# Kernel optimization log

Measured on AMD Instinct MI355X. Metric: run time of the kernel, lower is better.

Reference implementation:

```python
"""Hybrid diffusion / flow-matching backbone: DEPTH layers over latent tokens with an un-noised context prefix.

Inputs:
  x      (BATCH, SEQ, D_MODEL)     noisy latent tokens, flattened GRID_W-wide latent grid
  c      (BATCH, D_MODEL)          per-sample conditioning vector (timestep + pooled condition)
  ctx    (BATCH, CTX_LEN, D_MODEL) context tokens (no grid, no position)
  c_ctx  (D_MODEL,)                learned constant modulation vector for context tokens
  per-layer weights stacked along a leading DEPTH axis (direction-specific state-space /
  retention parameters carry an extra axis of size 2: 0 = forward, 1 = backward).
Output:
  (BATCH, SEQ, D_MODEL) latent stream after DEPTH layers.

Each layer (same weights for context and latent tokens):
  adaLN-modulated RMSNorm -> one combined input projection whose columns feed four parallel
  token mixers (A: multi-head latent attention, B: FNet 2-D Fourier mixing, C: bidirectional
  S5 diagonal state space + GLU, D: bidirectional chunkwise retention) -> each branch projected
  to D_MODEL, per-channel sigmoid gates (one per branch) -> sum -> output projection -> gated
  residual; then adaLN-modulated RMSNorm -> squared-ReLU MLP -> gated residual.
  Context tokens read only context tokens; latent tokens read context + latent tokens.
"""
import math
import jax
import jax.numpy as jnp
from jax import lax
import numpy as np

D_MODEL = 1024
BATCH = 8
SEQ = 2048
DEPTH = 2

GRID_W = 64
CTX_LEN = 256
N_BRANCH = 4
BRANCH_W = 256
NORM_EPS = 1e-6
ROPE_BASE = 10000.0
Q_BLOCK = 128
ADA_CHUNKS = 6
ADA_INIT = 0.3

MLA_HEADS = 4
MLA_NOPE = 64
MLA_ROPE = 32
MLA_QK = MLA_NOPE + MLA_ROPE
MLA_V = 64
Q_LORA = 256
KV_LORA = 128

FNET_GROUPS = 4
FNET_GW = BRANCH_W // FNET_GROUPS

S5_GROUP_CH = 16
S5_GROUPS = BRANCH_W // S5_GROUP_CH
S5_STATE = 64
S5_DT_MIN = 0.001
S5_DT_MAX = 0.1

RET_HEADS = 4
RET_HD = BRANCH_W // RET_HEADS
RET_CHUNK = 128

D_FF = 4 * D_MODEL

STATE_SIZES = (KV_LORA, MLA_ROPE, BRANCH_W, BRANCH_W, BRANCH_W)
MAIN_SIZES = (Q_LORA, BRANCH_W, BRANCH_W, BRANCH_W, N_BRANCH * D_MODEL)
STATE_COLS = sum(STATE_SIZES)
IN_COLS = STATE_COLS + sum(MAIN_SIZES)


def split_cols(z, sizes):
    return jnp.split(z, np.cumsum(sizes)[:-1].tolist(), axis=-1)


def rms_norm(x, w):
    xf = x.astype(jnp.float32)
    y = xf * lax.rsqrt(jnp.mean(xf * xf, axis=-1, keepdims=True) + NORM_EPS)
    return (y * w.astype(jnp.float32)).astype(x.dtype)


def ada_rms(x, w, shift, scale):
    return rms_norm(x, w) * (1.0 + scale) + shift


def rotary(x, pos):
    half = x.shape[-1] // 2
    freqs = ROPE_BASE ** (-jnp.arange(half, dtype=jnp.float32) / half)
    ang = pos.astype(jnp.float32)[:, None] * freqs
    cos = jnp.cos(ang)[:, None, :]
    sin = jnp.sin(ang)[:, None, :]
    xf = x.astype(jnp.float32)
    x1, x2 = xf[..., :half], xf[..., half:]
    return jnp.concatenate([x1 * cos - x2 * sin, x1 * sin + x2 * cos], axis=-1).astype(x.dtype)


def axial_rotary(x, rows, cols):
    h = x.shape[-1] // 2
    return jnp.concatenate([rotary(x[..., :h], rows), rotary(x[..., h:], cols)], axis=-1)


def mla_keys(kv_c, k_r, kv_norm, w_ukv, qk_k, rows, cols):
    B, L, _ = kv_c.shape
    kv = (rms_norm(kv_c, kv_norm) @ w_ukv).reshape(B, L, MLA_HEADS, MLA_NOPE + MLA_V)
    k_nope, v = kv[..., :MLA_NOPE], kv[..., MLA_NOPE:]
    k_r = jnp.broadcast_to(k_r[:, :, None, :], (B, L, MLA_HEADS, MLA_ROPE))
    k = rms_norm(jnp.concatenate([k_nope, k_r], axis=-1), qk_k)
    if rows is not None:
        k = jnp.concatenate([k[..., :MLA_NOPE], axial_rotary(k[..., MLA_NOPE:], rows, cols)], axis=-1)
    return k, v


def mla_queries(q_c, q_norm, w_uq, qk_q, rows, cols):
    B, L, _ = q_c.shape
    q = (rms_norm(q_c, q_norm) @ w_uq).reshape(B, L, MLA_HEADS, MLA_QK)
    q = rms_norm(q, qk_q)
    if rows is None:
        return q
    return jnp.concatenate([q[..., :MLA_NOPE], axial_rotary(q[..., MLA_NOPE:], rows, cols)], axis=-1)


def block_softmax_attention(q, k, v):
    B, Lq, H, dk = q.shape
    dv = v.shape[-1]
    nb = Lq // Q_BLOCK
    scale = dk ** -0.5
    qb = q.reshape(B, nb, Q_BLOCK, H, dk).swapaxes(0, 1)

    def attend(qi):
        s = jnp.einsum('bqhd,bkhd->bhqk', qi, k).astype(jnp.float32) * scale
        p = jax.nn.softmax(s, axis=-1).astype(v.dtype)
        return jnp.einsum('bhqk,bkhd->bqhd', p, v)

    o = lax.map(attend, qb)
    return o.swapaxes(0, 1).reshape(B, Lq, H * dv)


def fourier_mix(u):
    B, L, _ = u.shape
    ug = u.astype(jnp.float32).reshape(B, L, FNET_GROUPS, FNET_GW)
    y = jnp.fft.fft2(ug, axes=(1, 3), norm='ortho').real
    return y.reshape(B, L, BRANCH_W).astype(u.dtype)


def s5_discretise(lam_re, lam_im, log_step, b_re, b_im):
    lam = lax.complex(lam_re.astype(jnp.float32), lam_im.astype(jnp.float32))
    step = jnp.exp(log_step.astype(jnp.float32))[:, None]
    lam_bar = jnp.exp(lam * step)
    b = lax.complex(b_re.astype(jnp.float32), b_im.astype(jnp.float32))
    b_bar = ((lam_bar - 1.0) / lam)[..., None] * b
    return lam_bar, b_bar


def linear_recurrence_op(left, right):
    a_l, b_l = left
    a_r, b_r = right
    return a_l * a_r, a_r * b_l + b_r


def s5_scan(u, lam_bar, b_bar, x0, reverse):
    B, L, _ = u.shape
    ug = u.astype(jnp.float32).reshape(B, L, S5_GROUPS, S5_GROUP_CH).astype(jnp.complex64)
    bu = jnp.einsum('blgh,gph->blgp', ug, b_bar)
    if reverse:
        bu = jnp.flip(bu, axis=1)
    if x0 is not None:
        bu = bu.at[:, 0].add(lam_bar * x0)
    a = jnp.broadcast_to(lam_bar, bu.shape)
    _, xs = lax.associative_scan(linear_recurrence_op, (a, bu), axis=1)
    return jnp.flip(xs, axis=1) if reverse else xs


def s5_readout(u, xs_f, xs_b, c_f, c_b, d, w_glu):
    B, L, _ = u.shape
    y = (jnp.einsum('blgp,ghp->blgh', xs_f, c_f).real
         + jnp.einsum('blgp,ghp->blgh', xs_b, c_b).real)
    y = y.reshape(B, L, BRANCH_W).astype(u.dtype) + d * u
    y = jax.nn.gelu(y)
    val, gate = jnp.split(y @ w_glu, 2, axis=-1)
    return val * jax.nn.sigmoid(gate)


def retention_heads(t, pos):
    B, L, _ = t.shape
    t = t.reshape(B, L, RET_HEADS, RET_HD)
    if pos is not None:
        t = rotary(t, pos)
    return t.transpose(0, 2, 1, 3)


def retention_chunkwise(q, k, v, log_g, s0):
    B, H, L, dk = q.shape
    n = L // RET_CHUNK
    idx = jnp.arange(RET_CHUNK, dtype=jnp.float32)
    diff = idx[:, None] - idx[None, :]
    intra = jnp.where(diff >= 0, jnp.exp(log_g[:, None, None] * jnp.maximum(diff, 0.0)), 0.0)
    q_dec = jnp.exp(log_g[:, None] * (idx + 1.0))
    k_dec = jnp.exp(log_g[:, None] * (RET_CHUNK - 1.0 - idx))
    chunk_dec = jnp.exp(log_g * RET_CHUNK)

    def blocks(t):
        return t.astype(jnp.float32).reshape(B, H, n, RET_CHUNK, t.shape[-1]).transpose(2, 0, 1, 3, 4)

    def step(s, qkv):
        qi, ki, vi = qkv
        att = jnp.einsum('bhqd,bhkd->bhqk', qi, ki) * intra
        o = (jnp.einsum('bhqk,bhkv->bhqv', att, vi)
             + jnp.einsum('bhqd,bhdv->bhqv', qi * q_dec[..., None], s))
        s = s * chunk_dec[:, None, None] + jnp.einsum('bhkd,bhkv->bhdv', ki * k_dec[..., None], vi)
        return s, o

    s, o = lax.scan(step, s0, (blocks(q), blocks(k), blocks(v)))
    return o.transpose(1, 2, 0, 3, 4).reshape(B, H, L, -1), s


def retention_final_state(k, v, log_g):
    L = k.shape[2]
    w = jnp.exp(log_g[:, None] * (L - 1.0 - jnp.arange(L, dtype=jnp.float32)))
    return jnp.einsum('bhld,bhlv,hl->bhdv', k.astype(jnp.float32), v.astype(jnp.float32), w)


def retention_bidir(q, k, v, log_g_f, log_g_b, s0_f, s0_b):
    o_f, s_f = retention_chunkwise(q, k, v, log_g_f, s0_f)
    o_b, s_b = retention_chunkwise(jnp.flip(q, 2), jnp.flip(k, 2), jnp.flip(v, 2), log_g_b, s0_b)
    return o_f + jnp.flip(o_b, 2), s_f, s_b


def retention_output(o, g, gn_w):
    B, H, L, dv = o.shape
    of = o.astype(jnp.float32).transpose(0, 2, 1, 3)
    mu = jnp.mean(of, axis=-1, keepdims=True)
    var = jnp.mean(jnp.square(of - mu), axis=-1, keepdims=True)
    y = ((of - mu) * lax.rsqrt(var + NORM_EPS)).reshape(B, L, H * dv) * gn_w.astype(jnp.float32)
    return (jax.nn.silu(g.astype(jnp.float32)) * y).astype(g.dtype)


def merge_branches(o_a, o_b, o_c, o_d, gates, w_branch, w_out):
    B, L, _ = gates.shape
    o = jnp.stack([o_a.astype(gates.dtype), o_b.astype(gates.dtype),
                   o_c.astype(gates.dtype), o_d.astype(gates.dtype)], axis=2)
    y = jnp.einsum('blnw,nwd->blnd', o, w_branch)
    g = jax.nn.sigmoid(gates.reshape(B, L, N_BRANCH, D_MODEL).astype(jnp.float32)).astype(y.dtype)
    return jnp.sum(g * y, axis=2) @ w_out


def sq_relu_mlp(h, w1, w2):
    return jnp.square(jax.nn.relu(h @ w1)) @ w2


def setup_inputs(seed: int = 0) -> dict:
    key = jax.random.key(seed)
    ks = jax.random.split(key, 30)
    f32 = jnp.float32

    def nrm(i, shape, scale):
        return jax.random.normal(ks[i], shape, f32) * scale

    def gain(i, shape):
        return 1.0 + 0.01 * jax.random.normal(ks[i], shape, f32)

    Ld = DEPTH
    n_idx = jnp.arange(S5_STATE, dtype=f32)
    gamma0 = 1.0 - 2.0 ** (-5.0 - np.arange(RET_HEADS))
    logit0 = jnp.asarray(np.log(gamma0 / (1.0 - gamma0)), dtype=f32)
    s5_shape = (Ld, 2, S5_GROUPS, S5_STATE)
    return {
        'x': nrm(0, (BATCH, SEQ, D_MODEL), 1.0),
        'c': nrm(1, (BATCH, D_MODEL), 1.0),
        'ctx': nrm(2, (BATCH, CTX_LEN, D_MODEL), 1.0),
        'c_ctx': nrm(3, (D_MODEL,), 1.0),
        'ada_w': nrm(4, (Ld, D_MODEL, ADA_CHUNKS * D_MODEL), ADA_INIT * D_MODEL ** -0.5),
        'ada_b': nrm(5, (Ld, ADA_CHUNKS * D_MODEL), 0.01),
        'norm_mix_w': gain(6, (Ld, D_MODEL)),
        'norm_ffn_w': gain(7, (Ld, D_MODEL)),
        'w_in': nrm(8, (Ld, D_MODEL, IN_COLS), D_MODEL ** -0.5),
        'mla_q_norm': gain(9, (Ld, Q_LORA)),
        'mla_w_uq': nrm(10, (Ld, Q_LORA, MLA_HEADS * MLA_QK), Q_LORA ** -0.5),
        'mla_kv_norm': gain(11, (Ld, KV_LORA)),
        'mla_w_ukv': nrm(12, (Ld, KV_LORA, MLA_HEADS * (MLA_NOPE + MLA_V)), KV_LORA ** -0.5),
        'mla_qk_norm_q': gain(13, (Ld, MLA_QK)),
        'mla_qk_norm_k': gain(14, (Ld, MLA_QK)),
        's5_lam_re': -0.5 + nrm(15, s5_shape, 0.01),
        's5_lam_im': math.pi * n_idx + nrm(16, s5_shape, 0.01),
        's5_log_step': jax.random.uniform(ks[17], (Ld, 2, S5_GROUPS), f32,
                                          math.log(S5_DT_MIN), math.log(S5_DT_MAX)),
        's5_b_re': nrm(18, (Ld, 2, S5_GROUPS, S5_STATE, S5_GROUP_CH), (2 * S5_GROUP_CH) ** -0.5),
        's5_b_im': nrm(19, (Ld, 2, S5_GROUPS, S5_STATE, S5_GROUP_CH), (2 * S5_GROUP_CH) ** -0.5),
        's5_c_re': nrm(20, (Ld, 2, S5_GROUPS, S5_GROUP_CH, S5_STATE), (2 * S5_STATE) ** -0.5),
        's5_c_im': nrm(21, (Ld, 2, S5_GROUPS, S5_GROUP_CH, S5_STATE), (2 * S5_STATE) ** -0.5),
        's5_d': nrm(22, (Ld, BRANCH_W), 1.0),
        's5_w_glu': nrm(23, (Ld, BRANCH_W, 2 * BRANCH_W), BRANCH_W ** -0.5),
        'ret_decay_logit': logit0 + nrm(24, (Ld, 2, RET_HEADS), 0.01),
        'ret_gn_w': gain(25, (Ld, BRANCH_W)),
        'w_branch': nrm(26, (Ld, N_BRANCH, BRANCH_W, D_MODEL), BRANCH_W ** -0.5),
        'w_out': nrm(27, (Ld, D_MODEL, D_MODEL), D_MODEL ** -0.5),
        'ffn_w1': nrm(28, (Ld, D_MODEL, D_FF), D_MODEL ** -0.5),
        'ffn_w2': nrm(29, (Ld, D_FF, D_MODEL), D_FF ** -0.5),
    }


def reference(x, c, ctx, c_ctx, ada_w, ada_b, norm_mix_w, norm_ffn_w, w_in,
              mla_q_norm, mla_w_uq, mla_kv_norm, mla_w_ukv, mla_qk_norm_q, mla_qk_norm_k,
              s5_lam_re, s5_lam_im, s5_log_step, s5_b_re, s5_b_im, s5_c_re, s5_c_im,
              s5_d, s5_w_glu, ret_decay_logit, ret_gn_w, w_branch, w_out, ffn_w1, ffn_w2):
    f32 = jnp.float32
    B, L, _ = x.shape
    ROWS = L // GRID_W
    rows = jnp.repeat(jnp.arange(ROWS, dtype=f32), GRID_W)
    cols = jnp.tile(jnp.arange(GRID_W, dtype=f32), ROWS)
    pos = jnp.arange(L, dtype=f32)
    ret_scale = RET_HD ** -0.5
    zero_ret = jnp.zeros((B, RET_HEADS, RET_HD, RET_HD), f32)
    full_sizes = STATE_SIZES + MAIN_SIZES

    xl, xc = x, ctx
    for l in range(DEPTH):
        last = l == DEPTH - 1
        mod_l = (jax.nn.silu(c) @ ada_w[l] + ada_b[l])[:, None, :]
        mod_c = (jax.nn.silu(c_ctx) @ ada_w[l] + ada_b[l])[None, None, :]
        sh1, sc1, g1, sh2, sc2, g2 = jnp.split(mod_l, ADA_CHUNKS, axis=-1)
        csh1, csc1, cg1, csh2, csc2, cg2 = jnp.split(mod_c, ADA_CHUNKS, axis=-1)

        lam_f, bbar_f = s5_discretise(s5_lam_re[l, 0], s5_lam_im[l, 0], s5_log_step[l, 0],
                                      s5_b_re[l, 0], s5_b_im[l, 0])
        lam_b, bbar_b = s5_discretise(s5_lam_re[l, 1], s5_lam_im[l, 1], s5_log_step[l, 1],
                                      s5_b_re[l, 1], s5_b_im[l, 1])
        cmat_f = lax.complex(s5_c_re[l, 0].astype(f32), s5_c_im[l, 0].astype(f32))
        cmat_b = lax.complex(s5_c_re[l, 1].astype(f32), s5_c_im[l, 1].astype(f32))
        log_g_f = jax.nn.log_sigmoid(ret_decay_logit[l, 0].astype(f32))
        log_g_b = jax.nn.log_sigmoid(ret_decay_logit[l, 1].astype(f32))

        hc = ada_rms(xc, norm_mix_w[l], csh1, csc1)
        if last:
            zc = split_cols(hc @ w_in[l][:, :STATE_COLS], STATE_SIZES)
        else:
            zc = split_cols(hc @ w_in[l], full_sizes)
        k_ctx, v_ctx = mla_keys(zc[0], zc[1], mla_kv_norm[l], mla_w_ukv[l], mla_qk_norm_k[l], None, None)
        xs_cf = s5_scan(zc[2], lam_f, bbar_f, None, False)
        xs_cb = s5_scan(zc[2], lam_b, bbar_b, None, True)
        rk_c = retention_heads(zc[3], None) * ret_scale
        rv_c = retention_heads(zc[4], None)
        if last:
            s_f = retention_final_state(rk_c, rv_c, log_g_f)
            s_b = retention_final_state(jnp.flip(rk_c, 2), jnp.flip(rv_c, 2), log_g_b)
        else:
            rq_c = retention_heads(zc[7], None)
            o_ret_c, s_f, s_b = retention_bidir(rq_c, rk_c, rv_c, log_g_f, log_g_b, zero_ret, zero_ret)

        hl = ada_rms(xl, norm_mix_w[l], sh1, sc1)
        zl = split_cols(hl @ w_in[l], full_sizes)
        k_l, v_l = mla_keys(zl[0], zl[1], mla_kv_norm[l], mla_w_ukv[l], mla_qk_norm_k[l], rows, cols)
        q_l = mla_queries(zl[5], mla_q_norm[l], mla_w_uq[l], mla_qk_norm_q[l], rows, cols)
        o_a = block_softmax_attention(q_l, jnp.concatenate([k_ctx, k_l], axis=1),
                                      jnp.concatenate([v_ctx, v_l], axis=1))
        o_b = fourier_mix(zl[6])
        xs_f = s5_scan(zl[2], lam_f, bbar_f, xs_cf[:, -1], False)
        xs_b = s5_scan(zl[2], lam_b, bbar_b, xs_cb[:, 0], True)
        o_c = s5_readout(zl[2], xs_f, xs_b, cmat_f, cmat_b, s5_d[l], s5_w_glu[l])
        rq = retention_heads(zl[7], pos)
        rk = retention_heads(zl[3], pos) * ret_scale
        rv = retention_heads(zl[4], None)
        o_ret, _, _ = retention_bidir(rq, rk, rv, log_g_f, log_g_b, s_f, s_b)
        o_d = retention_output(o_ret, zl[8], ret_gn_w[l])
        xl_new = xl + g1 * merge_branches(o_a, o_b, o_c, o_d, zl[9], w_branch[l], w_out[l])
        xl_new = xl_new + g2 * sq_relu_mlp(ada_rms(xl_new, norm_ffn_w[l], sh2, sc2), ffn_w1[l], ffn_w2[l])

        if not last:
            q_cx = mla_queries(zc[5], mla_q_norm[l], mla_w_uq[l], mla_qk_norm_q[l], None, None)
            oc_a = block_softmax_attention(q_cx, k_ctx, v_ctx)
            oc_b = fourier_mix(zc[6])
            oc_c = s5_readout(zc[2], xs_cf, xs_cb, cmat_f, cmat_b, s5_d[l], s5_w_glu[l])
            oc_d = retention_output(o_ret_c, zc[8], ret_gn_w[l])
            xc = xc + cg1 * merge_branches(oc_a, oc_b, oc_c, oc_d, zc[9], w_branch[l], w_out[l])
            xc = xc + cg2 * sq_relu_mlp(ada_rms(xc, norm_ffn_w[l], csh2, csc2), ffn_w1[l], ffn_w2[l])
        xl = xl_new
    return xl
```

## Files before the change

kernel.hip:

```cpp
#include <hip/hip_runtime.h>
#include <cstdint>
#include <cstring>
#include <cstdio>

typedef unsigned short bf16_t;
typedef short bf16x8 __attribute__((ext_vector_type(8)));
typedef float f32x4 __attribute__((ext_vector_type(4)));

constexpr int DM = 1024, NB = 8, SEQ = 2048, CTX = 256, DEPTH = 2;
constexpr int RL = NB * SEQ;
constexpr int RC = NB * CTX;
constexpr int RT = RL + RC;
constexpr int INC = 6048;
constexpr int ZW = 2048;
constexpr int C_KVC = 0, C_KR = 128, C_S5 = 160, C_RK = 416, C_RV = 672, C_QC = 928, C_FU = 1184, C_RQ = 1440, C_RG = 1696, C_GATE = 1952;
constexpr int C_OC = C_RK;
constexpr int DFF = 4096;
constexpr int TCH = 64;
constexpr int NCH = RT / TCH;
constexpr float EPS = 1e-6f;
#define PI_D 3.14159265358979323846

__device__ __forceinline__ float bf2f(bf16_t v) { return __uint_as_float(((unsigned)v) << 16); }
__device__ __forceinline__ bf16_t f2bf(float f) { unsigned u = __float_as_uint(f); return (bf16_t)((u + 0x7fffu + ((u >> 16) & 1u)) >> 16); }
// ... 69 lines not shown
            const int e = ht + i * 256;
            { const int m = e >> 5, k = e & 31; float v = 0.f; if (valid && m0 + m < M && k0 + k < K) v = A(b, m0 + m, k0 + k); sA[m][k] = f2bf(v); }
            { const int k = e >> 6, n = e & 63; float v = 0.f; if (valid && n0 + n < N && k0 + k < K) v = B(b, k0 + k, n0 + n); sB[n][k] = f2bf(v); }
        }
        __syncthreads();
        bf16x8 af[2], bfr[2];
#pragma unroll
        for (int i = 0; i < 2; ++i) { af[i] = *(const bf16x8*)&sA[wm + i * 16 + fr][fq * 8]; bfr[i] = *(const bf16x8*)&sB[wn + i * 16 + fr][fq * 8]; }
#pragma unroll
        for (int i = 0; i < 2; ++i)
#pragma unroll
            for (int j = 0; j < 2; ++j) accm[i][j] = __builtin_amdgcn_mfma_f32_16x16x32_bf16(af[i], bfr[j], accm[i][j], 0, 0, 0);
    }
    if (valid) {
#pragma unroll
        for (int i = 0; i < 2; ++i)
#pragma unroll
            for (int j = 0; j < 2; ++j)
#pragma unroll
                for (int rr = 0; rr < 4; ++rr) {
                    const int m = m0 + wm + i * 16 + fq * 4 + rr, n = n0 + wn + j * 16 + fr;
                    if (m < M && n < N) E(b, m, n, accm[i][j][rr]);
                }
    }
}
template <class AF, class BF, class EF>
__device__ __forceinline__ void gemm_phase(unsigned char* lds, const AF& A, const BF& B, const EF& E, int nbatch, int M, int N, int K) {
    PH_IDS; const int tid = tid_, half = tid >> 8, ht = tid & 255;
    bf16_t (*sA)[40] = (bf16_t (*)[40])(lds + half * 10240);
    bf16_t (*sB)[40] = (bf16_t (*)[40])(lds + half * 10240 + 5120);
    const int tm = (M + 63) >> 6, tn = (N + 63) >> 6, total = nbatch * tm * tn;
    for (int it0 = bid_ * 2; it0 < total; it0 += G_ * 2) {
        const int it = it0 + half; const bool valid = it < total;
        const int itc = valid ? it : 0;
        const int b = itc / (tm * tn), r = itc % (tm * tn), m0 = (r / tn) * 64, n0 = (r % tn) * 64;
        gemm_tile(A, B, E, valid, b, m0, n0, M, N, K, sA, sB, ht);
    }
    __syncthreads();
}
template <class T> static T zeroed() { T t; memset((void*)&t, 0, sizeof(T)); return t; }

struct A_bf16 { const bf16_t* p; long long ld; long long coff;
    __device__ float operator()(int, int m, int k) const { return bf2f(p[(size_t)m * ld + coff + k]); } };
struct A_bf16_scaled { const bf16_t* p; long long ld; long long coff; const float* rs; long long rsi; const float* w;
    __device__ float operator()(int, int m, int k) const { return bf2f(p[(size_t)m * ld + coff + k]) * rs[(size_t)m * 2 + rsi] * w[k]; } };
struct B_f32 { const float* p; long long ld; long long coff;
    __device__ float operator()(int, int k, int n) const { return p[(size_t)k * ld + coff + n]; } };
struct E_bf16 { bf16_t* p; long long ld; long long coff;
    __device__ void operator()(int, int m, int n, float v) const { p[(size_t)m * ld + coff + n] = f2bf(v); } };

#define XB_TMO      128
#define XB_XCNT(j)  (256  + 64 * (j))
#define XB_XSUB(j)  (1280 + 64 * (j))
#define XB_XGEN(j)  (2304 + 64 * (j))
#define XB_TOP      3328
#define XB_TOPGEN   3392
#define XCD_BAR_WORDS 3456
#define XB_SPIN_CAP (1u << 18)
__device__ __forceinline__ unsigned xb_ld(unsigned* p)              { return __hip_atomic_load(p, __ATOMIC_RELAXED, __HIP_MEMORY_SCOPE_AGENT); }
__device__ __forceinline__ unsigned xb_add(unsigned* p, unsigned v) { return __hip_atomic_fetch_add(p, v, __ATOMIC_RELAXED, __HIP_MEMORY_SCOPE_AGENT); }
__device__ __forceinline__ unsigned xb_xcc_id() { return (unsigned)__builtin_amdgcn_s_getreg((3 << 11) | 20) & 0xFu; }
#define XB_SPIN(cond, bar) do { unsigned _sp = 0; while (cond) { __builtin_amdgcn_s_sleep(1); \
    if ((++_sp & 255u) == 0u) { if (xb_ld(&(bar)[XB_TMO])) break; if (_sp > XB_SPIN_CAP) { atomicAdd(&(bar)[XB_TMO], 1u); break; } } } } while (0)
struct XcdBarrier { unsigned* bar; unsigned x; volatile LAS unsigned* st; };
__device__ __forceinline__ XcdBarrier xcd_barrier_post(unsigned* bar, volatile LAS unsigned* st) {
    XcdBarrier b; b.bar = bar; b.x = xb_xcc_id(); b.st = st;
    if (threadIdx.x == 0) (void)xb_add(&bar[XB_XCNT(b.x)], 1u);
    return b;
}
__device__ __forceinline__ void xcd_barrier_complete(unsigned* bar, unsigned x, unsigned& nloc, unsigned& nx) {
    const unsigned G = gridDim.x * gridDim.y * gridDim.z;
    unsigned sum, cnt, mine, sp = 0u;
    for (;;) {
        sum = 0u; cnt = 0u; mine = 0u;
#pragma unroll
        for (unsigned j = 0; j < 16; ++j) { const unsigned c = xb_ld(&bar[XB_XCNT(j)]); sum += c; cnt += (c > 0u) ? 1u : 0u; mine = (j == x) ? c : mine; }
        if (sum == G) break;
        __builtin_amdgcn_s_sleep(1);
        if ((++sp & 255u) == 0u) { if (xb_ld(&bar[XB_TMO])) break; if (sp > XB_SPIN_CAP) { atomicAdd(&bar[XB_TMO], 1u); break; } }
    }
    nloc = mine > 0u ? mine : 1u; nx = cnt > 0u ? cnt : 1u;
}
__device__ __forceinline__ void xcd_barrier(const XcdBarrier& b) {
    asm volatile("s_waitcnt vmcnt(0)" ::: "memory");
    __syncthreads();
    if (threadIdx.x == 0) {
        unsigned* bar = b.bar;
        __builtin_amdgcn_s_waitcnt(0);
        unsigned nloc = b.st[0], nx = b.st[1];
        if (nloc == 0u) { xcd_barrier_complete(bar, b.x, nloc, nx); b.st[0] = nloc; b.st[1] = nx; }
        const unsigned old = xb_add(&bar[XB_XSUB(b.x)], 1u);
        const unsigned gen = old / nloc;
        if (old + 1u == (gen + 1u) * nloc) {
            __builtin_amdgcn_fence(__ATOMIC_RELEASE, "agent");
            asm volatile("s_waitcnt vmcnt(0)" ::: "memory");
            const unsigned og = xb_add(&bar[XB_TOP], 1u);
            const unsigned tg = og / nx;
            if (og + 1u == (tg + 1u) * nx) xb_add(&bar[XB_TOPGEN], 1u);
            else XB_SPIN(xb_ld(&bar[XB_TOPGEN]) == tg, bar);
            __builtin_amdgcn_fence(__ATOMIC_ACQUIRE, "agent");
            xb_add(&bar[XB_XGEN(b.x)], 1u);
            asm volatile("s_waitcnt vmcnt(0)" ::: "memory");
        } else {
            XB_SPIN(xb_ld(&bar[XB_XGEN(b.x)]) == gen, bar);
            __builtin_amdgcn_fence(__ATOMIC_ACQUIRE, "agent");
            asm volatile("s_waitcnt vmcnt(0)" ::: "memory");
        }
    }
    __syncthreads();
}

__device__ __forceinline__ void dep_signal_x(unsigned* ctr, unsigned* sub, unsigned nloc) {
    asm volatile("s_waitcnt vmcnt(0)" ::: "memory");
    __syncthreads();
    if (threadIdx.x == 0) { const unsigned old = xb_add(sub, 1u);
        if (old + 1u == nloc) { __builtin_amdgcn_fence(__ATOMIC_RELEASE, "agent"); asm volatile("s_waitcnt vmcnt(0)" ::: "memory"); (void)xb_add(ctr, nloc); } }
}
__device__ __forceinline__ void dep_spin(unsigned* ctr, unsigned need, unsigned* bar) {
    XB_SPIN(xb_ld(ctr) < need, bar);
    __builtin_amdgcn_fence(__ATOMIC_ACQUIRE, "agent");
    asm volatile("s_waitcnt vmcnt(0)" ::: "memory");
}
namespace pg8 {
typedef unsigned u32x4 __attribute__((ext_vector_type(4)));
constexpr int BM = 256, BK = 64, HALF = 128, HTB = HALF * BK * 2, STAGE_BYTES = 8 * HTB, NXCD = 8, WGM = 8;
__device__ __forceinline__ int lds_byte(int r, int c) { const int st = (r >> 4) * 2 + (c >> 5), rr = r & 15, cc = c & 31, ob = rr * 64 + cc * 2; return st * 1024 + (ob ^ (((ob >> 9) & 1) << 5)); }
__device__ __forceinline__ void stage_rc(int b, int& R, int& C) { const int st = b / 1024, sb = b % 1024, swz = sb ^ (((sb >> 9) & 1) << 5); R = (st >> 1) * 16 + swz / 64; C = (st & 1) * 32 + (swz % 64) / 2; }
__device__ __forceinline__ int perm32(int rho) { const int n = rho >> 4, i = rho & 15; return 8 * (i >> 2) + 4 * n + (i & 3); }
struct Unit { const char* A; const char* B; unsigned lda, ldb; int nt, pm, pn, kind, aux; };
__device__ __forceinline__ unsigned cvt_pk_bf16(float lo, float hi) { unsigned r; asm volatile("v_cvt_pk_bf16_f32 %0, %1, %2" : "=v"(r) : "v"(lo), "v"(hi)); return r; }
__device__ __forceinline__ bool static_tile(int nM, int nN, int G, int c, int i, int& pm, int& pn) {
    const int nwg = nM * nN; const long L = (long)i * G + c; if (L >= nwg) return false;
    int wgid = (int)L; { const int q = nwg / NXCD, r = nwg % NXCD, xcd = wgid % NXCD, off = wgid / NXCD; wgid = (xcd < r ? xcd * (q + 1) : r * (q + 1) + (xcd - r) * q) + off; }
    const int nig = WGM * nN, gid = wgid / nig, fm = gid * WGM, gsz = (nM - fm) < WGM ? (nM - fm) : WGM;
    pm = fm + ((wgid % nig) % gsz); pn = (wgid % nig) / gsz; return true;
}
template <class Epi, class Sched>
__device__ __forceinline__ void gemm_phase(LAS unsigned char* lds, const Sched& S, const Epi& E) {
    const int tid = l_tid(), wid = __builtin_amdgcn_readfirstlane(tid >> 6), lane = tid & 63, wr = wid >> 2, wc = wid & 3, fr = lane & 15, fq = lane >> 4;
    int sR0, sC20;
    { int R, C; stage_rc(tid * 16, R, C); sR0 = R; sC20 = C * 2; }
#define PG8_R(i) (sR0 + 64 * (i))
#define PG8_RB(i) ((PG8_R(i) & ~31) + perm32(PG8_R(i) & 31))
    const size_t kstep = (size_t)(BK * 2);
    const unsigned ldsw = (unsigned)wid * 1024u;
    const int aoff = lds_byte(wr * 64 + fr, fq * 8), boff = lds_byte(wc * 32 + fr, fq * 8);
#define PG8_SA(b, h) (((b) * 2 + (h)) * HTB)
#define PG8_SB(b, h) ((4 + (b) * 2 + (h)) * HTB)
#define PG8_STAGE_A(bufoff, gbase, ld) do { \
        __builtin_amdgcn_global_load_lds((const unsigned*)((const char*)(gbase) + (unsigned)(PG8_R(0) * (ld) + sC20)), (LAS unsigned*)(lds + (bufoff) + ldsw), 16, 0, 0); \
        __builtin_amdgcn_global_load_lds((const unsigned*)((const char*)(gbase) + (unsigned)(PG8_R(1) * (ld) + sC20)), (LAS unsigned*)(lds + (bufoff) + ldsw + 8192), 16, 0, 0); } while (0)
#define PG8_STAGE_B(bufoff, gbase, ld) do { \
        __builtin_amdgcn_global_load_lds((const unsigned*)((const char*)(gbase) + (unsigned)(PG8_RB(0) * (ld) + sC20)), (LAS unsigned*)(lds + (bufoff) + ldsw), 16, 0, 0); \
        __builtin_amdgcn_global_load_lds((const unsigned*)((const char*)(gbase) + (unsigned)(PG8_RB(1) * (ld) + sC20)), (LAS unsigned*)(lds + (bufoff) + ldsw + 8192), 16, 0, 0); } while (0)
#define PG8_LDA(dst, b, h) do { _Pragma("unroll") for (int m = 0; m < 4; ++m) _Pragma("unroll") for (int k = 0; k < 2; ++k) dst[m][k] = *(const LAS bf16x8*)(lds + PG8_SA(b, h) + aoff + m * 2048 + k * 1024); } while (0)
#define PG8_LDB(dst, b, h) do { _Pragma("unroll") for (int n = 0; n < 2; ++n) _Pragma("unroll") for (int k = 0; k < 2; ++k) dst[n][k] = *(const LAS bf16x8*)(lds + PG8_SB(b, h) + boff + n * 2048 + k * 1024); } while (0)
#define PG8_MMA(ai, bj, At, Bt) do { __builtin_amdgcn_s_setprio(1); _Pragma("unroll") for (int m = 0; m < 4; ++m) _Pragma("unroll") for (int n = 0; n < 2; ++n) _Pragma("unroll") for (int k = 0; k < 2; ++k) \
        acc[ai][bj][m][n] = __builtin_amdgcn_mfma_f32_16x16x32_bf16(Bt[n][k], At[m][k], acc[ai][bj][m][n], 0, 0, 0); __builtin_amdgcn_s_setprio(0); } while (0)
#define PG8_WAIT_V(n) asm volatile("s_waitcnt vmcnt(" #n ")" ::: "memory")
#define PG8_WAIT_L(n) asm volatile("s_waitcnt lgkmcnt(" #n ")" ::: "memory")
#define PG8_BAR __builtin_amdgcn_s_barrier()
#define PG8_SCHED __builtin_amdgcn_sched_barrier(0)
    Unit cur, nxt; int ui = 0;
    if (!S.next(0, cur)) return;
    f32x4 prev_;
    if constexpr (Epi::PRE) { E.pre_issue(cur, tid, prev_); E.pre_commit(tid, 0, prev_); }
    f32x4 acc[2][2][4][2];
#pragma unroll
    for (int a = 0; a < 2; ++a)
#pragma unroll
        for (int b = 0; b < 2; ++b)
#pragma unroll
            for (int m = 0; m < 4; ++m)
#pragma unroll
                for (int n = 0; n < 2; ++n) acc[a][b][m][n] = (f32x4){0.f, 0.f, 0.f, 0.f};
    bf16x8 At[4][2], B0[2][2], B1[2][2];
    const char* cA = cur.A; const char* cB = cur.B;
    int clda = cur.lda, cldb = cur.ldb;
    PG8_STAGE_B(PG8_SB(0, 0), cB, cldb); PG8_STAGE_B(PG8_SB(0, 1), cB + (size_t)HALF * cldb, cldb); PG8_STAGE_A(PG8_SA(0, 0), cA, clda); PG8_STAGE_A(PG8_SA(0, 1), cA + (size_t)HALF * clda, clda);
    if (wr == 1) PG8_BAR;
    PG8_WAIT_V(2); PG8_BAR;
    PG8_STAGE_B(PG8_SB(1, 0), cB + kstep, cldb); PG8_STAGE_A(PG8_SA(1, 0), cA + kstep, clda); PG8_STAGE_B(PG8_SB(1, 1), cB + (size_t)HALF * cldb + kstep, cldb);
    PG8_WAIT_V(6); PG8_BAR;
    for (;;) {
        const bool has_next = S.next(ui + 1, nxt);
        const char* nA = has_next ? nxt.A : cA; const char* nB = has_next ? nxt.B : cB;
        const int nlda = has_next ? (int)nxt.lda : clda, nldb = has_next ? (int)nxt.ldb : cldb;
        const int nt = cur.nt;
        for (int t = 0; t < nt; t += 2) {
            const bool last = (t == nt - 2);
            const char* a1 = cA + (size_t)(t + 1) * kstep;
            const char* a2 = last ? nA : cA + (size_t)(t + 2) * kstep; const char* b2 = last ? nB : cB + (size_t)(t + 2) * kstep;
            const char* a3 = a2 + kstep; const char* b3 = b2 + kstep;
            const int lda2 = last ? nlda : clda, ldb2 = last ? nldb : cldb;
            PG8_LDB(B0, 0, 0); PG8_LDB(B1, 0, 1); PG8_SCHED; PG8_LDA(At, 0, 0); PG8_STAGE_A(PG8_SA(1, 1), a1 + (size_t)HALF * clda, clda);
            PG8_WAIT_V(8); PG8_WAIT_L(0); PG8_BAR; PG8_MMA(0, 0, At, B0); PG8_MMA(0, 1, At, B1); PG8_BAR; PG8_SCHED;
            PG8_LDA(At, 0, 1); PG8_STAGE_B(PG8_SB(0, 0), b2, ldb2); PG8_STAGE_B(PG8_SB(0, 1), b2 + (size_t)HALF * ldb2, ldb2); PG8_STAGE_A(PG8_SA(0, 0), a2, lda2);
            PG8_WAIT_V(8); PG8_WAIT_L(0); PG8_BAR; PG8_MMA(1, 0, At, B0); PG8_MMA(1, 1, At, B1); PG8_BAR; PG8_SCHED;
            PG8_LDB(B0, 1, 0); PG8_LDB(B1, 1, 1); PG8_SCHED; PG8_LDA(At, 1, 0); PG8_STAGE_A(PG8_SA(0, 1), a2 + (size_t)HALF * lda2, lda2);
            PG8_WAIT_V(8); PG8_WAIT_L(0); PG8_BAR; PG8_MMA(0, 0, At, B0); PG8_MMA(0, 1, At, B1); PG8_BAR; PG8_SCHED;
            PG8_LDA(At, 1, 1); PG8_STAGE_B(PG8_SB(1, 0), b3, ldb2); PG8_STAGE_B(PG8_SB(1, 1), b3 + (size_t)HALF * ldb2, ldb2); PG8_STAGE_A(PG8_SA(1, 0), a3, lda2);
            PG8_WAIT_V(8); PG8_WAIT_L(0); PG8_BAR; PG8_MMA(1, 0, At, B0); PG8_MMA(1, 1, At, B1); PG8_BAR; PG8_SCHED;
        }
        if (wr == 0) PG8_BAR;
        if constexpr (Epi::PRE) { if (has_next) E.pre_issue(nxt, tid, prev_); E(acc, cur, wr, wc, fr, fq, ui & 1); if (has_next) E.pre_commit(tid, (ui + 1) & 1, prev_); }
        else E(acc, cur, wr, wc, fr, fq);
        if (!has_next) break;
#pragma unroll
        for (int a = 0; a < 2; ++a)
#pragma unroll
            for (int b = 0; b < 2; ++b)
#pragma unroll
                for (int m = 0; m < 4; ++m)
#pragma unroll
                    for (int n = 0; n < 2; ++n) acc[a][b][m][n] = (f32x4){0.f, 0.f, 0.f, 0.f};
        cur = nxt; cA = nA; cB = nB; clda = nlda; cldb = nldb; ++ui;
        if (wr == 1) PG8_BAR;
    }
    PG8_WAIT_V(0);
    PG8_BAR;
#undef PG8_SA
#undef PG8_SB
#undef PG8_STAGE_A
#undef PG8_RB
#undef PG8_R
#undef PG8_STAGE_B
#undef PG8_LDA
#undef PG8_LDB
#undef PG8_MMA
#undef PG8_WAIT_V
#undef PG8_WAIT_L
#undef PG8_BAR
#undef PG8_SCHED
}
}

__device__ __forceinline__ pg8::u32x4 pack8(const f32x4 a, const f32x4 b) { pg8::u32x4 w; w.x = pg8::cvt_pk_bf16(a[0], a[1]); w.y = pg8::cvt_pk_bf16(a[2], a[3]); w.z = pg8::cvt_pk_bf16(b[0], b[1]); w.w = pg8::cvt_pk_bf16(b[2], b[3]); return w; }
__device__ __forceinline__ void unpack8(const pg8::u32x4 w, f32x4& a, f32x4& b) {
    a[0] = __uint_as_float(w.x << 16); a[1] = __uint_as_float(w.x & 0xffff0000u); a[2] = __uint_as_float(w.y << 16); a[3] = __uint_as_float(w.y & 0xffff0000u);
    b[0] = __uint_as_float(w.z << 16); b[1] = __uint_as_float(w.z & 0xffff0000u); b[2] = __uint_as_float(w.w << 16); b[3] = __uint_as_float(w.w & 0xffff0000u); }
namespace fa {
typedef float f32x16 __attribute__((ext_vector_type(16)));
typedef short s16x4 __attribute__((ext_vector_type(4)));
typedef unsigned u32x4 __attribute__((ext_vector_type(4)));
typedef unsigned u32x2 __attribute__((ext_vector_type(2)));
__device__ __forceinline__ s16x4 vtr(const LAS char* p) { return __builtin_bit_cast(s16x4, __builtin_amdgcn_ds_read_tr16_b64_v4i16((LAS s16x4*)p)); }
__device__ __forceinline__ unsigned pk2(float lo, float hi) { unsigned r; asm volatile("v_cvt_pk_bf16_f32 %0, %1, %2" : "=v"(r) : "v"(lo), "v"(hi)); return r; }
typedef __bf16 bf16v2_t __attribute__((ext_vector_type(2)));
typedef float f32v2_t __attribute__((ext_vector_type(2)));
__device__ __forceinline__ unsigned pk2n(float lo, float hi) { return __builtin_bit_cast(unsigned, __builtin_convertvector((f32v2_t){lo, hi}, bf16v2_t)); }
__device__ __forceinline__ bf16x8 pack_p(const f32x16& p, int base) { u32x4 w; w.x = pk2(p[base], p[base + 1]); w.y = pk2(p[base + 2], p[base + 3]); w.z = pk2(p[base + 4], p[base + 5]); w.w = pk2(p[base + 6], p[base + 7]); return __builtin_bit_cast(bf16x8, w); }
__device__ __forceinline__ int crow(int r, int hi) { return (r & 3) + 8 * (r >> 2) + 4 * hi; }
__device__ __forceinline__ void pv_tile(f32x16& o0, f32x16& o1, const LAS char* vb, const bf16x8 (&pf)[4]) {
#pragma unroll
    for (int ks = 0; ks < 4; ++ks) {
        const s16x4 a0 = vtr(vb + ks * 1024), a1 = vtr(vb + ks * 1024 + 512), b0 = vtr(vb + 4096 + ks * 1024), b1 = vtr(vb + 4096 + ks * 1024 + 512);
        const bf16x8 v0 = (bf16x8){a0[0], a0[1], a0[2], a0[3], a1[0], a1[1], a1[2], a1[3]}, v1 = (bf16x8){b0[0], b0[1], b0[2], b0[3], b1[0], b1[1], b1[2], b1[3]};
        o0 = __builtin_amdgcn_mfma_f32_32x32x16_bf16(v0, pf[ks], o0, 0, 0, 0);
        o1 = __builtin_amdgcn_mfma_f32_32x32x16_bf16(v1, pf[ks], o1, 0, 0, 0);
    }
}
constexpr int KP_A = 208, KT_A = 64 * KP_A, VT = 8192, BUF_A = KT_A + VT;
constexpr int KP_R = 144, KT_R = 64 * KP_R, BUF_R = KT_R + VT;
}

#define GSTRIDE(gi, total) for (int gi = bid_ * NT + tid_; gi < (total); gi += G_ * NT)
__device__ __forceinline__ void ph_mod(unsigned char* lds, const float* c, const float* c_ctx, const float* ada_w, const float* ada_b, float* mod) { PH_IDS;
    LAS float* sl = (LAS float*)lds;
    LAS float* red = sl + 9 * 1024;
    for (int e = tid_; e < 9 * 1024; e += NT) { const int j = e >> 10, k = e & 1023; const float v = j < 8 ? c[j * 1024 + k] : c_ctx[k]; sl[e] = siluf_(v); }
    __syncthreads();
    const int nn = tid_ & 63, ks = tid_ >> 6;
    for (int u = bid_; u < 2 * 96; u += G_) {
        const int l = u / 96, n = (u % 96) * 64 + nn;
        float acc[9];
#pragma unroll
        for (int j = 0; j < 9; ++j) acc[j] = 0.f;
        const float* w = ada_w + ((size_t)l * 1024 + ks * 128) * 6144 + n;
#pragma unroll 4
        for (int k4 = 0; k4 < 32; ++k4) {
            const float w0 = w[(size_t)(4 * k4) * 6144], w1 = w[(size_t)(4 * k4 + 1) * 6144], w2 = w[(size_t)(4 * k4 + 2) * 6144], w3 = w[(size_t)(4 * k4 + 3) * 6144];
#pragma unroll
            for (int j = 0; j < 9; ++j) { const f32x4 s4 = *(const LAS f32x4*)(sl + j * 1024 + ks * 128 + 4 * k4); acc[j] += s4[0] * w0 + s4[1] * w1 + s4[2] * w2 + s4[3] * w3; } }
        __syncthreads();
#pragma unroll
        for (int j = 0; j < 9; ++j) red[(ks * 9 + j) * 64 + nn] = acc[j];
        __syncthreads();
        for (int e = tid_; e < 9 * 64; e += NT) { const int j = e >> 6, q = e & 63; float sum = 0.f;
#pragma unroll
            for (int r = 0; r < 8; ++r) sum += red[(r * 9 + j) * 64 + q];
            const int col = (u % 96) * 64 + q; mod[((size_t)l * 9 + j) * 6144 + col] = sum + ada_b[l * 6144 + col]; }
    }
    __syncthreads();
}
__device__ __forceinline__ void ph_trig(float* trig, bf16_t* d64) { PH_IDS; GSTRIDE(i, 2048) { const float xx = (float)i * (1.f / 1024.f); trig[i] = cospif(xx); trig[2048 + i] = sinpif(xx); }
    GSTRIDE(i, 128 * 64) { const int n = i >> 6, c = i & 63, m = n & 63; const float xx = (float)((m * c) & 63) * (1.f / 32.f); d64[i] = f2bf(n < 64 ? cospif(xx) : sinpif(xx)); } }
__device__ __forceinline__ double2 lam_pow(double re, double im, double dt, int k) {
    const double m = (double)__expf((float)(re * dt * k));
    double xx = im * dt * (double)k * 0.318309886183790671538;
    xx -= 2.0 * rint(xx * 0.5);
    const float xf = (float)xx;
    return make_double2(m * (double)cospif(xf), m * (double)sinpif(xf));
}
__device__ __forceinline__ void ph_s5_lp(int l, const float* lam_re, const float* lam_im, const float* log_step, const float* b_re, const float* b_im, float2* LP, float2* BB, float* lamT) { PH_IDS;
    GSTRIDE(it, 2 * 16 * 64 * 81) {
        const int i = it / 81, k = it % 81;
        const int d = i / 1024, g = (i / 64) % 16, p = i % 64;
        const size_t li = ((size_t)(l * 2 + d) * 16 + g) * 64 + p;
        const double re = lam_re[li], im = lam_im[li], dt = (double)expf(log_step[(l * 2 + d) * 16 + g]);
        if (k <= 64) {
            const double2 v = lam_pow(re, im, dt, k); LP[(size_t)i * 65 + k] = make_float2((float)v.x, (float)v.y);
            if (k == 64) { lamT[((size_t)(g * 2 + d) * 64 + p) * 2 + 0] = (float)v.x; lamT[((size_t)(g * 2 + d) * 64 + p) * 2 + 1] = (float)v.y; }
        } else {
            const int h = k - 65;
            const double2 l1 = lam_pow(re, im, dt, 1);
            const double nr = l1.x - 1.0, ni = l1.y, den = re * re + im * im;
            const double fr = (nr * re + ni * im) / den, fi = (ni * re - nr * im) / den;
            const double br = b_re[li * 16 + h], bi = b_im[li * 16 + h]; BB[(size_t)i * 16 + h] = make_float2((float)(fr * br - fi * bi), (float)(fr * bi + fi * br));
        }
    }
}
__device__ __forceinline__ void ph_s5_tz(unsigned char* lds_, int l, const float2* LP, const float2* BB, const float* c_re, const float* c_im, float* TZD, int vb, int vg) { PH_IDS;
    typedef float f32x2_ __attribute__((ext_vector_type(2)));
    LAS f32x2_* sC = (LAS f32x2_*)lds_;
    LAS f32x2_* sL = sC + 16 * 64;
    LAS f32x2_* sB = sL + 64 * 8;
    for (int it = vb; it < 256; it += vg) {
        const int u = it >> 3, ts = it & 7, g = u >> 1, d = u & 1;
        const size_t cb = (((size_t)(l * 2 + d) * 16 + g) * 16) * 64, gb = (size_t)d * 16 + g;
        const float cr0 = c_re[cb + tid_], ci0 = c_im[cb + tid_], cr1 = c_re[cb + NT + tid_], ci1 = c_im[cb + NT + tid_];
        const float2 lpv = LP[gb * 64 * 65 + (size_t)(tid_ >> 3) * 65 + ts * 8 + (tid_ & 7)];
        const float2 bb0 = BB[gb * 64 * 16 + tid_], bb1 = BB[gb * 64 * 16 + NT + tid_];
        __syncthreads();
        sC[tid_] = (f32x2_){cr0, ci0}; sC[NT + tid_] = (f32x2_){cr1, ci1}; sL[tid_] = (f32x2_){lpv.x, lpv.y}; sB[tid_] = (f32x2_){bb0.x, bb0.y}; sB[NT + tid_] = (f32x2_){bb1.x, bb1.y};
        __syncthreads();
        const int pair = tid_ & 127, tl = pair >> 4, h = pair & 15, qg = tid_ >> 7;
        f32x4 acc = (f32x4){0.f, 0.f, 0.f, 0.f};
#pragma unroll 4
        for (int p = 0; p < 64; ++p) {
            const f32x2_ c = sC[h * 64 + p], lp = sL[p * 8 + tl];
            const float er = c.x * lp.x - c.y * lp.y, ei = c.x * lp.y + c.y * lp.x;
            const f32x4 b01 = *(const LAS f32x4*)&sB[p * 16 + 4 * qg], b23 = *(const LAS f32x4*)&sB[p * 16 + 4 * qg + 2];
            acc[0] += er * b01[0] - ei * b01[1]; acc[1] += er * b01[2] - ei * b01[3]; acc[2] += er * b23[0] - ei * b23[1]; acc[3] += er * b23[2] - ei * b23[3];
        }
        *(f32x4*)(TZD + (((gb * 64) + ts * 8 + tl) * 16 + h) * 16 + 4 * qg) = acc;
    }
    __syncthreads();
}
__device__ __forceinline__ void ph_s5_ms(const float2* LP, const float2* BB, bf16_t* MST, int vb, int vg) { PH_IDS;
    for (int i0 = vb * NT + tid_; i0 < 16 * 256 * 128; i0 += 3 * vg * NT) {
        float2 lp[3]; f32x4 bb[3][4];
#pragma unroll
        for (int k = 0; k < 3; ++k) { const int i = i0 + k * vg * NT;
            if (i < 16 * 256 * 128) { const int g = i / (256 * 128), n = (i / 128) % 256, sh0 = (i % 128) * 8, d = n >> 7, p = n & 63, s = sh0 >> 4, hp0 = sh0 & 15;
                const size_t gi = ((size_t)d * 16 + g) * 64 + p;
                lp[k] = LP[gi * 65 + (d == 0 ? 63 - s : s)];
#pragma unroll
                for (int q = 0; q < 4; ++q) bb[k][q] = *(const f32x4*)(BB + gi * 16 + hp0 + 2 * q); } }
#pragma unroll
        for (int k = 0; k < 3; ++k) { const int i = i0 + k * vg * NT;
            if (i < 16 * 256 * 128) { const int g = i / (256 * 128), n = (i / 128) % 256, sh0 = (i % 128) * 8, im = (n >> 6) & 1;
                float v[8];
#pragma unroll
                for (int q = 0; q < 4; ++q) { v[2 * q] = im ? lp[k].x * bb[k][q][1] + lp[k].y * bb[k][q][0] : lp[k].x * bb[k][q][0] - lp[k].y * bb[k][q][1];
                    v[2 * q + 1] = im ? lp[k].x * bb[k][q][3] + lp[k].y * bb[k][q][2] : lp[k].x * bb[k][q][2] - lp[k].y * bb[k][q][3]; }
                *(pg8::u32x4*)(MST + ((size_t)g * 256 + n) * 1024 + sh0) = pack8((f32x4){v[0], v[1], v[2], v[3]}, (f32x4){v[4], v[5], v[6], v[7]}); } }
    }
}
__device__ __forceinline__ void ph_s5_qo(int l, const float2* LP, const float* c_re, const float* c_im, bf16_t* QOT, int vb, int vg) { PH_IDS;
    for (int i = vb * NT + tid_; i < 16 * 1024 * 32; i += vg * NT) {
        const int g = i / (1024 * 32), th = (i / 32) % 1024, j0 = (i % 32) * 8, d = j0 >> 7, im = (j0 >> 6) & 1, p0 = j0 & 63, t = th >> 4, h = th & 15;
        const size_t ci = (((size_t)(l * 2 + d) * 16 + g) * 16 + h) * 64 + p0;
        const int e = d == 0 ? t + 1 : 64 - t;
        float v[8];
#pragma unroll
        for (int q = 0; q < 8; ++q) { const float cr = c_re[ci + q], cim = c_im[ci + q]; const float2 lp = LP[(((size_t)d * 16 + g) * 64 + p0 + q) * 65 + e]; v[q] = im ? -(cr * lp.y + cim * lp.x) : cr * lp.x - cim * lp.y; }
        *(pg8::u32x4*)(QOT + ((size_t)g * 1024 + th) * 256 + j0) = pack8((f32x4){v[0], v[1], v[2], v[3]}, (f32x4){v[4], v[5], v[6], v[7]});
    }
}
__device__ __forceinline__ void ph_wmf(const float* w, const float* mod, float* wmf) { PH_IDS;
    GSTRIDE(i, 9 * 1024) { const int b = i >> 10, c = i & 1023; wmf[i] = w[c] * (1.f + mod[(size_t)b * 6144 + 4 * 1024 + c]); }
}
__device__ __forceinline__ void ph_cf_mfma(unsigned char* lds_, const bf16_t* W1T, const float* mod, float* cf, int vb, int vg) {
    const int tid = l_tid(), lane = tid & 63, kk = __builtin_amdgcn_readfirstlane(tid >> 6), i16 = lane & 15, kq = lane >> 4;
    LAS float* red = (LAS float*)lds_;
    for (int nt = vb; nt < 256; nt += vg) {
        f32x4 acc = (f32x4){0.f, 0.f, 0.f, 0.f};
#pragma unroll
        for (int s4 = 0; s4 < 4; ++s4) { const int k0 = kk * 128 + s4 * 32 + kq * 8;
            pg8::u32x4 aw = (pg8::u32x4){0u, 0u, 0u, 0u};
            if (i16 < 9) { const float* sp = mod + (size_t)i16 * 6144 + 3 * 1024 + k0; aw = pack8(*(const f32x4*)sp, *(const f32x4*)(sp + 4)); }
            const bf16x8 bw = *(const bf16x8*)(W1T + (size_t)(nt * 16 + i16) * 1024 + k0);
            acc = __builtin_amdgcn_mfma_f32_16x16x32_bf16(__builtin_bit_cast(bf16x8, aw), bw, acc, 0, 0, 0); }
        __syncthreads();
#pragma unroll
        for (int r = 0; r < 4; ++r) red[(kk * 16 + 4 * kq + r) * 16 + i16] = acc[r];
        __syncthreads();
        if (tid < 144) { float a = 0.f;
#pragma unroll
            for (int w = 0; w < 8; ++w) a += red[w * 256 + tid];
            cf[(size_t)(tid >> 4) * DFF + nt * 16 + (tid & 15)] = a; }
    }
    __syncthreads();
}
template <int XIN>
__device__ __forceinline__ void ph_adarms(const void* xlat, const void* xctx, const float* w, const float* mod, int sh_chunk, int sc_chunk, bf16_t* out, int nrows) { PH_IDS;
    const int wave = (bid_ * NT + tid_) >> 6, lane = tid_ & 63, nw = (G_ * NT) >> 6;
    f32x4 wv[4];
#pragma unroll
    for (int j = 0; j < 4; ++j) wv[j] = *(const f32x4*)(w + j * 256 + lane * 4);
    for (int row0 = wave; row0 < nrows; row0 += 3 * nw) {
        f32x4 v[3][4], sc[3][4], sh[3][4];
#pragma unroll
        for (int k = 0; k < 3; ++k) { const int row = row0 + k * nw;
            if (row < nrows) {
                if constexpr (XIN == 0) { const float* x = row < RL ? (const float*)xlat + (size_t)row * DM : (const float*)xctx + (size_t)(row - RL) * DM;
#pragma unroll
                    for (int j = 0; j < 4; ++j) v[k][j] = *(const f32x4*)(x + j * 256 + lane * 4); }
                else { const bf16_t* x = row < RL ? (const bf16_t*)xlat + (size_t)row * DM : (const bf16_t*)xctx + (size_t)(row - RL) * DM;
#pragma unroll
                    for (int j = 0; j < 4; ++j) { const fa::u32x2 r = *(const fa::u32x2*)(x + j * 256 + lane * 4); v[k][j] = (f32x4){__uint_as_float(r.x << 16), __uint_as_float(r.x & 0xffff0000u), __uint_as_float(r.y << 16), __uint_as_float(r.y & 0xffff0000u)}; } }
                const float* mrow = mod + (size_t)row_modidx(row) * 6144;
#pragma unroll
                for (int j = 0; j < 4; ++j) { const int c0 = j * 256 + lane * 4; sc[k][j] = *(const f32x4*)(mrow + sc_chunk * 1024 + c0); sh[k][j] = *(const f32x4*)(mrow + sh_chunk * 1024 + c0); }
            } }
#pragma unroll
        for (int k = 0; k < 3; ++k) { const int row = row0 + k * nw;
            if (row < nrows) {
                float ss = 0.f;
#pragma unroll
                for (int j = 0; j < 4; ++j) ss += v[k][j][0] * v[k][j][0] + v[k][j][1] * v[k][j][1] + v[k][j][2] * v[k][j][2] + v[k][j][3] * v[k][j][3];
#pragma unroll
                for (int o = 1; o < 64; o <<= 1) ss += __shfl_xor(ss, o);
                const float rstd = rsqrtf(ss * (1.f / DM) + EPS);
#pragma unroll
                for (int j = 0; j < 4; ++j) { const int c0 = j * 256 + lane * 4;
                    const f32x4 y = v[k][j] * rstd * wv[j] * (sc[k][j] + 1.f) + sh[k][j];
                    fa::u32x2 o; o.x = fa::pk2(y[0], y[1]); o.y = fa::pk2(y[2], y[3]);
                    *(fa::u32x2*)(out + (size_t)row * DM + c0) = o; }
            } }
    }
}
__device__ __forceinline__ void ph_mla_stats(const bf16_t* Z, float* rs) { PH_IDS;
    const int wave = (bid_ * NT + tid_) >> 6, lane = tid_ & 63, nw = (G_ * NT) >> 6;
    for (int row = wave; row < RT; row += nw) {
        const bf16_t* z = Z + (size_t)row * ZW; float sq = 0.f, sk = 0.f;
#pragma unroll
        for (int j = 0; j < 4; ++j) { const float v = bf2f(z[C_QC + j * 64 + lane]); sq += v * v; }
#pragma unroll
        for (int j = 0; j < 2; ++j) { const float v = bf2f(z[C_KVC + j * 64 + lane]); sk += v * v; }
#pragma unroll
        for (int o = 1; o < 64; o <<= 1) { sq += __shfl_xor(sq, o); sk += __shfl_xor(sk, o); }
        if (lane == 0) { rs[(size_t)row * 2] = rsqrtf(sq * (1.f / 256) + EPS); rs[(size_t)row * 2 + 1] = rsqrtf(sk * (1.f / 128) + EPS); }
    }
}
__device__ __forceinline__ void ph_mla_post(const bf16_t* Z, const bf16_t* qraw, const bf16_t* kvraw, const float* qkq, const float* qkk, bf16_t* Q, bf16_t* Kb, bf16_t* Vb) { PH_IDS;
    GSTRIDE(gi, RT * 8) {
        const int row = gi >> 3, h = (gi >> 1) & 3, isk = gi & 1;
        const bool lat = row < RL; const int b = row_batch(row), t = lat ? (row & 2047) : ((row - RL) & 255);
        const int qi = lat ? t : 2048 + t, ki = lat ? 256 + t : t;
        float v[96];
        float ss = 0.f;
        if (!isk) {
#pragma unroll
            for (int i = 0; i < 96; ++i) v[i] = bf2f(qraw[(size_t)row * 384 + h * 96 + i]);
        } else {
#pragma unroll
            for (int i = 0; i < 64; ++i) v[i] = bf2f(kvraw[(size_t)row * 512 + h * 128 + i]);
#pragma unroll
            for (int i = 0; i < 32; ++i) v[64 + i] = bf2f(Z[(size_t)row * ZW + C_KR + i]);
        }
#pragma unroll
        for (int i = 0; i < 96; ++i) ss += v[i] * v[i];
        const float rr = rsqrtf(ss * (1.f / 96) + EPS) * (isk ? 1.f : 0.14724727430627066f);
        const float* wv = isk ? qkk : qkq;
#pragma unroll
        for (int i = 0; i < 96; ++i) v[i] = v[i] * rr * wv[i];
        if (lat) {
            const float prow = (float)(t >> 6), pcol = (float)(t & 63);
#pragma unroll
            for (int part = 0; part < 2; ++part) { const float pos = part ? pcol : prow; const int base = 64 + part * 16;
#pragma unroll
                for (int j = 0; j < 8; ++j) { const float fr = exp2f(-(float)j * (13.287712379549449f / 8.f)), a = pos * fr, cs = __cosf(a), sn = __sinf(a);
                    const float x1 = v[base + j], x2 = v[base + 8 + j]; v[base + j] = x1 * cs - x2 * sn; v[base + 8 + j] = x1 * sn + x2 * cs; } }
        }
        bf16_t* o = isk ? Kb + ((size_t)(b * 4 + h) * 2304 + ki) * 96 : Q + ((size_t)(b * 4 + h) * 2304 + qi) * 96;
#pragma unroll
        for (int i = 0; i < 96; ++i) o[i] = f2bf(v[i]);
        if (isk) { bf16_t* vo = Vb + ((size_t)(b * 4 + h) * 2304 + ki) * 64; for (int i = 0; i < 64; ++i) vo[i] = kvraw[(size_t)row * 512 + h * 128 + 64 + i]; }
    }
}
__device__ __forceinline__ void ph_attn(unsigned char* lds, const bf16_t* Q, const bf16_t* Kb, const bf16_t* Vb, bf16_t* Z, int with_ctx) { PH_IDS;
    float (*sK)[96] = (float (*)[96])lds; float (*sV)[64] = (float (*)[64])(lds + 32 * 96 * 4);
    const int nunits = 32 * (8 + (with_ctx ? 1 : 0));
    const int qt = tid_ & 255, dh = (tid_ >> 8) * 32;
    for (int u = bid_; u < nunits; u += G_) {
        const int bh = u % 32, qb = u / 32;
        const bool lat = qb < 8;
        const int qi = qb * 256 + qt, nkeys = lat ? 2304 : 256;
        float q[96], o[32];
        const bf16_t* qp = Q + ((size_t)bh * 2304 + qi) * 96;
#pragma unroll
        for (int i = 0; i < 96; ++i) q[i] = bf2f(qp[i]) * 0.10206207261596577f;
#pragma unroll
        for (int i = 0; i < 32; ++i) o[i] = 0.f;
        float mx = -1e30f, l = 0.f;
        for (int k0 = 0; k0 < nkeys; k0 += 32) {
            __syncthreads();
            for (int e = tid_; e < 32 * 96; e += NT) sK[e / 96][e % 96] = bf2f(Kb[((size_t)bh * 2304 + k0) * 96 + e]);
            for (int e = tid_; e < 32 * 64; e += NT) sV[e / 64][e % 64] = bf2f(Vb[((size_t)bh * 2304 + k0) * 64 + e]);
            __syncthreads();
#pragma unroll 1
            for (int j = 0; j < 32; ++j) { float a = 0.f;
#pragma unroll
                for (int i = 0; i < 96; ++i) a += q[i] * sK[j][i];
                if (a > mx) { const float corr = __expf(mx - a); mx = a; l *= corr;
#pragma unroll
                    for (int i = 0; i < 32; ++i) o[i] *= corr; }
                const float p = __expf(a - mx); l += p;
#pragma unroll
                for (int i = 0; i < 32; ++i) o[i] += p * sV[j][dh + i]; }
        }
        const int b = bh >> 2, h = bh & 3;
        const int row = lat ? b * 2048 + qi : RL + b * 256 + (qi - 2048);
        const float inv = 1.f / l;
#pragma unroll
        for (int i = 0; i < 32; ++i) Z[(size_t)row * ZW + C_QC + h * 64 + dh + i] = f2bf(o[i] * inv);
    }
    __syncthreads();
}
__device__ __forceinline__ void ph_f1(const bf16_t* Z, const float* trig, bf16_t* F1lat, bf16_t* F1ctx) { PH_IDS;
    GSTRIDE(gi, RT * 256) {
        const int row = gi >> 8, gm = gi & 255, g = gm >> 6, m = gm & 63;
        float a = 0.f, bsum = 0.f;
        const bf16_t* u = Z + (size_t)row * ZW + C_FU + g * 64;
        for (int c = 0; c < 64; ++c) { const float v = bf2f(u[c]); const int idx = ((m * c) & 63) * 32; a += v * trig[idx]; bsum += v * trig[2048 + idx]; }
        if (row < RL) { const int b = row >> 11, t = row & 2047; bf16_t* o = F1lat + ((size_t)(b * 256 + gm) * 2) * 2048; o[t] = f2bf(a); o[2048 + t] = f2bf(bsum); }
        else { const int r = row - RL, b = r >> 8, t = r & 255; bf16_t* o = F1ctx + ((size_t)(b * 256 + gm) * 2) * 256; o[t] = f2bf(a); o[256 + t] = f2bf(bsum); }
    }
}
struct A_dft { const float* trig; long long L; long long mul;
    __device__ float operator()(int, int k, int kk) const { const int part = kk >= (int)L, t = part ? kk - (int)L : kk; const int idx = (int)(((long long)k * t) & (L - 1)) * (int)mul; return part ? -trig[2048 + idx] : trig[idx]; } };
struct B_f1t { const bf16_t* p; long long L;
    __device__ float operator()(int b, int kk, int n) const { return bf2f(p[((size_t)(b * 256 + n)) * 2 * L + kk]); } };
struct E_fourier { bf16_t* Z; long long rowbase; long long L; double scale;
    __device__ void operator()(int b, int m, int n, float v) const { Z[((size_t)rowbase + (size_t)b * L + m) * ZW + C_FU + n] = f2bf(v * (float)scale); } };

struct A_s5u { const bf16_t* Z;
    __device__ float operator()(int g, int rc, int k) const { return bf2f(Z[((size_t)rc * 64 + (k >> 4)) * ZW + C_S5 + g * 16 + (k & 15)]); } };
struct B_ms { const bf16_t* MS; __device__ float operator()(int g, int k, int n) const { return bf2f(MS[((size_t)g * 1024 + k) * 256 + n]); } };
struct E_sloc { float* S; __device__ void operator()(int g, int rc, int n, float v) const { S[((size_t)rc * 16 + g) * 256 + n] = v; } };
__device__ __forceinline__ void ph_s5_scan(const float* SLOC, const float* lamT, float* XP) { PH_IDS;
    GSTRIDE(i, 8 * 16 * 2 * 64) {
        const int b = i / 2048, g = (i / 128) % 16, d = (i / 64) % 2, p = i % 64;
        const float lr = lamT[((size_t)(g * 2 + d) * 64 + p) * 2], li = lamT[((size_t)(g * 2 + d) * 64 + p) * 2 + 1];
        float xr = 0.f, xi = 0.f;
        for (int step = 0; step < 36; ++step) {
            int rc;
            if (d == 0) rc = step < 4 ? 256 + b * 4 + step : b * 32 + (step - 4);
            else rc = step < 4 ? 256 + b * 4 + (3 - step) : b * 32 + (31 - (step - 4));
            const size_t o = ((size_t)rc * 16 + g) * 256 + d * 128;
            XP[o + p] = xr; XP[o + 64 + p] = xi;
            const float sr = SLOC[o + p], si = SLOC[o + 64 + p];
            const float nr = lr * xr - li * xi + sr, ni = lr * xi + li * xr + si; xr = nr; xi = ni;
        }
    }
}
struct A_s5out { const bf16_t* Z; const float* XP;
    __device__ float operator()(int g, int rc, int k) const { return k < 1024 ? bf2f(Z[((size_t)rc * 64 + (k >> 4)) * ZW + C_S5 + g * 16 + (k & 15)]) : XP[((size_t)rc * 16 + g) * 256 + (k - 1024)]; } };
struct B_s5out { const float* TZ; const bf16_t* QO;
    __device__ float operator()(int g, int k, int n) const { if (k < 1024) { const int s = k >> 4, hp = k & 15, t = n >> 4, h = n & 15; return TZ[(((size_t)g * 127 + (t - s + 63)) * 16 + hp) * 16 + h]; } return bf2f(QO[((size_t)g * 256 + (k - 1024)) * 1024 + n]); } };
struct E_s5out { bf16_t* YG; __device__ void operator()(int g, int rc, int n, float v) const { YG[((size_t)rc * 64 + (n >> 4)) * 256 + g * 16 + (n & 15)] = f2bf(geluf_(v)); } };
__device__ __forceinline__ void ph_glu(const bf16_t* GL, bf16_t* Z) { PH_IDS;
    GSTRIDE(gi, RT * 256) {
        const int row = gi >> 8, j = gi & 255;
        const float val = bf2f(GL[(size_t)row * 512 + j]), gate = bf2f(GL[(size_t)row * 512 + 256 + j]);
        Z[(size_t)row * ZW + C_S5 + j] = f2bf(val * sigmoidf_(gate));
    }
}
__device__ __forceinline__ void ph_ret_prep(bf16_t* Z) { PH_IDS;
    GSTRIDE(gi, RT * 4 * 32) {
        const int row = gi >> 7, h = (gi >> 5) & 3, j = gi & 31;
        bf16_t* z = Z + (size_t)row * ZW;
        if (row < RL) {
            const int t = row & 2047; const float fr = exp2f(-(float)j * (13.287712379549449f / 32.f)), a = (float)t * fr, cs = cosf(a), sn = sinf(a);
            { const float x1 = bf2f(z[C_RQ + h * 64 + j]), x2 = bf2f(z[C_RQ + h * 64 + 32 + j]); z[C_RQ + h * 64 + j] = f2bf(x1 * cs - x2 * sn); z[C_RQ + h * 64 + 32 + j] = f2bf(x1 * sn + x2 * cs); }
            { const float x1 = bf2f(z[C_RK + h * 64 + j]), x2 = bf2f(z[C_RK + h * 64 + 32 + j]); z[C_RK + h * 64 + j] = f2bf((x1 * cs - x2 * sn) * 0.125f); z[C_RK + h * 64 + 32 + j] = f2bf((x1 * sn + x2 * cs) * 0.125f); }
        } else {
            z[C_RK + h * 64 + j] = f2bf(bf2f(z[C_RK + h * 64 + j]) * 0.125f); z[C_RK + h * 64 + 32 + j] = f2bf(bf2f(z[C_RK + h * 64 + 32 + j]) * 0.125f);
        }
    }
}
__device__ __forceinline__ void ph_ret(unsigned char* lds, bf16_t* Z, const float* decay_logit, const float* gn_w, int with_ctx) { PH_IDS;
    float (*sK)[64] = (float (*)[64])lds; float (*sV)[64] = (float (*)[64])(lds + 32 * 64 * 4);
    float* sred = (float*)(lds + 2 * 32 * 64 * 4);
    const int nunits = 32 * (8 + (with_ctx ? 1 : 0));
    const int qt = tid_ & 255, hh = tid_ >> 8, dh = hh * 32;
    for (int u = bid_; u < nunits; u += G_) {
        const int bh = u % 32, qb = u / 32, b = bh >> 2, h = bh & 3;
        const bool lat = qb < 8;
        const int qpos = lat ? qb * 256 + qt : qt;
        const int qrow = lat ? b * 2048 + qpos : RL + b * 256 + qpos;
        const float lgf = -log1pf(__expf(-decay_logit[h])) * 1.4426950408889634f, lgb = -log1pf(__expf(-decay_logit[4 + h])) * 1.4426950408889634f;
        float q[64], o[32];
#pragma unroll
        for (int i = 0; i < 64; ++i) q[i] = bf2f(Z[(size_t)qrow * ZW + C_RQ + h * 64 + i]);
#pragma unroll
        for (int i = 0; i < 32; ++i) o[i] = 0.f;
        const int nkeys = lat ? 2560 : 256;
        for (int k0 = 0; k0 < nkeys; k0 += 32) {
            int krow0, kpos0;
            if (lat) { if (k0 < 256) { krow0 = RL + b * 256 + k0; kpos0 = k0 - 256; } else if (k0 < 2304) { krow0 = b * 2048 + (k0 - 256); kpos0 = k0 - 256; } else { krow0 = RL + b * 256 + (k0 - 2304); kpos0 = 2048 + (k0 - 2304); } }
            else { krow0 = RL + b * 256 + k0; kpos0 = k0; }
            __syncthreads();
            for (int e = tid_; e < 32 * 64; e += NT) { const int j = e >> 6, i = e & 63; sK[j][i] = bf2f(Z[(size_t)(krow0 + j) * ZW + C_RK + h * 64 + i]); sV[j][i] = bf2f(Z[(size_t)(krow0 + j) * ZW + C_RV + h * 64 + i]); }
            __syncthreads();
#pragma unroll 1
            for (int j = 0; j < 32; ++j) { float a = 0.f;
#pragma unroll
                for (int i = 0; i < 64; ++i) a += q[i] * sK[j][i];
                const int dpos = qpos - (kpos0 + j);
                const float dec = dpos > 0 ? exp2f(lgf * (float)dpos) : (dpos < 0 ? exp2f(lgb * (float)(-dpos)) : 2.f);
                a *= dec;
#pragma unroll
                for (int i = 0; i < 32; ++i) o[i] += a * sV[j][dh + i]; }
        }
        float s1 = 0.f;
#pragma unroll
        for (int i = 0; i < 32; ++i) s1 += o[i];
        __syncthreads();
        sred[hh * 256 + qt] = s1;
        __syncthreads();
        const float mu = (sred[qt] + sred[256 + qt]) * (1.f / 64);
        float s2 = 0.f;
#pragma unroll
        for (int i = 0; i < 32; ++i) { const float d = o[i] - mu; s2 += d * d; }
        __syncthreads();
        sred[hh * 256 + qt] = s2;
        __syncthreads();
        const float rstd = rsqrtf((sred[qt] + sred[256 + qt]) * (1.f / 64) + EPS);
#pragma unroll
        for (int i = 0; i < 32; ++i) { const float gte = bf2f(Z[(size_t)qrow * ZW + C_RG + h * 64 + dh + i]); const float y = (o[i] - mu) * rstd * gn_w[h * 64 + dh + i];
            Z[(size_t)qrow * ZW + C_RQ + h * 64 + dh + i] = f2bf(siluf_(gte) * y); }
    }
    __syncthreads();
}
struct E_merge { const bf16_t* stash; bf16_t* MMp; long long first;
    __device__ void operator()(int, int m, int n, float v) const { const size_t i = (size_t)m * DM + n; const float t = sigmoidf_(v) * bf2f(stash[i]); MMp[i] = f2bf(first ? t : bf2f(MMp[i]) + t); } };
struct E_resid { const float* xlat; const float* xctx; float* olat; float* octx; const float* mod; long long gchunk;
    __device__ void operator()(int, int m, int n, float v) const {
        const float g = mod[(size_t)row_modidx(m) * 6144 + gchunk * 1024 + n];
        if (m < RL) olat[(size_t)m * DM + n] = xlat[(size_t)m * DM + n] + g * v; else octx[(size_t)(m - RL) * DM + n] = xctx[(size_t)(m - RL) * DM + n] + g * v; } };
struct E_relu2 { bf16_t* H; __device__ void operator()(int, int m, int n, float v) const { const float r = fmaxf(v, 0.f); H[(size_t)m * DFF + n] = f2bf(r * r); } };


__device__ __forceinline__ void ph_s5_sloc(unsigned char* lds_, const bf16_t* Z, const bf16_t* MST, float* SLOC) { PH_IDS;
    const int lane = tid_ & 63, wid = __builtin_amdgcn_readfirstlane(tid_ >> 6), c16 = lane & 15, kq = lane >> 4;
    LAS char* sm = (LAS char*)lds_;
    constexpr int CP = 64 * 32 + 16;
    for (int u = bid_; u < 256; u += G_) {
        const int g = u >> 4, nh = (u >> 3) & 1, sl = u & 7;
        const bf16_t* mp0 = MST + ((size_t)g * 256 + nh * 128 + wid * 16 + c16) * 1024 + 8 * kq;
        bf16x8 a[32];
#pragma unroll
        for (int ks = 0; ks < 32; ++ks) a[ks] = *(const bf16x8*)(mp0 + 32 * ks);
        pg8::u32x4 st[4];
#define SLOC_ISSUE(blk_) do { _Pragma("unroll") for (int i = 0; i < 4; ++i) { const int p = tid_ + NT * i, r = p >> 1, hf = p & 1; \
            st[i] = *(const pg8::u32x4*)(Z + ((size_t)(blk_) * 1024 + r) * ZW + C_S5 + g * 16 + 8 * hf); } } while (0)
        SLOC_ISSUE(sl);
        for (int blk = sl; blk < 18; blk += 8) {
            const int rcbase = blk * 16;
            __syncthreads();
#pragma unroll
            for (int i = 0; i < 4; ++i) { const int p = tid_ + NT * i, r = p >> 1, hf = p & 1; *(LAS pg8::u32x4*)(sm + (r >> 6) * CP + (r & 63) * 32 + hf * 16) = st[i]; }
            if (blk + 8 < 18) SLOC_ISSUE(blk + 8);
            __syncthreads();
            const LAS char* bp = sm + c16 * CP + (kq >> 1) * 32 + (kq & 1) * 16;
            f32x4 acc0 = (f32x4){0.f, 0.f, 0.f, 0.f}, acc1 = acc0;
#pragma unroll
            for (int ks = 0; ks < 32; ks += 2) {
                const bf16x8 b0 = *(const LAS bf16x8*)(bp + ks * 64), b1 = *(const LAS bf16x8*)(bp + (ks + 1) * 64);
                acc0 = __builtin_amdgcn_mfma_f32_16x16x32_bf16(a[ks], b0, acc0, 0, 0, 0);
                acc1 = __builtin_amdgcn_mfma_f32_16x16x32_bf16(a[ks + 1], b1, acc1, 0, 0, 0);
            }
            *(f32x4*)(SLOC + ((size_t)(rcbase + c16) * 16 + g) * 256 + nh * 128 + wid * 16 + 4 * kq) = acc0 + acc1;
        }
#undef SLOC_ISSUE
    }
    __syncthreads();
}
__device__ __forceinline__ void ph_s5_tzb(int l, const float* TZD, const float* s5d, bf16_t* TZB, const float* c_re, const float* c_im, bf16_t* CQ) { PH_IDS;
    GSTRIDE(e, 16 * 16 * 256) { const int g = e >> 12, h = (e >> 8) & 15, n = e & 255, d = n >> 7, im = (n >> 6) & 1, p = n & 63;
        const size_t ci = ((((size_t)(l * 2 + d) * 16 + g) * 16 + h) * 64) + p; CQ[e] = f2bf(im ? -c_im[ci] : c_re[ci]); }
    GSTRIDE(e, 16 * 127 * 64) { const int g = e / (127 * 64), r = e % (127 * 64), dd = r >> 6, h = (r >> 2) & 15, q4 = (r & 3) * 4;
        f32x4 v = (f32x4){0.f, 0.f, 0.f, 0.f};
        if (dd >= 63) v += *(const f32x4*)(TZD + ((((size_t)0 * 16 + g) * 64 + (dd - 63)) * 16 + h) * 16 + q4);
        if (dd <= 63) v += *(const f32x4*)(TZD + ((((size_t)1 * 16 + g) * 64 + (63 - dd)) * 16 + h) * 16 + q4);
        if (dd == 63 && (h >> 2) == (q4 >> 2)) v[h & 3] += s5d[g * 16 + h];
        fa::u32x2 w; w.x = fa::pk2(v[0], v[1]); w.y = fa::pk2(v[2], v[3]);
        *(fa::u32x2*)(TZB + ((size_t)(g * 127 + dd) * 16 + h) * 16 + (((q4 >> 3) ^ (h >> 3)) * 8 + (q4 & 7))) = w; }
}
__device__ __forceinline__ void ph_s5_out(unsigned char* lds_, const bf16_t* Z, const bf16_t* TZB, const bf16_t* CQ, const float2* LP, const float* SLOC, const float* lamT, bf16_t* YG, int nrct, int u0, int ustep) { PH_IDS;
    LAS char* sm = (LAS char*)lds_;
    constexpr int O_TZ = 0, O_XP = 65536, O_U = 73728, UP = 2064, O_SL = O_U + 16 * UP;
    const int lane = tid_ & 63, wid = __builtin_amdgcn_readfirstlane(tid_ >> 6), c16 = lane & 15, kq = lane >> 4;
    for (int u = u0; u < 16 * nrct; u += ustep) {
        const int g = u / nrct, rct = u % nrct, rcbase = rct * 16;
        const bool lat = rct < 16; const int b = rcbase >> 5, c0 = rcbase & 31;
        const int nsl = lat ? 36 : 16;
        pg8::u32x4 sT[8], sU[4]; f32x4 sS[5];
        { const pg8::u32x4* tsrc = (const pg8::u32x4*)(TZB + (size_t)g * 127 * 256);
#pragma unroll
          for (int i_ = 0; i_ < 8; ++i_) { const int e = tid_ + NT * i_; if (e < 127 * 32) sT[i_] = tsrc[e]; }
#pragma unroll
          for (int i_ = 0; i_ < 4; ++i_) { const int e = tid_ + NT * i_, rc = e >> 7, s_ = (e >> 1) & 63, hh = e & 1; sU[i_] = *(const pg8::u32x4*)(Z + ((size_t)(rcbase + rc) * 64 + s_) * ZW + C_S5 + g * 16 + hh * 8); }
#pragma unroll
          for (int i_ = 0; i_ < 5; ++i_) { const int e = tid_ + NT * i_, r = e >> 6, q4 = e & 63; const int rc = lat ? (r < 4 ? 256 + b * 4 + r : b * 32 + (r - 4)) : rcbase + r;
              if (e < nsl * 64) sS[i_] = *(const f32x4*)(SLOC + ((size_t)rc * 16 + g) * 256 + q4 * 4); } }
        typedef float f32x2v __attribute__((ext_vector_type(2)));
        f32x2v sLq[3]; pg8::u32x4 sCq = *(const pg8::u32x4*)(CQ + (size_t)g * 4096 + tid_ * 8);
#pragma unroll
        for (int i_ = 0; i_ < 3; ++i_) { const int e = tid_ + NT * i_;
            if (e < 1152) { const int e2 = e - 128, d_ = e < 128 ? (e >> 6) : ((e2 >> 6) & 1), p_ = e & 63, w_ = e2 >> 7, k_ = e < 128 ? 1 : (d_ == 0 ? 8 * w_ + 1 : 57 - 8 * w_);
                const float2 t_ = LP[(((size_t)d_ * 16 + g) * 64 + p_) * 65 + k_]; sLq[i_] = (f32x2v){t_.x, t_.y}; } }
// ... 94 lines not shown
        v[r] = on ? rot : v[r];
    }
}
__device__ __forceinline__ void ph_prep(bf16_t* Z, const bf16_t* WUQ, const bf16_t* WUKV, const bf16_t* D64, const float* qkq, const float* qkk,
                                        bf16_t* Q, bf16_t* Kb, bf16_t* Vb, bf16_t* F1lat, bf16_t* F1ctx, unsigned char* lds_) { PH_IDS;
    const int lane = tid_ & 63, wid = __builtin_amdgcn_readfirstlane(tid_ >> 6), c16 = lane & 15, kq = lane >> 4;
    LAS char* sm = (LAS char*)lds_;
    constexpr int P_KV = 336, P_QC = 528, O_KV = 0, O_QC = 24576, O_FU = 63488;
    for (int blk = bid_; blk < RT / 72; blk += G_) {
        const int row0 = blk * 72;
        __syncthreads();
#pragma unroll 1
        for (int hf = 0; hf < 3; ++hf) { pg8::u32x4 st[4];
#pragma unroll
          for (int i = 0; i < 4; ++i) { const int e = tid_ + NT * (4 * hf + i);
              if (e < 1440) st[i] = *(const pg8::u32x4*)(Z + (size_t)(row0 + e / 20) * ZW + C_KVC + (e % 20) * 8);
              else if (e < 3744) st[i] = *(const pg8::u32x4*)(Z + (size_t)(row0 + ((e - 1440) >> 5)) * ZW + C_QC + ((e - 1440) & 31) * 8);
              else if (e < 6048) st[i] = *(const pg8::u32x4*)(Z + (size_t)(row0 + ((e - 3744) >> 5)) * ZW + C_FU + ((e - 3744) & 31) * 8); }
#pragma unroll
          for (int i = 0; i < 4; ++i) { const int e = tid_ + NT * (4 * hf + i);
              if (e < 1440) *(LAS pg8::u32x4*)(sm + O_KV + (e / 20) * P_KV + (e % 20) * 16) = st[i];
              else if (e < 3744) *(LAS pg8::u32x4*)(sm + O_QC + ((e - 1440) >> 5) * P_QC + ((e - 1440) & 31) * 16) = st[i];
              else if (e < 6048) *(LAS pg8::u32x4*)(sm + O_FU + ((e - 3744) >> 5) * P_QC + ((e - 3744) & 31) * 16) = st[i]; } }
        __syncthreads();
#pragma unroll 1
      for (int pass3 = 0; pass3 < 2; ++pass3) {
        int rowc[3], rl[3]; bool valid[3];
#pragma unroll
        for (int tt = 0; tt < 3; ++tt) { const int o = 16 * (3 * pass3 + tt) + c16; valid[tt] = o < 72; rl[tt] = valid[tt] ? o : 71; rowc[tt] = row0 + rl[tt]; }
        if (wid < 4) {
            const int h = wid;
            f32x4 acc[6][3]; float ssq[3];
#pragma unroll
            for (int tt = 0; tt < 3; ++tt) { ssq[tt] = 0.f;
#pragma unroll
                for (int nt = 0; nt < 6; ++nt) acc[nt][tt] = (f32x4){0.f, 0.f, 0.f, 0.f}; }
#pragma unroll 4
            for (int ks = 0; ks < 8; ++ks) {
                bf16x8 bq[3], aw[6];
#pragma unroll
                for (int tt = 0; tt < 3; ++tt) { bq[tt] = *(const LAS bf16x8*)(sm + O_QC + rl[tt] * P_QC + (32 * ks + 8 * kq) * 2);
#pragma unroll
                    for (int e = 0; e < 8; ++e) { const float f = bf2f((bf16_t)bq[tt][e]); ssq[tt] += f * f; } }
#pragma unroll
                for (int nt = 0; nt < 6; ++nt) aw[nt] = *(const bf16x8*)(WUQ + (size_t)(h * 96 + 16 * nt + c16) * 256 + 32 * ks + 8 * kq);
#pragma unroll
                for (int nt = 0; nt < 6; ++nt)
#pragma unroll
                    for (int tt = 0; tt < 3; ++tt) acc[nt][tt] = __builtin_amdgcn_mfma_f32_16x16x32_bf16(aw[nt], bq[tt], acc[nt][tt], 0, 0, 0);
            }
#pragma unroll
            for (int tt = 0; tt < 3; ++tt) {
                float s1 = ssq[tt]; s1 += __shfl_xor(s1, 16); s1 += __shfl_xor(s1, 32);
                const float rstd = rsqrtf(s1 * (1.f / 256) + EPS);
                float ss = 0.f;
#pragma unroll
                for (int nt = 0; nt < 6; ++nt)
#pragma unroll
                    for (int r = 0; r < 4; ++r) ss += acc[nt][tt][r] * acc[nt][tt][r];
                ss += __shfl_xor(ss, 16); ss += __shfl_xor(ss, 32);
                const float fac = rstd * rsqrtf(rstd * rstd * ss * (1.f / 96) + EPS) * 0.14724727430627066f;
                const int row = rowc[tt]; const bool lat = row < RL; const int b = row_batch(row), t = lat ? (row & 2047) : ((row - RL) & 255), qi = lat ? t : 2048 + t;
                bf16_t* qo = Q + ((size_t)(b * 4 + h) * 2304 + qi) * 96 + 4 * kq;
#pragma unroll
                for (int nt = 0; nt < 6; ++nt) {
                    const f32x4 w = *(const f32x4*)(qkq + 16 * nt + 4 * kq);
                    float v[4];
#pragma unroll
                    for (int r = 0; r < 4; ++r) v[r] = acc[nt][tt][r] * fac * w[r];
                    if (nt >= 4) rope16(v, kq, nt == 4 ? (float)(t >> 6) : (float)(t & 63), lat);
                    fa::u32x2 o; o.x = fa::pk2(v[0], v[1]); o.y = fa::pk2(v[2], v[3]);
                    if (valid[tt]) *(fa::u32x2*)(qo + 16 * nt) = o;
                }
            }
        } else {
            const int h = wid - 4;
            float ssq[3], rstd[3];
#pragma unroll
            for (int tt = 0; tt < 3; ++tt) ssq[tt] = 0.f;
#pragma unroll 1
            for (int pass = 0; pass < 2; ++pass) {
                f32x4 acc[4][3];
#pragma unroll
                for (int tt = 0; tt < 3; ++tt)
#pragma unroll
                    for (int nt = 0; nt < 4; ++nt) acc[nt][tt] = (f32x4){0.f, 0.f, 0.f, 0.f};
#pragma unroll
                for (int ks = 0; ks < 4; ++ks) {
                    bf16x8 bq[3], aw[4];
#pragma unroll
                    for (int tt = 0; tt < 3; ++tt) { bq[tt] = *(const LAS bf16x8*)(sm + O_KV + rl[tt] * P_KV + (32 * ks + 8 * kq) * 2);
                        if (pass == 0) {
#pragma unroll
                            for (int e = 0; e < 8; ++e) { const float f = bf2f((bf16_t)bq[tt][e]); ssq[tt] += f * f; } } }
#pragma unroll
                    for (int nt = 0; nt < 4; ++nt) aw[nt] = *(const bf16x8*)(WUKV + (size_t)(h * 128 + pass * 64 + 16 * nt + c16) * 128 + 32 * ks + 8 * kq);
#pragma unroll
                    for (int nt = 0; nt < 4; ++nt)
#pragma unroll
                        for (int tt = 0; tt < 3; ++tt) acc[nt][tt] = __builtin_amdgcn_mfma_f32_16x16x32_bf16(aw[nt], bq[tt], acc[nt][tt], 0, 0, 0);
                }
#pragma unroll
                for (int tt = 0; tt < 3; ++tt) {
                    const int row = rowc[tt]; const bool lat = row < RL; const int b = row_batch(row), t = lat ? (row & 2047) : ((row - RL) & 255), ki = lat ? 256 + t : t;
                    if (pass == 0) {
                        float s1 = ssq[tt]; s1 += __shfl_xor(s1, 16); s1 += __shfl_xor(s1, 32);
                        rstd[tt] = rsqrtf(s1 * (1.f / 128) + EPS);
                        float kr[2][4];
#pragma unroll
                        for (int e = 0; e < 2; ++e) { const fa::u32x2 w = *(const LAS fa::u32x2*)(sm + O_KV + rl[tt] * P_KV + (128 + 16 * e + 4 * kq) * 2);
                            kr[e][0] = __uint_as_float(w.x << 16); kr[e][1] = __uint_as_float(w.x & 0xffff0000u); kr[e][2] = __uint_as_float(w.y << 16); kr[e][3] = __uint_as_float(w.y & 0xffff0000u); }
                        float ss = 0.f;
#pragma unroll
                        for (int nt = 0; nt < 4; ++nt)
#pragma unroll
                            for (int r = 0; r < 4; ++r) { acc[nt][tt][r] *= rstd[tt]; ss += acc[nt][tt][r] * acc[nt][tt][r]; }
#pragma unroll
                        for (int e = 0; e < 2; ++e)
#pragma unroll
                            for (int r = 0; r < 4; ++r) ss += kr[e][r] * kr[e][r];
                        ss += __shfl_xor(ss, 16); ss += __shfl_xor(ss, 32);
                        const float fac = rsqrtf(ss * (1.f / 96) + EPS);
                        bf16_t* ko = Kb + ((size_t)(b * 4 + h) * 2304 + ki) * 96 + 4 * kq;
#pragma unroll
                        for (int nt = 0; nt < 6; ++nt) {
                            const f32x4 w = *(const f32x4*)(qkk + 16 * nt + 4 * kq);
                            float v[4];
#pragma unroll
                            for (int r = 0; r < 4; ++r) v[r] = (nt < 4 ? acc[nt < 4 ? nt : 0][tt][r] : kr[nt < 4 ? 0 : nt - 4][r]) * fac * w[r];
                            if (nt >= 4) rope16(v, kq, nt == 4 ? (float)(t >> 6) : (float)(t & 63), lat);
                            fa::u32x2 o; o.x = fa::pk2(v[0], v[1]); o.y = fa::pk2(v[2], v[3]);
                            if (valid[tt]) *(fa::u32x2*)(ko + 16 * nt) = o;
                        }
                    } else {
                        bf16_t* vo = Vb + ((size_t)(b * 4 + h) * 2304 + ki) * 64 + 4 * kq;
#pragma unroll
                        for (int nt = 0; nt < 4; ++nt) { fa::u32x2 o; o.x = fa::pk2(acc[nt][tt][0] * rstd[tt], acc[nt][tt][1] * rstd[tt]); o.y = fa::pk2(acc[nt][tt][2] * rstd[tt], acc[nt][tt][3] * rstd[tt]);
                            if (valid[tt]) *(fa::u32x2*)(vo + 16 * nt) = o; }
                    }
                }
            }
        }
        {
            const int g = wid >> 1, part = wid & 1;
            f32x4 acc[4][3];
#pragma unroll
            for (int tt = 0; tt < 3; ++tt)
#pragma unroll
                for (int nt = 0; nt < 4; ++nt) acc[nt][tt] = (f32x4){0.f, 0.f, 0.f, 0.f};
#pragma unroll
            for (int ks = 0; ks < 2; ++ks) {
                bf16x8 au[3], bd[4];
#pragma unroll
                for (int tt = 0; tt < 3; ++tt) au[tt] = *(const LAS bf16x8*)(sm + O_FU + rl[tt] * P_QC + (g * 64 + 32 * ks + 8 * kq) * 2);
#pragma unroll
                for (int nt = 0; nt < 4; ++nt) bd[nt] = *(const bf16x8*)(D64 + (size_t)(part * 64 + 16 * nt + c16) * 64 + 32 * ks + 8 * kq);
#pragma unroll
                for (int nt = 0; nt < 4; ++nt)
#pragma unroll
                    for (int tt = 0; tt < 3; ++tt) acc[nt][tt] = __builtin_amdgcn_mfma_f32_16x16x32_bf16(au[tt], bd[nt], acc[nt][tt], 0, 0, 0);
            }
#pragma unroll
            for (int tt = 0; tt < 3; ++tt) {
                const int o4 = 16 * (3 * pass3 + tt) + 4 * kq; const int trow = row0 + o4;
                if (o4 < 72) {
                    const bool lat = trow < RL;
#pragma unroll
                    for (int nt = 0; nt < 4; ++nt) {
                        const int gm = g * 64 + 16 * nt + c16;
                        fa::u32x2 o; o.x = fa::pk2(acc[nt][tt][0], acc[nt][tt][1]); o.y = fa::pk2(acc[nt][tt][2], acc[nt][tt][3]);
                        if (lat) { const int b = trow >> 11, t0 = trow & 2047; *(fa::u32x2*)(F1lat + ((size_t)(b * 256 + gm) * 2 + part) * 2048 + t0) = o; }
                        else { const int rr = trow - RL, b = rr >> 8, t0 = rr & 255; *(fa::u32x2*)(F1ctx + ((size_t)(b * 256 + gm) * 2 + part) * 256 + t0) = o; }
                    }
                }
            }
        }
      }
#pragma unroll 1
        for (int it = tid_; it < 72 * 16; it += NT) {
            const int row = row0 + (it >> 4), h = (it >> 2) & 3, jg = it & 3;
            bf16_t* zq = Z + (size_t)row * ZW + C_RQ + h * 64 + 8 * jg; bf16_t* zk = Z + (size_t)row * ZW + C_RK + h * 64 + 8 * jg;
            const fa::u32x4 k1 = *(const fa::u32x4*)zk, k2 = *(const fa::u32x4*)(zk + 32);
            f32x4 ka, kb, kc, kd; unpack8(k1, ka, kb); unpack8(k2, kc, kd);
            if (row < RL) {
                const fa::u32x4 q1 = *(const fa::u32x4*)zq, q2 = *(const fa::u32x4*)(zq + 32);
                f32x4 qa, qb, qc, qd; unpack8(q1, qa, qb); unpack8(q2, qc, qd);
                const float tpos = (float)(row & 2047);
                float x1q[8] = {qa[0], qa[1], qa[2], qa[3], qb[0], qb[1], qb[2], qb[3]}, x2q[8] = {qc[0], qc[1], qc[2], qc[3], qd[0], qd[1], qd[2], qd[3]};
                float x1k[8] = {ka[0], ka[1], ka[2], ka[3], kb[0], kb[1], kb[2], kb[3]}, x2k[8] = {kc[0], kc[1], kc[2], kc[3], kd[0], kd[1], kd[2], kd[3]};
#pragma unroll
                for (int e = 0; e < 8; ++e) {
                    float rev = tpos * (__builtin_amdgcn_exp2f(-(float)(8 * jg + e) * (13.287712379549449f / 32.f)) * 0.15915494309189535f); rev -= floorf(rev);
                    const float cs = __builtin_amdgcn_cosf(rev), sn = __builtin_amdgcn_sinf(rev);
                    const float a = x1q[e], c = x2q[e]; x1q[e] = a * cs - c * sn; x2q[e] = a * sn + c * cs;
                    const float a2 = x1k[e], c2 = x2k[e]; x1k[e] = (a2 * cs - c2 * sn) * 0.125f; x2k[e] = (a2 * sn + c2 * cs) * 0.125f;
                }
                *(fa::u32x4*)zq = pack8((f32x4){x1q[0], x1q[1], x1q[2], x1q[3]}, (f32x4){x1q[4], x1q[5], x1q[6], x1q[7]});
                *(fa::u32x4*)(zq + 32) = pack8((f32x4){x2q[0], x2q[1], x2q[2], x2q[3]}, (f32x4){x2q[4], x2q[5], x2q[6], x2q[7]});
                *(fa::u32x4*)zk = pack8((f32x4){x1k[0], x1k[1], x1k[2], x1k[3]}, (f32x4){x1k[4], x1k[5], x1k[6], x1k[7]});
                *(fa::u32x4*)(zk + 32) = pack8((f32x4){x2k[0], x2k[1], x2k[2], x2k[3]}, (f32x4){x2k[4], x2k[5], x2k[6], x2k[7]});
            } else {
                *(fa::u32x4*)zk = pack8(ka * 0.125f, kb * 0.125f); *(fa::u32x4*)(zk + 32) = pack8(kc * 0.125f, kd * 0.125f);
            }
        }
    }
}

__device__ __forceinline__ void attn_tile(const LAS char* sm, int r32, int hi, int vrd, int buf, bool first, const bf16x8 (&qf)[6], fa::f32x16& negm, float& mrun, float& lsum, fa::f32x16& o0, fa::f32x16& o1) {
    using namespace fa;
    const LAS char* kb = sm + buf + r32 * KP_A + 16 * hi;
    f32x16 p0 = negm, p1 = negm;
#pragma unroll
    for (int st = 0; st < 6; ++st) {
        const bf16x8 k0 = *(const LAS bf16x8*)(kb + 32 * st), k1 = *(const LAS bf16x8*)(kb + 32 * KP_A + 32 * st);
        p0 = __builtin_amdgcn_mfma_f32_32x32x16_bf16(k0, qf[st], p0, 0, 0, 0);
        p1 = __builtin_amdgcn_mfma_f32_32x32x16_bf16(k1, qf[st], p1, 0, 0, 0);
    }
    float ta = fmaxf(fmaxf(p0[0], p0[1]), p1[0]), tb = fmaxf(fmaxf(p0[2], p0[3]), p1[1]);
    ta = fmaxf(fmaxf(ta, p1[2]), p1[3]);
#pragma unroll
    for (int r = 4; r < 16; r += 4) { ta = fmaxf(fmaxf(ta, p0[r]), p0[r + 1]); tb = fmaxf(fmaxf(tb, p0[r + 2]), p0[r + 3]); ta = fmaxf(fmaxf(ta, p1[r]), p1[r + 1]); tb = fmaxf(fmaxf(tb, p1[r + 2]), p1[r + 3]); }
    float tm = fmaxf(ta, tb);
    tm = fmaxf(tm, __shfl_xor(tm, 32));
    if (first || __any(tm > 0.f)) {
        const float dl = first ? tm : fmaxf(tm, 0.f), alpha = first ? 1.f : __builtin_amdgcn_exp2f(-dl);
        mrun += dl; lsum *= alpha;
#pragma unroll
        for (int r = 0; r < 16; ++r) { p0[r] -= dl; p1[r] -= dl; o0[r] *= alpha; o1[r] *= alpha; negm[r] = -mrun; }
    }
    float ps = 0.f, ps2 = 0.f;
#pragma unroll
    for (int r = 0; r < 16; ++r) { p0[r] = __builtin_amdgcn_exp2f(p0[r]); p1[r] = __builtin_amdgcn_exp2f(p1[r]); ps += p0[r]; ps2 += p1[r]; }
    lsum += ps + ps2;
    bf16x8 pf[4]; pf[0] = pack_p(p0, 0); pf[1] = pack_p(p0, 8); pf[2] = pack_p(p1, 0); pf[3] = pack_p(p1, 8);
    pv_tile(o0, o1, sm + buf + vrd, pf);
}
__device__ __forceinline__ void attn_pair(const LAS char* sm, int r32, int hi, int vrd, int bufA, int bufB, bool first, const bf16x8 (&qf)[6], fa::f32x16& negm, float& mrun, float& lsum, fa::f32x16& o0, fa::f32x16& o1) {
    using namespace fa;
    const LAS char* ka = sm + bufA + r32 * KP_A + 16 * hi; const LAS char* kb = sm + bufB + r32 * KP_A + 16 * hi;
    f32x16 a0 = negm, a1 = negm, b0 = negm, b1 = negm;
#pragma unroll
    for (int st = 0; st < 6; ++st) {
        const bf16x8 k0 = *(const LAS bf16x8*)(ka + 32 * st), k1 = *(const LAS bf16x8*)(ka + 32 * KP_A + 32 * st);
        a0 = __builtin_amdgcn_mfma_f32_32x32x16_bf16(k0, qf[st], a0, 0, 0, 0);
        a1 = __builtin_amdgcn_mfma_f32_32x32x16_bf16(k1, qf[st], a1, 0, 0, 0);
    }
    float carry = 0.f;
    {
        float ta = fmaxf(fmaxf(a0[0], a0[1]), a1[0]), tb = fmaxf(fmaxf(a0[2], a0[3]), a1[1]);
        ta = fmaxf(fmaxf(ta, a1[2]), a1[3]);
#pragma unroll
        for (int r = 4; r < 16; r += 4) { ta = fmaxf(fmaxf(ta, a0[r]), a0[r + 1]); tb = fmaxf(fmaxf(tb, a0[r + 2]), a0[r + 3]); ta = fmaxf(fmaxf(ta, a1[r]), a1[r + 1]); tb = fmaxf(fmaxf(tb, a1[r + 2]), a1[r + 3]); }
        float tm = fmaxf(ta, tb);
        tm = fmaxf(tm, __shfl_xor(tm, 32));
        if (first || __any(tm > 0.f)) {
            const float dl = first ? tm : fmaxf(tm, 0.f), alpha = first ? 1.f : __builtin_amdgcn_exp2f(-dl);
            mrun += dl; lsum *= alpha; carry = dl;
#pragma unroll
            for (int r = 0; r < 16; ++r) { a0[r] -= dl; a1[r] -= dl; o0[r] *= alpha; o1[r] *= alpha; negm[r] = -mrun; }
        }
    }
#pragma unroll
    for (int st = 0; st < 6; ++st) {
        const bf16x8 k0 = *(const LAS bf16x8*)(kb + 32 * st), k1 = *(const LAS bf16x8*)(kb + 32 * KP_A + 32 * st);
        b0 = __builtin_amdgcn_mfma_f32_32x32x16_bf16(k0, qf[st], b0, 0, 0, 0);
        b1 = __builtin_amdgcn_mfma_f32_32x32x16_bf16(k1, qf[st], b1, 0, 0, 0);
    }
    float ps = 0.f, ps2 = 0.f;
#pragma unroll
    for (int r = 0; r < 16; ++r) { a0[r] = __builtin_amdgcn_exp2f(a0[r]); a1[r] = __builtin_amdgcn_exp2f(a1[r]); ps += a0[r]; ps2 += a1[r]; }
    lsum += ps + ps2;
    bf16x8 pf[4]; pf[0] = pack_p(a0, 0); pf[1] = pack_p(a0, 8); pf[2] = pack_p(a1, 0); pf[3] = pack_p(a1, 8);
    pv_tile(o0, o1, sm + bufA + vrd, pf);
    {
        float ta = fmaxf(fmaxf(b0[0], b0[1]), b1[0]), tb = fmaxf(fmaxf(b0[2], b0[3]), b1[1]);
        ta = fmaxf(fmaxf(ta, b1[2]), b1[3]);
#pragma unroll
        for (int r = 4; r < 16; r += 4) { ta = fmaxf(fmaxf(ta, b0[r]), b0[r + 1]); tb = fmaxf(fmaxf(tb, b0[r + 2]), b0[r + 3]); ta = fmaxf(fmaxf(ta, b1[r]), b1[r + 1]); tb = fmaxf(fmaxf(tb, b1[r + 2]), b1[r + 3]); }
        float tm = fmaxf(ta, tb) - carry;
        tm = fmaxf(tm, __shfl_xor(tm, 32));
        if (__any(tm > 0.f) || __any(carry != 0.f)) {
            const float dl = fmaxf(tm, 0.f), alpha = __builtin_amdgcn_exp2f(-dl), sh = carry + dl;
            mrun += dl; lsum *= alpha;
#pragma unroll
            for (int r = 0; r < 16; ++r) { b0[r] -= sh; b1[r] -= sh; o0[r] *= alpha; o1[r] *= alpha; negm[r] = -mrun; }
        }
    }
    ps = 0.f; ps2 = 0.f;
#pragma unroll
    for (int r = 0; r < 16; ++r) { b0[r] = __builtin_amdgcn_exp2f(b0[r]); b1[r] = __builtin_amdgcn_exp2f(b1[r]); ps += b0[r]; ps2 += b1[r]; }
    lsum += ps + ps2;
    pf[0] = pack_p(b0, 0); pf[1] = pack_p(b0, 8); pf[2] = pack_p(b1, 0); pf[3] = pack_p(b1, 8);
    pv_tile(o0, o1, sm + bufB + vrd, pf);
}
__device__ __forceinline__ float vadd1(float a, float b) { float r; asm("v_add_f32 %0, %1, %2" : "=v"(r) : "v"(a), "v"(b)); return r; }
__device__ __forceinline__ float att_max(const fa::f32x16& p0, const fa::f32x16& p1) {
    float ta = fmaxf(fmaxf(p0[0], p0[1]), p1[0]), tb = fmaxf(fmaxf(p0[2], p0[3]), p1[1]);
    ta = fmaxf(fmaxf(ta, p1[2]), p1[3]);
#pragma unroll
    for (int r = 4; r < 16; r += 4) { ta = fmaxf(fmaxf(ta, p0[r]), p0[r + 1]); tb = fmaxf(fmaxf(tb, p0[r + 2]), p0[r + 3]); ta = fmaxf(fmaxf(ta, p1[r]), p1[r + 1]); tb = fmaxf(fmaxf(tb, p1[r + 2]), p1[r + 3]); }
    return fmaxf(ta, tb);
}
__device__ __forceinline__ void att_shift(float tm, bool first, float& mrun, float& lsum, fa::f32x16& o0, fa::f32x16& o1) {
    tm = fmaxf(tm, __shfl_xor(tm, 32));
    if (first || __any(tm > mrun + 8.f)) {
        const float dl = first ? 0.f : fmaxf(tm - mrun, 0.f), alpha = __builtin_amdgcn_exp2f(-dl);
        mrun = first ? tm : mrun + dl; lsum *= alpha;
#pragma unroll
        for (int r = 0; r < 16; ++r) { o0[r] *= alpha; o1[r] *= alpha; }
    }
}
__device__ __forceinline__ void att_qk_exp(const LAS char* kb, const bf16x8 (&qf)[6], float nm, fa::f32x16& n0, fa::f32x16& n1, fa::f32x16& p0, fa::f32x16& p1, float& lsum, bf16x8 (&pf)[4]) {
    const fa::f32x16 zero = {0.f, 0.f, 0.f, 0.f, 0.f, 0.f, 0.f, 0.f, 0.f, 0.f, 0.f, 0.f, 0.f, 0.f, 0.f, 0.f};
    bf16x8 kc0 = *(const LAS bf16x8*)kb, kc1 = *(const LAS bf16x8*)(kb + 32 * fa::KP_A);
    float ps = 0.f, ps2 = 0.f;
#pragma unroll
    for (int st = 0; st < 6; ++st) {
        bf16x8 kn0 = kc0, kn1 = kc1;
        if (st < 5) { kn0 = *(const LAS bf16x8*)(kb + 32 * (st + 1)); kn1 = *(const LAS bf16x8*)(kb + 32 * fa::KP_A + 32 * (st + 1)); }
        n0 = __builtin_amdgcn_mfma_f32_32x32x16_bf16(kc0, qf[st], st == 0 ? zero : n0, 0, 0, 0);
        n1 = __builtin_amdgcn_mfma_f32_32x32x16_bf16(kc1, qf[st], st == 0 ? zero : n1, 0, 0, 0);
        constexpr int lo[7] = {0, 2, 6, 8, 10, 14, 16};
#pragma unroll
        for (int r = lo[st]; r < lo[st + 1]; ++r) {
            p0[r] = __builtin_amdgcn_exp2f(vadd1(p0[r], nm)); p1[r] = __builtin_amdgcn_exp2f(vadd1(p1[r], nm));
            ps += p0[r]; ps += p1[r]; }
        kc0 = kn0; kc1 = kn1;
        __builtin_amdgcn_sched_barrier(0);
    }
    lsum += ps + ps2;
    pf[0] = fa::pack_p(p0, 0); pf[1] = fa::pack_p(p0, 8); pf[2] = fa::pack_p(p1, 0); pf[3] = fa::pack_p(p1, 8);
}
__device__ __forceinline__ void att_exp_pack(fa::f32x16& p0, fa::f32x16& p1, float nm, float& lsum, bf16x8 (&pf)[4]) {
    float ps = 0.f, ps2 = 0.f;
#pragma unroll
    for (int r = 0; r < 16; ++r) { p0[r] = __builtin_amdgcn_exp2f(vadd1(p0[r], nm)); p1[r] = __builtin_amdgcn_exp2f(vadd1(p1[r], nm)); ps += p0[r]; ps += p1[r]; }
    lsum += ps + ps2;
    pf[0] = fa::pack_p(p0, 0); pf[1] = fa::pack_p(p0, 8); pf[2] = fa::pack_p(p1, 0); pf[3] = fa::pack_p(p1, 8);
}
__device__ __forceinline__ float att_pv_max(fa::f32x16& o0, fa::f32x16& o1, const LAS char* vb, const bf16x8 (&pf)[4], const fa::f32x16& n0, const fa::f32x16& n1) {
    using namespace fa;
    float ta = n0[0], tb = n1[0];
    s16x4 a0 = vtr(vb), a1 = vtr(vb + 512), b0 = vtr(vb + 4096), b1 = vtr(vb + 4096 + 512);
#pragma unroll
    for (int ks = 0; ks < 4; ++ks) {
        s16x4 na0 = a0, na1 = a1, nb0 = b0, nb1 = b1;
        if (ks < 3) { na0 = vtr(vb + (ks + 1) * 1024); na1 = vtr(vb + (ks + 1) * 1024 + 512); nb0 = vtr(vb + 4096 + (ks + 1) * 1024); nb1 = vtr(vb + 4096 + (ks + 1) * 1024 + 512); }
        const bf16x8 v0 = (bf16x8){a0[0], a0[1], a0[2], a0[3], a1[0], a1[1], a1[2], a1[3]}, v1 = (bf16x8){b0[0], b0[1], b0[2], b0[3], b1[0], b1[1], b1[2], b1[3]};
        o0 = __builtin_amdgcn_mfma_f32_32x32x16_bf16(v0, pf[ks], o0, 0, 0, 0);
        o1 = __builtin_amdgcn_mfma_f32_32x32x16_bf16(v1, pf[ks], o1, 0, 0, 0);
#pragma unroll
        for (int r = 4 * ks; r < 4 * ks + 4; ++r) { ta = fmaxf(ta, n0[r]); tb = fmaxf(tb, n1[r]); }
        a0 = na0; a1 = na1; b0 = nb0; b1 = nb1;
        __builtin_amdgcn_sched_barrier(0);
    }
    return fmaxf(ta, tb);
}
__device__ __forceinline__ void ph_attn_mfma(unsigned char* lds_, const bf16_t* Q, const bf16_t* Kb, const bf16_t* Vb, bf16_t* Z, int with_ctx, int u0, int ustep) { PH_IDS;
    using namespace fa;
    LAS char* sm = (LAS char*)lds_;
    const int lane = tid_ & 63, wid = __builtin_amdgcn_readfirstlane(tid_ >> 6), r32 = lane & 31, hi = lane >> 5;
    const int nunits = 256 + (with_ctx ? 32 : 0);
    const int koff0 = (tid_ / 12) * KP_A + (tid_ % 12) * 16, koff1 = ((tid_ + 512) / 12) * KP_A + ((tid_ + 512) % 12) * 16;
    const int voff = KT_A + ((tid_ & 7) >> 2) * 4096 + (tid_ >> 3) * 64 + (tid_ & 3) * 16;
    const int vrd = KT_A + ((lane >> 4) & 1) * 32 + (lane & 3) * 8 + (4 * hi + ((lane & 15) >> 2)) * 64;
    for (int u = u0; u < nunits; u += ustep) {
        const bool lat = u < 256; const int bh = lat ? (u >> 3) : (u - 256), qb = lat ? (u & 7) : 8;
        const int ntile = lat ? 36 : 4;
        const char* Kg = (const char*)(Kb + (size_t)bh * 2304 * 96); const char* Vg = (const char*)(Vb + (size_t)bh * 2304 * 64);
        const bf16_t* Qg = Q + ((size_t)bh * 2304 + qb * 256 + wid * 32 + r32) * 96;
        bf16x8 qf[6];
#pragma unroll
        for (int st = 0; st < 6; ++st) qf[st] = *(const bf16x8*)(Qg + 16 * st + 8 * hi);
        f32x16 o0, o1;
#pragma unroll
        for (int r = 0; r < 16; ++r) { o0[r] = 0.f; o1[r] = 0.f; }
        float mrun = 0.f, lsum = 0.f;
        f32x16 negm;
#pragma unroll
        for (int r = 0; r < 16; ++r) negm[r] = 0.f;
        u32x4 ka0, ka1, va, kb0, kb1, vb;
#define ATT_LOAD(k0_, k1_, v_, tt) do { const char* kg_ = Kg + (size_t)(tt) * 12288; const char* vg_ = Vg + (size_t)(tt) * 8192; \
            k0_ = *(const u32x4*)(kg_ + tid_ * 16); if (tid_ < 256) k1_ = *(const u32x4*)(kg_ + (tid_ + 512) * 16); v_ = *(const u32x4*)(vg_ + tid_ * 16); } while (0)
#define ATT_WRITE(k0_, k1_, v_, bo) do { *(LAS u32x4*)(sm + (bo) + koff0) = k0_; if (tid_ < 256) *(LAS u32x4*)(sm + (bo) + koff1) = k1_; *(LAS u32x4*)(sm + (bo) + voff) = v_; } while (0)
        ka1 = (u32x4){0u, 0u, 0u, 0u}; kb1 = ka1;
        const int npair = ntile >> 1;
        ATT_LOAD(ka0, ka1, va, 0); ATT_LOAD(kb0, kb1, vb, 1);
        __syncthreads();
        ATT_WRITE(ka0, ka1, va, 0); ATT_WRITE(kb0, kb1, vb, BUF_A);
        if (npair > 1) { ATT_LOAD(ka0, ka1, va, 2); ATT_LOAD(kb0, kb1, vb, 3); }
        __syncthreads();
        f32x16 a0, a1, b0, b1;
#pragma unroll
        for (int r = 0; r < 16; ++r) { a0[r] = 0.f; a1[r] = 0.f; }
        { const LAS char* kq0 = sm + r32 * KP_A + 16 * hi;
#pragma unroll
          for (int st = 0; st < 6; ++st) { const bf16x8 k0 = *(const LAS bf16x8*)(kq0 + 32 * st), k1 = *(const LAS bf16x8*)(kq0 + 32 * KP_A + 32 * st);
              a0 = __builtin_amdgcn_mfma_f32_32x32x16_bf16(k0, qf[st], a0, 0, 0, 0); a1 = __builtin_amdgcn_mfma_f32_32x32x16_bf16(k1, qf[st], a1, 0, 0, 0); } }
        float tmA = att_max(a0, a1);
        int cur = 0;
        for (int p = 0; p < npair; ++p) {
            const int nxt = cur == 4 * BUF_A ? 0 : cur + 2 * BUF_A;
            const bool more = p + 1 < npair;
            if (more) { ATT_WRITE(ka0, ka1, va, nxt); ATT_WRITE(kb0, kb1, vb, nxt + BUF_A); }
            if (p + 2 < npair) { ATT_LOAD(ka0, ka1, va, 2 * p + 4); ATT_LOAD(kb0, kb1, vb, 2 * p + 5); }
            bf16x8 pf[4];
            att_shift(tmA, p == 0, mrun, lsum, o0, o1);
            att_qk_exp(sm + cur + BUF_A + r32 * KP_A + 16 * hi, qf, -mrun, b0, b1, a0, a1, lsum, pf);
            const float tmB = att_pv_max(o0, o1, sm + cur + vrd, pf, b0, b1);
            att_shift(tmB, false, mrun, lsum, o0, o1);
            __syncthreads();
            if (more) {
                att_qk_exp(sm + nxt + r32 * KP_A + 16 * hi, qf, -mrun, a0, a1, b0, b1, lsum, pf);
                tmA = att_pv_max(o0, o1, sm + cur + BUF_A + vrd, pf, a0, a1);
            } else {
                att_exp_pack(b0, b1, -mrun, lsum, pf);
                pv_tile(o0, o1, sm + cur + BUF_A + vrd, pf);
            }
            cur = nxt;
        }
#undef ATT_LOAD
#undef ATT_WRITE
        lsum += __shfl_xor(lsum, 32);
        const float inv = 1.f / lsum;
        const int b = bh >> 2, h = bh & 3;
        const int row = (lat ? b * 2048 + qb * 256 : RL + b * 256) + wid * 32 + r32;
        bf16_t* op = Z + (size_t)row * ZW + C_QC + h * 64 + 4 * hi;
#pragma unroll
        for (int g = 0; g < 4; ++g) {
            u32x2 w0, w1; w0.x = pk2(o0[4 * g] * inv, o0[4 * g + 1] * inv); w0.y = pk2(o0[4 * g + 2] * inv, o0[4 * g + 3] * inv);
            w1.x = pk2(o1[4 * g] * inv, o1[4 * g + 1] * inv); w1.y = pk2(o1[4 * g + 2] * inv, o1[4 * g + 3] * inv);
            *(u32x2*)(op + 8 * g) = w0; *(u32x2*)(op + 32 + 8 * g) = w1;
        }
    }
    __syncthreads();
}

__device__ __forceinline__ void ret_tile(const LAS char* sm, int r32, int hi, int vrd, int buf, int kp0, int qw0, int qpos, float lgf, float lgb, float cf32, float cb32,
                                         const float (&ckf)[16], const float (&ckb)[16], const bf16x8 (&qf)[4], fa::f32x16& o0, fa::f32x16& o1) {
    using namespace fa;
    const LAS char* kb = sm + buf + r32 * KP_R + 16 * hi;
    f32x16 p0, p1;
#pragma unroll
    for (int r = 0; r < 16; ++r) { p0[r] = 0.f; p1[r] = 0.f; }
#pragma unroll
    for (int st = 0; st < 4; ++st) {
        const bf16x8 k0 = *(const LAS bf16x8*)(kb + 32 * st), k1 = *(const LAS bf16x8*)(kb + 32 * KP_R + 32 * st);
        p0 = __builtin_amdgcn_mfma_f32_32x32x16_bf16(k0, qf[st], p0, 0, 0, 0);
        p1 = __builtin_amdgcn_mfma_f32_32x32x16_bf16(k1, qf[st], p1, 0, 0, 0);
    }
    if (kp0 + 63 < qw0) {
        const float sq = __builtin_amdgcn_exp2f(lgf * (float)(qpos - kp0)), sq1 = sq * cf32;
#pragma unroll
        for (int r = 0; r < 16; ++r) { p0[r] = p0[r] * ckf[r] * sq; p1[r] = p1[r] * ckf[r] * sq1; }
    } else if (kp0 > qw0 + 31) {
        const float sq = __builtin_amdgcn_exp2f(lgb * (float)(kp0 - qpos)), sq1 = sq * cb32;
#pragma unroll
        for (int r = 0; r < 16; ++r) { p0[r] = p0[r] * ckb[r] * sq; p1[r] = p1[r] * ckb[r] * sq1; }
    } else {
        const int d0 = qpos - kp0 - 4 * hi;
#pragma unroll
        for (int r = 0; r < 16; ++r) {
            const float f0 = (float)(d0 - ((r & 3) + 8 * (r >> 2))), f1 = f0 - 32.f;
            const float w0 = __builtin_amdgcn_exp2f(lgf * fmaxf(f0, 0.f) + lgb * fmaxf(-f0, 0.f)) * (2.f - fminf(fabsf(f0), 1.f));
            const float w1 = __builtin_amdgcn_exp2f(lgf * fmaxf(f1, 0.f) + lgb * fmaxf(-f1, 0.f)) * (2.f - fminf(fabsf(f1), 1.f));
            p0[r] *= w0; p1[r] *= w1;
        }
    }
    bf16x8 pf[4]; pf[0] = pack_p(p0, 0); pf[1] = pack_p(p0, 8); pf[2] = pack_p(p1, 0); pf[3] = pack_p(p1, 8);
    pv_tile(o0, o1, sm + buf + vrd, pf);
}
__device__ __forceinline__ void ret_qk(const LAS char* sm, int r32, int hi, int buf, const bf16x8 (&qf)[4], fa::f32x16& p0, fa::f32x16& p1) {
    const LAS char* kb = sm + buf + r32 * fa::KP_R + 16 * hi;
#pragma unroll
    for (int r = 0; r < 16; ++r) { p0[r] = 0.f; p1[r] = 0.f; }
#pragma unroll
    for (int st = 0; st < 4; ++st) {
        const bf16x8 k0 = *(const LAS bf16x8*)(kb + 32 * st), k1 = *(const LAS bf16x8*)(kb + 32 * fa::KP_R + 32 * st);
        p0 = __builtin_amdgcn_mfma_f32_32x32x16_bf16(k0, qf[st], p0, 0, 0, 0);
        p1 = __builtin_amdgcn_mfma_f32_32x32x16_bf16(k1, qf[st], p1, 0, 0, 0);
    }
}
__device__ __forceinline__ void ret_tile_gen(const LAS char* sm, int r32, int hi, int vrd, int buf, int kp0, int qpos, float lgf, float lgb, const bf16x8 (&qf)[4], fa::f32x16& o0, fa::f32x16& o1) {
    using namespace fa;
    const LAS char* kb = sm + buf + r32 * KP_R + 16 * hi;
    f32x16 p0, p1;
#pragma unroll
    for (int r = 0; r < 16; ++r) { p0[r] = 0.f; p1[r] = 0.f; }
#pragma unroll
    for (int st = 0; st < 4; ++st) {
        const bf16x8 k0 = *(const LAS bf16x8*)(kb + 32 * st), k1 = *(const LAS bf16x8*)(kb + 32 * KP_R + 32 * st);
        p0 = __builtin_amdgcn_mfma_f32_32x32x16_bf16(k0, qf[st], p0, 0, 0, 0);
        p1 = __builtin_amdgcn_mfma_f32_32x32x16_bf16(k1, qf[st], p1, 0, 0, 0);
    }
    int d0 = qpos - kp0 - 4 * hi;
    asm volatile("" : "+v"(d0) : "v"(p0[15]), "v"(p1[15]));
#pragma unroll
    for (int r = 0; r < 16; ++r) {
        const float f0 = (float)(d0 - ((r & 3) + 8 * (r >> 2))), f1 = f0 - 32.f;
        const float w0 = __builtin_amdgcn_exp2f(lgf * fmaxf(f0, 0.f) + lgb * fmaxf(-f0, 0.f)) * (2.f - fminf(fabsf(f0), 1.f));
        const float w1 = __builtin_amdgcn_exp2f(lgf * fmaxf(f1, 0.f) + lgb * fmaxf(-f1, 0.f)) * (2.f - fminf(fabsf(f1), 1.f));
        p0[r] *= w0; p1[r] *= w1;
    }
    bf16x8 pf[4]; pf[0] = pack_p(p0, 0); pf[1] = pack_p(p0, 8); pf[2] = pack_p(p1, 0); pf[3] = pack_p(p1, 8);
    pv_tile(o0, o1, sm + buf + vrd, pf);
}
__device__ __forceinline__ void ph_ret_kv(unsigned char* lds_, const bf16_t* Z, const float* decay_logit, bf16_t* KVF, bf16_t* KVB, int vb, int vg) { PH_IDS;
    using namespace fa;
    LAS char* sm = (LAS char*)lds_;
    const int lane = tid_ & 63, wid = __builtin_amdgcn_readfirstlane(tid_ >> 6), r32 = lane & 31, hi = lane >> 5;
    const int vrd = ((lane >> 4) & 1) * 32 + (lane & 3) * 8 + (4 * hi + ((lane & 15) >> 2)) * 64;
    u32x4 pk[2], pv[2];
#define KV_ISSUE(uu) do { const int bh_ = (uu) / 18, ci_ = (uu) % 18, b_ = bh_ >> 2, h_ = bh_ & 3; const int r0_ = ci_ < 2 ? RL + b_ * 256 + 128 * ci_ : b_ * 2048 + 128 * (ci_ - 2); \
        _Pragma("unroll") for (int i = 0; i < 2; ++i) { const int p = tid_ + NT * i; const bf16_t* zr = Z + (size_t)(r0_ + (p >> 3)) * ZW + h_ * 64 + (p & 7) * 8; pk[i] = *(const u32x4*)(zr + C_RK); pv[i] = *(const u32x4*)(zr + C_RV); } } while (0)
    if (vb >= 0 && vb < 32 * 18) KV_ISSUE(vb);
    for (int u = vb >= 0 ? vb : 32 * 18; u < 32 * 18; u += vg) {
        const int bh = u / 18, h = bh & 3;
        const float lgf = -log1pf(__expf(-decay_logit[h])) * 1.4426950408889634f, lgb = -log1pf(__expf(-decay_logit[4 + h])) * 1.4426950408889634f;
        __syncthreads();
#pragma unroll
        for (int i = 0; i < 2; ++i) {
            const int p = tid_ + NT * i, row = p >> 3, c = p & 7, tile = row >> 6, key = row & 63;
            const int off = tile * 8192 + (c >> 2) * 4096 + key * 64 + (c & 3) * 16;
            *(LAS u32x4*)(sm + off) = pk[i];
            f32x4 va, vb; unpack8(pv[i], va, vb);
            const float wf = __builtin_amdgcn_exp2f(lgf * (float)(127 - row)), wb = __builtin_amdgcn_exp2f(lgb * (float)row);
            *(LAS u32x4*)(sm + 16384 + off) = pack8(va * wf, vb * wf);
            *(LAS u32x4*)(sm + 32768 + off) = pack8(va * wb, vb * wb);
        }
        if (u + vg < 32 * 18) KV_ISSUE(u + vg);
        __syncthreads();
        const int dir = wid >> 2, bd = (wid >> 1) & 1, be = wid & 1;
        f32x16 acc;
#pragma unroll
        for (int r = 0; r < 16; ++r) acc[r] = 0.f;
        const LAS char* ka = sm + bd * 4096 + vrd; const LAS char* vv = sm + 16384 + dir * 16384 + be * 4096 + vrd;
#pragma unroll
        for (int tile = 0; tile < 2; ++tile)
#pragma unroll
            for (int ks = 0; ks < 4; ++ks) {
                const s16x4 a0 = vtr(ka + tile * 8192 + ks * 1024), a1 = vtr(ka + tile * 8192 + ks * 1024 + 512), b0 = vtr(vv + tile * 8192 + ks * 1024), b1 = vtr(vv + tile * 8192 + ks * 1024 + 512);
                acc = __builtin_amdgcn_mfma_f32_32x32x16_bf16((bf16x8){a0[0], a0[1], a0[2], a0[3], a1[0], a1[1], a1[2], a1[3]}, (bf16x8){b0[0], b0[1], b0[2], b0[3], b1[0], b1[1], b1[2], b1[3]}, acc, 0, 0, 0);
            }
        bf16_t* o = (dir ? KVB : KVF) + ((size_t)u * 64 + be * 32 + r32) * 64 + bd * 32 + 4 * hi;
#pragma unroll
        for (int g = 0; g < 4; ++g) { u32x2 w; w.x = pk2n(acc[4 * g], acc[4 * g + 1]); w.y = pk2n(acc[4 * g + 2], acc[4 * g + 3]); *(u32x2*)(o + 8 * g) = w; }
    }
    __syncthreads();
}
#undef KV_ISSUE
__device__ __forceinline__ void ph_ret_chunk(unsigned char* lds_, bf16_t* Z, const bf16_t* KVF, const bf16_t* KVB, const float* decay_logit, const float* gn_w, int with_ctx, int u0, int ustep, unsigned* kvc, unsigned* barw) { PH_IDS;
    using namespace fa;
    LAS char* sm = (LAS char*)lds_;
    constexpr int ST_OFF = 4 * BUF_R, ST_SZ = 64 * KP_R;
    const int lane = tid_ & 63, wid = __builtin_amdgcn_readfirstlane(tid_ >> 6), r32 = lane & 31, hi = lane >> 5;
    const int nunits = 256 + (with_ctx ? 32 : 0);
    const int prow = tid_ >> 3, pc = tid_ & 7;
    const int koff = prow * KP_R + pc * 16;
    const int voff = KT_R + (pc >> 2) * 4096 + prow * 64 + (pc & 3) * 16;
    const int vrd = KT_R + ((lane >> 4) & 1) * 32 + (lane & 3) * 8 + (4 * hi + ((lane & 15) >> 2)) * 64;
    for (int u = u0; u < nunits; u += ustep) {
        const bool lat = u < 256; const int bh = lat ? (u >> 3) : (u - 256), qb = lat ? (u & 7) : 0, b = bh >> 2, h = bh & 3;
        const float lgf = -log1pf(__expf(-decay_logit[h])) * 1.4426950408889634f, lgb = -log1pf(__expf(-decay_logit[4 + h])) * 1.4426950408889634f;
        const int qw0 = qb * 256 + wid * 32, qpos = qw0 + r32;
        const int qrow = (lat ? b * 2048 : RL + b * 256) + qpos;
        bf16_t* zq = Z + (size_t)qrow * ZW;
        u32x4 sK[4], sV[4]; bf16x8 qf[4];
        { const size_t rb = (lat ? (size_t)b * 2048 + qb * 256 : (size_t)RL + b * 256);
#pragma unroll
          for (int j = 0; j < 4; ++j) { const bf16_t* zr = Z + (rb + 64 * j + prow) * ZW + h * 64 + pc * 8; sK[j] = *(const u32x4*)(zr + C_RK); sV[j] = *(const u32x4*)(zr + C_RV); } }
#pragma unroll
        for (int st = 0; st < 4; ++st) qf[st] = *(const bf16x8*)(zq + C_RQ + h * 64 + 16 * st + 8 * hi);
        if (kvc != nullptr && tid_ == 0) dep_spin(kvc, (unsigned)G_, barw);
        __syncthreads();
#pragma unroll
        for (int j = 0; j < 4; ++j) { *(LAS u32x4*)(sm + j * BUF_R + koff) = sK[j]; *(LAS u32x4*)(sm + j * BUF_R + voff) = sV[j]; }
        {
            const float g128f = __builtin_amdgcn_exp2f(lgf * 128.f), g128b = __builtin_amdgcn_exp2f(lgb * 128.f);
            const bf16_t* kf = KVF + (size_t)bh * 18 * 4096 + tid_ * 8; const bf16_t* kb = KVB + (size_t)bh * 18 * 4096 + tid_ * 8;
            LAS char* sto = sm + ST_OFF + (tid_ >> 3) * KP_R + (tid_ & 7) * 16;
            f32x4 sa = (f32x4){0.f, 0.f, 0.f, 0.f}, sb = sa, ta, tb;
#define ST_PUT(k) (*(LAS u32x4*)(sto + (k) * ST_SZ) = pack8(sa, sb))
#define ST_STEP(ptr, ci_, g_) do { unpack8(*(const u32x4*)((ptr) + (size_t)(ci_) * 4096), ta, tb); sa = sa * (g_) + ta; sb = sb * (g_) + tb; } while (0)
            if (lat) {
                const int cA = 2 * qb, n1 = 2 + cA, nb = 16 - cA;
                u32x4 Lq[9], Lr[9]; f32x4 sc = (f32x4){0.f, 0.f, 0.f, 0.f}, sd = sc;
#define ST_PUTB(k) (*(LAS u32x4*)(sto + (k) * ST_SZ) = pack8(sc, sd))
#pragma unroll
                for (int hf = 0; hf < 2; ++hf) {
#pragma unroll
                    for (int k = 0; k < 9; ++k) { const int kk = 9 * hf + k;
                        if (kk <= n1 && kk < 17) Lq[k] = *(const u32x4*)(kf + (size_t)kk * 4096);
                        if (kk <= nb && kk < 17) Lr[k] = *(const u32x4*)(kb + (size_t)(kk == 0 ? 1 : (kk == 1 ? 0 : 19 - kk)) * 4096); }
#pragma unroll
                    for (int k = 0; k < 9; ++k) { const int kk = 9 * hf + k;
                        if (kk == n1) ST_PUT(0); if (kk <= n1 && kk < 17) { unpack8(Lq[k], ta, tb); sa = sa * g128f + ta; sb = sb * g128f + tb; }
                        if (kk == nb) ST_PUTB(3); if (kk <= nb && kk < 17) { unpack8(Lr[k], ta, tb); sc = sc * g128b + ta; sd = sd * g128b + tb; } }
                    asm volatile("" ::: "memory"); }
                ST_PUT(1); ST_PUTB(2);
#undef ST_PUTB
            } else {
                ST_PUT(0); ST_PUT(3);
                ST_STEP(kf, 0, g128f); ST_PUT(1);
                sa = (f32x4){0.f, 0.f, 0.f, 0.f}; sb = sa; ST_STEP(kb, 1, g128b); ST_PUT(2);
            }
#undef ST_PUT
#undef ST_STEP
        }
        __syncthreads();
        u32x2 gtv[8]; f32x4 gwv[8];
#pragma unroll
        for (int g = 0; g < 4; ++g)
#pragma unroll
            for (int blk = 0; blk < 2; ++blk) { const int d = blk * 32 + 8 * g + 4 * hi; gtv[2 * g + blk] = *(const u32x2*)(zq + C_RG + h * 64 + d); gwv[2 * g + blk] = *(const f32x4*)(gn_w + h * 64 + d); }
        f32x16 o0, o1;
#pragma unroll
        for (int r = 0; r < 16; ++r) { o0[r] = 0.f; o1[r] = 0.f; }
        const int cl = wid >> 2, c0 = qb * 256 + 128 * cl;
        ret_tile_gen(sm, r32, hi, vrd, (2 * cl) * BUF_R, c0, qpos, lgf, lgb, qf, o0, o1);
        __builtin_amdgcn_sched_barrier(0);
        ret_tile_gen(sm, r32, hi, vrd, (2 * cl + 1) * BUF_R, c0 + 64, qpos, lgf, lgb, qf, o0, o1);
        __builtin_amdgcn_sched_barrier(0);
        { f32x16 p0, p1;
          ret_qk(sm, r32, hi, ST_OFF + cl * ST_SZ, qf, p0, p1);
          const float sf = __builtin_amdgcn_exp2f(lgf * (float)(qpos - c0 + 1));
#pragma unroll
          for (int r = 0; r < 16; ++r) { o0[r] += p0[r] * sf; o1[r] += p1[r] * sf; }
          ret_qk(sm, r32, hi, ST_OFF + (2 + cl) * ST_SZ, qf, p0, p1);
          const float sbk = __builtin_amdgcn_exp2f(lgb * (float)(c0 + 128 - qpos));
#pragma unroll
          for (int r = 0; r < 16; ++r) { o0[r] += p0[r] * sbk; o1[r] += p1[r] * sbk; } }
        float s1 = 0.f;
#pragma unroll
        for (int r = 0; r < 16; ++r) s1 += o0[r] + o1[r];
        s1 += __shfl_xor(s1, 32);
        const float mu = s1 * (1.f / 64);
        float s2 = 0.f;
#pragma unroll
        for (int r = 0; r < 16; ++r) { const float a = o0[r] - mu, c = o1[r] - mu; s2 += a * a + c * c; }
        s2 += __shfl_xor(s2, 32);
        const float rstd = rsqrtf(s2 * (1.f / 64) + EPS);
#pragma unroll
        for (int g = 0; g < 4; ++g)
#pragma unroll
            for (int blk = 0; blk < 2; ++blk) {
                const int d = blk * 32 + 8 * g + 4 * hi;
                const u32x2 gt = gtv[2 * g + blk];
                const f32x4 gw = gwv[2 * g + blk];
                float y[4];
#pragma unroll
                for (int q = 0; q < 4; ++q) { const float ov = blk ? o1[4 * g + q] : o0[4 * g + q]; const unsigned gb = q < 2 ? gt.x : gt.y; const float gv = __uint_as_float((q & 1) ? (gb & 0xffff0000u) : (gb << 16));
                    y[q] = siluf_(gv) * ((ov - mu) * rstd * gw[q]); }
                u32x2 w; w.x = pk2(y[0], y[1]); w.y = pk2(y[2], y[3]);
                *(u32x2*)(zq + C_RQ + h * 64 + d) = w;
            }
    }
    __syncthreads();
}

__device__ __forceinline__ void ph_ret_mfma(unsigned char* lds_, bf16_t* Z, const float* decay_logit, const float* gn_w, int with_ctx, int u0, int ustep) { PH_IDS;
    using namespace fa;
    LAS char* sm = (LAS char*)lds_;
    const int lane = tid_ & 63, wid = __builtin_amdgcn_readfirstlane(tid_ >> 6), r32 = lane & 31, hi = lane >> 5;
    const int nunits = 256 + (with_ctx ? 32 : 0);
    const int prow = tid_ >> 3, pc = tid_ & 7;
    const int koff = prow * KP_R + pc * 16;
    const int voff = KT_R + (pc >> 2) * 4096 + prow * 64 + (pc & 3) * 16;
    const int vrd = KT_R + ((lane >> 4) & 1) * 32 + (lane & 3) * 8 + (4 * hi + ((lane & 15) >> 2)) * 64;
    for (int u = u0; u < nunits; u += ustep) {
        const bool lat = u < 256; const int bh = lat ? (u >> 3) : (u - 256), qb = lat ? (u & 7) : 0, b = bh >> 2, h = bh & 3;
        const int ntile = lat ? 40 : 4;
        const float lgf = -log1pf(__expf(-decay_logit[h])) * 1.4426950408889634f, lgb = -log1pf(__expf(-decay_logit[4 + h])) * 1.4426950408889634f;
        const int qw0 = qb * 256 + wid * 32, qpos = qw0 + r32;
        const int qrow = (lat ? b * 2048 : RL + b * 256) + qpos;
        float ckf[16], ckb[16];
#pragma unroll
        for (int r = 0; r < 16; ++r) { const float off = (float)crow(r, hi); ckf[r] = __builtin_amdgcn_exp2f(-lgf * off); ckb[r] = __builtin_amdgcn_exp2f(lgb * off); }
        const float cf32 = __builtin_amdgcn_exp2f(-lgf * 32.f), cb32 = __builtin_amdgcn_exp2f(lgb * 32.f);
        bf16_t* zq = Z + (size_t)qrow * ZW;
        bf16x8 qf[4];
#pragma unroll
        for (int st = 0; st < 4; ++st) qf[st] = *(const bf16x8*)(zq + C_RQ + h * 64 + 16 * st + 8 * hi);
        f32x16 o0, o1;
#pragma unroll
        for (int r = 0; r < 16; ++r) { o0[r] = 0.f; o1[r] = 0.f; }
        const int ctx0 = RL + b * 256, lat0 = b * 2048;
#define RET_TILE_ROW(t) (lat ? ((t) < 4 ? ctx0 + 64 * (t) : ((t) < 36 ? lat0 + 64 * ((t) - 4) : ctx0 + 64 * ((t) - 36))) : ctx0 + 64 * (t))
#define RET_TILE_POS(t) (lat ? 64 * (t) - 256 : 64 * (t))
        u32x4 ka, va, kb2, vb2;
#define RET_LOAD(k_, v_, tt) do { const bf16_t* zr_ = Z + (size_t)(RET_TILE_ROW(tt) + prow) * ZW + h * 64 + pc * 8; k_ = *(const u32x4*)(zr_ + C_RK); v_ = *(const u32x4*)(zr_ + C_RV); } while (0)
#define RET_WRITE(k_, v_, bo) do { *(LAS u32x4*)(sm + (bo) + koff) = k_; *(LAS u32x4*)(sm + (bo) + voff) = v_; } while (0)
        RET_LOAD(ka, va, 0); RET_LOAD(kb2, vb2, 1);
        __syncthreads();
        RET_WRITE(ka, va, 0); RET_WRITE(kb2, vb2, BUF_R);
        __syncthreads();
        for (int t = 0; t < ntile; t += 2) {
            const int pb = (t & 2) * BUF_R, nb = 2 * BUF_R - pb;
            if (t + 2 < ntile) { RET_LOAD(ka, va, t + 2); RET_LOAD(kb2, vb2, t + 3); }
            ret_tile(sm, r32, hi, vrd, pb, RET_TILE_POS(t), qw0, qpos, lgf, lgb, cf32, cb32, ckf, ckb, qf, o0, o1);
            ret_tile(sm, r32, hi, vrd, pb + BUF_R, RET_TILE_POS(t + 1), qw0, qpos, lgf, lgb, cf32, cb32, ckf, ckb, qf, o0, o1);
            if (t + 2 < ntile) { RET_WRITE(ka, va, nb); RET_WRITE(kb2, vb2, nb + BUF_R); }
            __syncthreads();
        }
#undef RET_LOAD
#undef RET_WRITE
#undef RET_TILE_ROW
#undef RET_TILE_POS
        float s1 = 0.f;
#pragma unroll
        for (int r = 0; r < 16; ++r) s1 += o0[r] + o1[r];
        s1 += __shfl_xor(s1, 32);
        const float mu = s1 * (1.f / 64);
        float s2 = 0.f;
#pragma unroll
        for (int r = 0; r < 16; ++r) { const float a = o0[r] - mu, c = o1[r] - mu; s2 += a * a + c * c; }
        s2 += __shfl_xor(s2, 32);
        const float rstd = rsqrtf(s2 * (1.f / 64) + EPS);
#pragma unroll
        for (int g = 0; g < 4; ++g)
#pragma unroll
            for (int blk = 0; blk < 2; ++blk) {
                const int d = blk * 32 + 8 * g + 4 * hi;
                const u32x2 gt = *(const u32x2*)(zq + C_RG + h * 64 + d);
                const f32x4 gw = *(const f32x4*)(gn_w + h * 64 + d);
                float y[4];
#pragma unroll
                for (int q = 0; q < 4; ++q) { const float ov = blk ? o1[4 * g + q] : o0[4 * g + q]; const unsigned gb = q < 2 ? gt.x : gt.y; const float gv = __uint_as_float((q & 1) ? (gb & 0xffff0000u) : (gb << 16));
                    y[q] = siluf_(gv) * ((ov - mu) * rstd * gw[q]); }
                u32x2 w; w.x = pk2(y[0], y[1]); w.y = pk2(y[2], y[3]);
                *(u32x2*)(zq + C_RQ + h * 64 + d) = w;
            }
    }
    __syncthreads();
}

struct SchedGrid {
    const char* A; const char* B; unsigned lda, ldb; int nt, nM, nN, G, c, kind, aux;
    __device__ __forceinline__ bool next(int i, pg8::Unit& u) const {
        int pm, pn; if (!pg8::static_tile(nM, nN, G, c, i, pm, pn)) return false;
        u.A = A + (size_t)pm * 256 * lda; u.B = B + (size_t)pn * 256 * ldb; u.lda = lda; u.ldb = ldb; u.nt = nt; u.pm = pm; u.pn = pn; u.kind = kind; u.aux = aux; return true; }
};
struct SchedGluDyn { static constexpr bool DEP = false;
    const char* A; const char* B; unsigned* ctr; volatile LAS int* slot; int nunits;
    __device__ __forceinline__ bool next(int, pg8::Unit& u) const {
        if (threadIdx.x == 0) slot[0] = (int)atomicAdd(ctr, 1u);
        __syncthreads();
        const int q = __builtin_amdgcn_readfirstlane(slot[0]);
        if (q >= nunits) return false;
        const int pm = q >> 1, pn = q & 1;
        u.A = A + (size_t)pm * 256 * (ZW * 2); u.B = B + (size_t)pn * 256 * 512; u.lda = ZW * 2; u.ldb = 512; u.nt = 4; u.pm = pm; u.pn = pn; u.kind = 0; u.aux = 0; return true; }
};
struct SchedP1 {
    const char* A; const char* B; int G, c, last;
    __device__ __forceinline__ bool next(int i, pg8::Unit& u) const {
        int pm, pn;
        if (!last) { if (!pg8::static_tile(RT / 256, 8, G, c, i, pm, pn)) return false; }
        else { if (!pg8::static_tile(RL / 256, 8, G, c, i, pm, pn)) { const int j = i * G + c - (RL / 256) * 8; if (j < 0 || j >= 32) return false; pm = RL / 256 + (j >> 2); pn = j & 3; } }
        u.A = A + (size_t)pm * 256 * 2048; u.B = B + (size_t)pn * 256 * 2048; u.lda = 2048; u.ldb = 2048; u.nt = 16; u.pm = pm; u.pn = pn; u.kind = 0; u.aux = 0; return true; }
};
struct SchedMerge {
    const char* Z; const char* XN; const char* WBR; const char* WING; const char* OC; int njobs, G, vcu, nmini;
    __device__ __forceinline__ bool next(int i, pg8::Unit& u) const {
        int sub, n, pm, pn, part = 0;
        if (nmini > 0 && i >= 8) { if (i >= 10 || vcu >= nmini) return false; sub = i & 1; n = vcu & 3; pn = (vcu >> 2) & 3; pm = RL / 256 + (vcu >> 4); part = 1; }
        else { const int job = (i >> 3) * G + vcu; if (job >= njobs) return false; sub = i & 7; n = sub >> 1; pm = job >> 2; pn = job & 3; }
        u.pm = pm; u.pn = pn; u.aux = n;
        if (!(sub & 1)) { const int bcol = n == 0 ? C_QC : (n == 1 ? C_FU : C_RQ);
            if (n == 2) { u.A = OC + (size_t)pm * 256 * 512; u.lda = 512; } else { u.A = Z + ((size_t)pm * 256 * ZW + bcol) * 2; u.lda = ZW * 2; } u.B = WBR + ((size_t)n * 1024 + pn * 256) * 512; u.ldb = 512; u.nt = 4; u.kind = 0; }
        else { u.A = XN + (size_t)pm * 256 * 2048; u.lda = 2048; u.B = WING + ((size_t)n * 1024 + pn * 256) * 2048; u.ldb = 2048; u.nt = 16; u.kind = part ? 2 : 1; }
        return true; }
};
struct SchedFfnDown {
    const char* H; const char* W2; int G, c, nctx;
    __device__ __forceinline__ bool next(int i, pg8::Unit& u) const {
        int pm, pn;
        if (pg8::static_tile(RL / 256, 4, G, c, i, pm, pn)) { u.A = H + (size_t)pm * 256 * 8192; u.B = W2 + (size_t)pn * 256 * 8192; u.lda = 8192; u.ldb = 8192; u.nt = 64; u.pm = pm; u.pn = pn; u.kind = 0; u.aux = 0; return true; }
        const int j = i * G + c - (RL / 256) * 4; if (j < 0 || j >= nctx) return false;
        pm = RL / 256 + (j >> 4); pn = (j >> 2) & 3; const int kq = j & 3;
        u.A = H + (size_t)pm * 256 * 8192 + kq * 2048; u.B = W2 + (size_t)pn * 256 * 8192 + kq * 2048; u.lda = 8192; u.ldb = 8192; u.nt = 16; u.pm = pm; u.pn = pn; u.kind = 3; u.aux = kq; return true; }
};
#define EPI_FOREACH(...) _Pragma("unroll") for (int ai = 0; ai < 2; ++ai) _Pragma("unroll") for (int m = 0; m < 4; ++m) _Pragma("unroll") for (int bj = 0; bj < 2; ++bj) { \
        const int row = u.pm * 256 + ai * 128 + wr * 64 + m * 16 + fr, col = u.pn * 256 + bj * 128 + wc * 32 + 8 * fq; const f32x4 v0 = acc[ai][bj][m][0], v1 = acc[ai][bj][m][1]; (void)row; (void)col; __VA_ARGS__ }
struct EpiStore { static constexpr bool PRE = false;
    bf16_t* O; int ld; int act;
    __device__ __forceinline__ void operator()(const f32x4 (&acc)[2][2][4][2], const pg8::Unit& u, int wr, int wc, int fr, int fq) const {
        EPI_FOREACH( f32x4 a = v0, b = v1; if (act == 1) { _Pragma("unroll") for (int q = 0; q < 4; ++q) { const float ra = fmaxf(a[q], 0.f), rb = fmaxf(b[q], 0.f); a[q] = ra * ra; b[q] = rb * rb; } }
            *(pg8::u32x4*)(O + (size_t)row * ld + col) = pack8(a, b); )
    }
};
struct EpiFfnUp {
    static constexpr bool PRE = true;
    bf16_t* O; const float* ss; const float* cf; LAS float* red;
    __device__ __forceinline__ void pre_issue(const pg8::Unit& u, int tid, f32x4& v) const {
        if (tid < 256) v = *(const f32x4*)(ss + ((size_t)u.pm * 256 + tid) * 4);
        else v[0] = cf[(size_t)(u.pm < 64 ? (u.pm >> 3) : 8) * DFF + u.pn * 256 + (tid - 256)]; }
    __device__ __forceinline__ void pre_commit(int tid, int par, const f32x4& v) const {
        red[par * 512 + tid] = tid < 256 ? rsqrtf((v[0] + v[1] + v[2] + v[3]) * (1.f / DM) + EPS) : v[0]; }
    __device__ __forceinline__ void operator()(const f32x4 (&acc)[2][2][4][2], const pg8::Unit& u, int wr, int wc, int fr, int fq, int par) const {
        const LAS float* rp = red + par * 512 + wr * 64 + fr; const LAS float* cp = rp - (wr * 64 + fr) + 256 + wc * 32 + 8 * fq;
        EPI_FOREACH( const f32x4 c0 = *(const LAS f32x4*)(cp + bj * 128), c1 = *(const LAS f32x4*)(cp + bj * 128 + 4); const float r = rp[ai * 128 + m * 16]; f32x4 a, b;
            _Pragma("unroll") for (int q = 0; q < 4; ++q) { const float ra = fmaxf(v0[q] * r + c0[q], 0.f), rb = fmaxf(v1[q] * r + c1[q], 0.f); a[q] = ra * ra; b[q] = rb * rb; }
            *(pg8::u32x4*)(O + (size_t)row * DFF + col) = pack8(a, b); )
    }
};
template <int T> __device__ __forceinline__ void ld8(const void* base, size_t o, f32x4& a, f32x4& b) {
    if constexpr (T == 0) { const float* p = (const float*)base + o; a = *(const f32x4*)p; b = *(const f32x4*)(p + 4); } else unpack8(*(const pg8::u32x4*)((const bf16_t*)base + o), a, b); }
template <int T> __device__ __forceinline__ void st8(void* base, size_t o, const f32x4 a, const f32x4 b) {
    if constexpr (T == 0) { float* p = (float*)base + o; *(f32x4*)p = a; *(f32x4*)(p + 4) = b; } else *(pg8::u32x4*)((bf16_t*)base + o) = pack8(a, b); }
template <int XIN, int XOUT>
struct EpiResid { static constexpr bool PRE = false;
    const void* xlat; const void* xctx; void* olat; void* octx; const float* mod; int gch; float* part;
    bf16_t* an; const float* wmf; float* ss; LAS float* red;
    __device__ __forceinline__ void operator()(const f32x4 (&acc)[2][2][4][2], const pg8::Unit& u, int wr, int wc, int fr, int fq) const {
        if (u.kind == 3) { float* pb = part + (size_t)u.aux * RC * DM - (size_t)RL * DM;
            EPI_FOREACH( const size_t o = (size_t)row * DM + col; *(f32x4*)(pb + o) = v0; *(f32x4*)(pb + o + 4) = v1; if (bj) asm volatile("" ::: "memory"); )
            return; }
        const bool lat = u.pm < 64; const void* xb = lat ? xlat : xctx; void* ob = lat ? olat : octx; const size_t rb = lat ? 0 : (size_t)RL * DM;
        const float* g = mod + (size_t)(lat ? (u.pm >> 3) : 8) * 6144 + gch * 1024;
        if (an == nullptr) {
        EPI_FOREACH( const f32x4 g0 = *(const f32x4*)(g + col), g1 = *(const f32x4*)(g + col + 4); const size_t o = (size_t)row * DM + col - rb;
            f32x4 x0, x1; ld8<XIN>(xb, o, x0, x1); st8<XOUT>(ob, o, x0 + g0 * v0, x1 + g1 * v1); if (bj) asm volatile("" ::: "memory"); )
        return; }
        const float* wm = wmf + (size_t)(lat ? (u.pm >> 3) : 8) * 1024;
        float sq = 0.f;
        EPI_FOREACH( const f32x4 g0 = *(const f32x4*)(g + col), g1 = *(const f32x4*)(g + col + 4); const size_t o = (size_t)row * DM + col - rb;
            f32x4 x0, x1; ld8<XIN>(xb, o, x0, x1); const f32x4 y0 = x0 + g0 * v0, y1 = x1 + g1 * v1; st8<XOUT>(ob, o, y0, y1);
            const f32x4 w0 = *(const f32x4*)(wm + col), w1 = *(const f32x4*)(wm + col + 4);
            *(pg8::u32x4*)(an + (size_t)row * DM + col) = pack8(y0 * w0, y1 * w1);
            sq += y0[0] * y0[0] + y0[1] * y0[1] + y0[2] * y0[2] + y0[3] * y0[3] + y1[0] * y1[0] + y1[1] * y1[1] + y1[2] * y1[2] + y1[3] * y1[3];
            if (bj) { sq += __shfl_xor(sq, 16); sq += __shfl_xor(sq, 32); if (fq == 0) red[wc * 256 + ai * 128 + wr * 64 + m * 16 + fr] = sq; sq = 0.f; asm volatile("" ::: "memory"); } )
        __syncthreads();
        { int t = threadIdx.x; asm volatile("" : "+v"(t)); if (t < 256) ss[((size_t)u.pm * 256 + t) * 4 + u.pn] = red[t] + red[256 + t] + red[512 + t] + red[768 + t]; }
    }
};
struct EpiMerge { static constexpr bool PRE = false;
    pg8::u32x4* stash; bf16_t* MMp; bf16_t* PMp;
    __device__ __forceinline__ void operator()(const f32x4 (&acc)[2][2][4][2], const pg8::Unit& u, int wr, int wc, int fr, int fq) const {
        int tid = threadIdx.x; asm volatile("" : "+v"(tid));
        if (u.kind == 0) { EPI_FOREACH( stash[((ai * 4 + m) * 2 + bj) * NT + tid] = pack8(v0, v1); if (bj && (m & 1)) asm volatile("" ::: "memory"); ) }
        else { EPI_FOREACH( f32x4 y0, y1; unpack8(stash[((ai * 4 + m) * 2 + bj) * NT + tid], y0, y1); f32x4 t0, t1;
                _Pragma("unroll") for (int q = 0; q < 4; ++q) { t0[q] = sigmoidf_(v0[q]) * y0[q]; t1[q] = sigmoidf_(v1[q]) * y1[q]; }
                pg8::u32x4* mp = (pg8::u32x4*)((u.kind == 2 && u.aux != 0 ? PMp + (size_t)(u.aux - 1) * RC * DM - (size_t)RL * DM : MMp) + (size_t)row * DM + col);
                if (u.kind == 1 && u.aux != 0) { f32x4 p0, p1; unpack8(*mp, p0, p1); t0 += p0; t1 += p1; }
                *mp = pack8(t0, t1); if (bj && (m & 1)) asm volatile("" ::: "memory"); ) }
    }
};
struct TItem { const float* W; bf16_t* WT; const float* kscale; int K, N, row_off, item; };
__device__ __forceinline__ void titem_load(const TItem& t, int lane, f32x4 (&v)[8]) {
    const int nblk = t.N / 32, kb = t.item / nblk, nb = t.item % nblk;
    const float* p = t.W + (size_t)(64 * kb + (lane >> 3)) * t.N + 32 * nb + 4 * (lane & 7);
#pragma unroll
    for (int i = 0; i < 8; ++i) v[i] = *(const f32x4*)(p + (size_t)(8 * i) * t.N);
}
__device__ __forceinline__ void titem_store(const TItem& t, int lane, const f32x4 (&v)[8], LAS float* scr) {
    const int nblk = t.N / 32, kb = t.item / nblk, nb = t.item % nblk, k0 = 64 * kb, n0 = 32 * nb;
#pragma unroll
    for (int i = 0; i < 8; ++i) { const int kk = 8 * i + (lane >> 3); f32x4 w = v[i]; if (t.kscale) w *= t.kscale[k0 + kk];
        LAS float* sp = scr + kk * 33 + 4 * (lane & 7); sp[0] = w[0]; sp[1] = w[1]; sp[2] = w[2]; sp[3] = w[3]; }
    asm volatile("s_waitcnt lgkmcnt(0)" ::: "memory");
    const int c = lane & 7;
#pragma unroll
    for (int j = 0; j < 4; ++j) { const int n = (lane >> 3) + 8 * j; const LAS float* sp = scr + (8 * c) * 33 + n;
        pg8::u32x4 o; o.x = pg8::cvt_pk_bf16(sp[0 * 33], sp[1 * 33]); o.y = pg8::cvt_pk_bf16(sp[2 * 33], sp[3 * 33]); o.z = pg8::cvt_pk_bf16(sp[4 * 33], sp[5 * 33]); o.w = pg8::cvt_pk_bf16(sp[6 * 33], sp[7 * 33]);
        *(pg8::u32x4*)(t.WT + (size_t)(t.row_off + n0 + n) * t.K + k0 + 8 * c) = o; }
    asm volatile("s_waitcnt lgkmcnt(0)" ::: "memory");
}
__device__ __forceinline__ void ph_convert_weights(unsigned char* lds, int l, const float* w_in, const float* w1, const float* w2, const float* w_out, const float* w_br, const float* w_glu,
                                                   const float* w_uq, const float* q_norm, const float* w_ukv, const float* kv_norm, unsigned char* ws) { PH_IDS;
    const int wave = __builtin_amdgcn_readfirstlane(tid_ >> 6), lane = tid_ & 63;
    LAS float* scr = (LAS float*)((LAS unsigned char*)lds + wave * 16384);
    const int gw = bid_ * 8 + wave, NGW = G_ * 8;
    constexpr int I_IN = 16 * 189, I_1 = 16 * 128, I_2 = 64 * 32, I_O = 16 * 32, I_B = 4 * 32;
    constexpr int I_G = 4 * 16;
    constexpr int I_UQ = 4 * 12, I_UKV = 2 * 16;
    constexpr int NITEMS = I_IN + I_1 + I_2 + I_O + 4 * I_B + I_G + I_UQ + I_UKV;
    bf16_t* WIN_T = (bf16_t*)(ws + WS_WIN); bf16_t* W1_T = (bf16_t*)(ws + WS_W1); bf16_t* W2_T = (bf16_t*)(ws + WS_W2); bf16_t* WOUT_T = (bf16_t*)(ws + WS_WOUT); bf16_t* WBR_T = (bf16_t*)(ws + WS_WBR);
    auto decode = [&](int it) -> TItem {
        TItem t; t.kscale = nullptr; t.row_off = 0; int r = it;
        if (r < I_IN) { t.W = w_in + (size_t)l * DM * INC; t.K = DM; t.N = INC; t.WT = WIN_T; t.row_off = (r % 189) >= 61 ? 96 : 0; t.item = r; return t; } r -= I_IN;
        if (r < I_1) { t.W = w1 + (size_t)l * DM * DFF; t.K = DM; t.N = DFF; t.WT = W1_T; t.item = r; return t; } r -= I_1;
        if (r < I_2) { t.W = w2 + (size_t)l * DFF * DM; t.K = DFF; t.N = DM; t.WT = W2_T; t.item = r; return t; } r -= I_2;
        if (r < I_O) { t.W = w_out + (size_t)l * DM * DM; t.K = DM; t.N = DM; t.WT = WOUT_T; t.item = r; return t; } r -= I_O;
        if (r < 4 * I_B) { const int n = r / I_B; t.W = w_br + ((size_t)l * 4 + n) * 256 * DM; t.K = 256; t.N = DM; t.WT = WBR_T + (size_t)n * 1024 * 256; t.item = r % I_B; return t; } r -= 4 * I_B;
        if (r < I_G) { const int n0 = (r % 16) * 32;
            t.W = w_glu + (size_t)l * 256 * 512; t.K = 256; t.N = 512; t.WT = (bf16_t*)(ws + WS_WGLU); t.row_off = n0 < 128 ? 0 : (n0 < 256 ? 128 : (n0 < 384 ? -128 : 0)); t.item = r; return t; } r -= I_G;
        if (r < I_UQ) { t.W = w_uq + (size_t)l * 256 * 384; t.K = 256; t.N = 384; t.WT = (bf16_t*)(ws + WS_WUQ); t.kscale = q_norm + l * 256; t.item = r; return t; } r -= I_UQ;
        t.W = w_ukv + (size_t)l * 128 * 512; t.K = 128; t.N = 512; t.WT = (bf16_t*)(ws + WS_WUKV); t.kscale = kv_norm + l * 128; t.item = r; return t;
    };
    if (gw < NITEMS) {
        TItem cur = decode(gw); f32x4 v[8]; titem_load(cur, lane, v);
        for (int it = gw; it < NITEMS; it += NGW) {
            const bool more = it + NGW < NITEMS;
            TItem nxt = cur; f32x4 vn[8];
            if (more) { nxt = decode(it + NGW); titem_load(nxt, lane, vn); }
            titem_store(cur, lane, v, scr);
            if (more) { cur = nxt;
#pragma unroll
                for (int i = 0; i < 8; ++i) v[i] = vn[i]; }
        }
    }
    GSTRIDE(gi, 96 * 1024 / 8) { *(pg8::u32x4*)(WIN_T + (size_t)1952 * 1024 + (size_t)gi * 8) = (pg8::u32x4){0u, 0u, 0u, 0u}; }
    __syncthreads();
}

struct EpiFourier { static constexpr bool PRE = false;
    bf16_t* Zp; int rowbase, L; float scale;
    __device__ __forceinline__ void operator()(const f32x4 (&acc)[2][2][4][2], const pg8::Unit& u, int wr, int wc, int fr, int fq) const {
        EPI_FOREACH( *(pg8::u32x4*)(Zp + ((size_t)rowbase + (size_t)u.pn * L + row) * ZW + C_FU + (col - u.pn * 256)) = pack8(v0 * scale, v1 * scale); )
    }
};
__device__ __forceinline__ void ph_f2a(unsigned char* lds_, const bf16_t* F1, const float* trig, bf16_t* BP) { PH_IDS;
    const int lane = tid_ & 63, wid = __builtin_amdgcn_readfirstlane(tid_ >> 6), c16 = lane & 15, kq = lane >> 4;
    LAS char* wi = (LAS char*)lds_ + wid * 16384;
    LAS char* wo = wi + 8192;
    bf16x8 are, aim;
#pragma unroll
    for (int j = 0; j < 8; ++j) { const int t2 = 8 * (kq & 1) + j, idx = ((c16 * t2) & 15) * 128; const float cs = trig[idx], sn = trig[2048 + idx];
        are[j] = (short)f2bf((kq >> 1) ? -sn : cs); aim[j] = (short)f2bf((kq >> 1) ? cs : sn); }
    for (int col = bid_ * 8 + wid; col < NB * 256; col += G_ * 8) {
        const pg8::u32x4* src = (const pg8::u32x4*)(F1 + (size_t)col * 4096);
        pg8::u32x4 st[8];
#pragma unroll
        for (int i = 0; i < 8; ++i) st[i] = src[lane + 64 * i];
#pragma unroll
        for (int i = 0; i < 8; ++i) *(LAS pg8::u32x4*)(wi + (lane + 64 * i) * 16) = st[i];
        asm volatile("s_waitcnt lgkmcnt(0)" ::: "memory");
#pragma unroll 2
        for (int nb = 0; nb < 8; ++nb) {
            const int t1 = 16 * nb + c16;
            bf16x8 bf;
#pragma unroll
            for (int j = 0; j < 8; ++j) bf[j] = *(const LAS short*)(wi + ((kq >> 1) * 2048 + t1 + 128 * (8 * (kq & 1) + j)) * 2);
            const f32x4 z4 = (f32x4){0.f, 0.f, 0.f, 0.f};
            const f32x4 re = __builtin_amdgcn_mfma_f32_16x16x32_bf16(are, bf, z4, 0, 0, 0), im = __builtin_amdgcn_mfma_f32_16x16x32_bf16(aim, bf, z4, 0, 0, 0);
#pragma unroll
            for (int r = 0; r < 4; ++r) { const int k2 = 4 * kq + r, idx = k2 * t1; const float cs = trig[idx], sn = trig[2048 + idx];
                *(LAS bf16_t*)(wo + ((k2 * 2 + 0) * 128 + t1) * 2) = f2bf(re[r] * cs - im[r] * sn);
                *(LAS bf16_t*)(wo + ((k2 * 2 + 1) * 128 + t1) * 2) = f2bf(re[r] * sn + im[r] * cs); }
        }
        asm volatile("s_waitcnt lgkmcnt(0)" ::: "memory");
        pg8::u32x4* dst = (pg8::u32x4*)(BP + (size_t)col * 4096);
#pragma unroll
        for (int i = 0; i < 8; ++i) dst[lane + 64 * i] = *(const LAS pg8::u32x4*)(wo + (lane + 64 * i) * 16);
        asm volatile("s_waitcnt lgkmcnt(0)" ::: "memory");
    }
    __syncthreads();
}
struct SchedFourier2 { static constexpr bool DEP = false;
    const char* AT; const char* BP; int c;
    __device__ __forceinline__ bool next(int i, pg8::Unit& u) const {
        if (i != 0) return false;
        const int j = c & 7, b = c >> 3;
        u.A = AT; u.lda = 1024; u.B = BP + ((size_t)b * 256 * 4096 + (size_t)j * 512) * 2; u.ldb = 8192; u.nt = 8; u.pm = j; u.pn = b; u.kind = 0; u.aux = 0; return true; }
};
struct EpiFourier2 { static constexpr bool PRE = false;
    bf16_t* Zp; float scale;
    __device__ __forceinline__ void operator()(const f32x4 (&acc)[2][2][4][2], const pg8::Unit& u, int wr, int wc, int fr, int fq) const {
#pragma unroll
        for (int ai = 0; ai < 2; ++ai)
#pragma unroll
            for (int m = 0; m < 4; ++m)
#pragma unroll
                for (int bj = 0; bj < 2; ++bj) {
                    const int k1 = wr * 64 + m * 16 + fr, k = 16 * k1 + 2 * u.pm + ai, gm = bj * 128 + wc * 32 + 8 * fq;
                    *(pg8::u32x4*)(Zp + ((size_t)u.pn * 2048 + k) * ZW + C_FU + gm) = pack8(acc[ai][bj][m][0] * scale, acc[ai][bj][m][1] * scale);
                }
    }
};
struct EpiGlu { static constexpr bool PRE = false;
    bf16_t* OCp;
    __device__ __forceinline__ void operator()(const f32x4 (&acc)[2][2][4][2], const pg8::Unit& u, int wr, int wc, int fr, int fq) const {
#pragma unroll
        for (int ai = 0; ai < 2; ++ai)
#pragma unroll
            for (int m = 0; m < 4; ++m) {
                const int row = u.pm * 256 + ai * 128 + wr * 64 + m * 16 + fr, col = u.pn * 128 + wc * 32 + 8 * fq;
                f32x4 a, b;
#pragma unroll
                for (int q = 0; q < 4; ++q) { a[q] = acc[ai][0][m][0][q] * sigmoidf_(acc[ai][1][m][0][q]); b[q] = acc[ai][0][m][1][q] * sigmoidf_(acc[ai][1][m][1][q]); }
                *(pg8::u32x4*)(OCp + (size_t)row * 256 + col) = pack8(a, b);
            }
    }
};
__device__ __forceinline__ void ph_dft_gen(const float* trig, bf16_t* AT, bf16_t* DC) { PH_IDS;
    GSTRIDE(gi, 256 * 512) {
        const int r = gi >> 9, c = gi & 511, h = r >> 7, k1 = r & 127, hh = c >> 8, part = (c >> 7) & 1, t1 = c & 127, idx = ((k1 * t1) & 127) * 16;
        AT[gi] = f2bf(h != hh ? 0.f : (part ? -trig[2048 + idx] : trig[idx]));
    }
    GSTRIDE(gi, 256 * 512 / 8) {
        const int k = gi >> 6, kk0 = (gi & 63) * 8; pg8::u32x4 w; unsigned pr[4];
#pragma unroll
        for (int q = 0; q < 4; ++q) { float v[2];
#pragma unroll
            for (int e = 0; e < 2; ++e) { const int kk = kk0 + 2 * q + e, part = kk >> 8, t = kk & 255, idx = ((k * t) & 255) * 8; v[e] = part ? -trig[2048 + idx] : trig[idx]; }
            pr[q] = pg8::cvt_pk_bf16(v[0], v[1]); }
        w.x = pr[0]; w.y = pr[1]; w.z = pr[2]; w.w = pr[3];
        *(pg8::u32x4*)(DC + (size_t)k * 512 + kk0) = w;
    }
}

__device__ __forceinline__ void ph_sum_mm(bf16_t* MMp, const bf16_t* PMp) { PH_IDS;
    GSTRIDE(gi, RC * DM / 8) {
        pg8::u32x4* mp = (pg8::u32x4*)(MMp + (size_t)RL * DM) + gi;
        f32x4 a, b; unpack8(*mp, a, b);
#pragma unroll
        for (int n = 0; n < 3; ++n) { f32x4 c, d; unpack8(*((const pg8::u32x4*)(PMp + (size_t)n * RC * DM) + gi), c, d); a += c; b += d; }
        *mp = pack8(a, b);
    }
}
__device__ __forceinline__ void ph_sum_ffn(bf16_t* XC, const float* PD, const float* mod) { PH_IDS;
    GSTRIDE(gi, RC * DM / 8) {
        const int col = (gi * 8) & (DM - 1);
        f32x4 a0 = *((const f32x4*)PD + 2 * gi), a1 = *((const f32x4*)PD + 2 * gi + 1);
#pragma unroll
        for (int n = 1; n < 4; ++n) { a0 += *((const f32x4*)(PD + (size_t)n * RC * DM) + 2 * gi); a1 += *((const f32x4*)(PD + (size_t)n * RC * DM) + 2 * gi + 1); }
        const f32x4 g0 = *(const f32x4*)(mod + (size_t)8 * 6144 + 5 * 1024 + col), g1 = *(const f32x4*)(mod + (size_t)8 * 6144 + 5 * 1024 + col + 4);
        f32x4 x0, x1; ld8<1>(XC, (size_t)gi * 8, x0, x1); st8<1>(XC, (size_t)gi * 8, x0 + g0 * a0, x1 + g1 * a1);
    }
}

constexpr size_t WS_BAR = 768 * 1024;
constexpr int LDS_BYTES = 147456;
struct Args { const float* in[30]; float* out; unsigned char* ws; };
typedef const __attribute__((address_space(4))) Args* CArgs;
__device__ __forceinline__ CArgs kargs() { CArgs p = (CArgs)__builtin_amdgcn_kernarg_segment_ptr(); asm volatile("" : "+s"(p)); return p; }
#define IN(i) (kargs()->in[i])
#define WSB(T, off) ((T*)(kargs()->ws + (off)))
#define OSB(T, off) ((T*)((unsigned char*)kargs()->out + (off)))
#define OUTP (kargs()->out)
enum { I_X = 0, I_C, I_CTX, I_CCTX, I_ADAW, I_ADAB, I_NMIX, I_NFFN, I_WIN, I_QNORM, I_WUQ, I_KVNORM, I_WUKV, I_QKQ, I_QKK, I_LRE, I_LIM, I_LSTEP, I_BRE, I_BIM, I_CRE, I_CIM, I_S5D, I_WGLU, I_RDEC, I_RGN, I_WBR, I_WOUT, I_W1, I_W2 };
#define GRID_BAR() do { bar.bar = WSB(unsigned, WS_BAR); { unsigned x_ = bar.x; asm volatile("" : "+s"(x_)); bar.x = x_; } xcd_barrier(bar); } while (0)
template <int L> __device__ __forceinline__ void layer_body(unsigned char* lds, XcdBarrier& bar) {
    constexpr int l = L;
    constexpr bool LASTL = (L == DEPTH - 1);
    constexpr int NMT = LASTL ? RL / 256 : RT / 256;
    constexpr int WCTX = LASTL ? 0 : 1;

#define MODL (WSB(float, WS_MOD) + (size_t)l * 9 * 6144)
#define XLAT (l == 0 ? (const void*)IN(I_X) : (const void*)WSB(bf16_t, WS_R))
#define XCTX (l == 0 ? (const void*)IN(I_CTX) : (const void*)WSB(bf16_t, WS_XCB))
    constexpr int XIN = (L == 0) ? 0 : 1;
#define WINL (IN(I_WIN) + (size_t)l * DM * INC)
#define ZP WSB(bf16_t, WS_Z)
#define XNP WSB(bf16_t, WS_XN)
#define QP WSB(bf16_t, WS_QKV)
#define KP (WSB(bf16_t, WS_QKV) + (size_t)32 * 2304 * 96)
#define VP (WSB(bf16_t, WS_QKV) + (size_t)2 * 32 * 2304 * 96)
#define F1LAT WSB(bf16_t, WS_F1)
#define F1CTX (WSB(bf16_t, WS_F1) + (size_t)8 * 256 * 2 * 2048)
#define QRAWP WSB(bf16_t, WS_RAW)
#define KVRAWP (WSB(bf16_t, WS_RAW) + (size_t)RT * 384)
        ph_s5_lp(l, IN(I_LRE), IN(I_LIM), IN(I_LSTEP), IN(I_BRE), IN(I_BIM), WSB(float2, WS_LP), WSB(float2, WS_BB), WSB(float, WS_LAMT));
        ph_adarms<XIN>(XLAT, XCTX, IN(I_NMIX) + l * DM, MODL, 0, 1, XNP, RT);
        ph_convert_weights(lds, l, IN(I_WIN), IN(I_W1), IN(I_W2), IN(I_WOUT), IN(I_WBR), IN(I_WGLU), IN(I_WUQ), IN(I_QNORM), IN(I_WUKV), IN(I_KVNORM), kargs()->ws);
        if (l == 0) ph_dft_gen(WSB(float, WS_TRIG), OSB(bf16_t, OS_AT), OSB(bf16_t, OS_DFTC));
        ph_wmf(IN(I_NFFN) + l * DM, MODL, WSB(float, WS_WMF));
        GRID_BAR();
        { SchedP1 S; S.A = (const char*)XNP; S.B = (const char*)WSB(bf16_t, WS_WIN); S.G = l_grid(); S.c = l_bid(); S.last = LASTL ? 1 : 0;
          EpiStore E; E.O = ZP; E.ld = ZW; E.act = 0; pg8::gemm_phase((LAS unsigned char*)lds, S, E); }
        { const int G = l_grid(), bx = l_bid(), n3 = G == 256 ? (LASTL ? 32 : 64) : 0;
          if (bx >= n3) { const int vb = bx - n3, vg = G - n3;
            ph_s5_tz(lds, l, WSB(float2, WS_LP), WSB(float2, WS_BB), IN(I_CRE), IN(I_CIM), WSB(float, WS_TZ), vb, vg);
            ph_s5_ms(WSB(float2, WS_LP), WSB(float2, WS_BB), WSB(bf16_t, WS_MS), vb, vg);
            ph_cf_mfma(lds, WSB(bf16_t, WS_W1), MODL, WSB(float, WS_CF), vb, vg); } }
        GRID_BAR();
        ph_s5_tzb(l, WSB(float, WS_TZ), IN(I_S5D) + l * 256, OSB(bf16_t, OS_TZB), IN(I_CRE), IN(I_CIM), OSB(bf16_t, OS_CQ));
        ph_prep(ZP, WSB(bf16_t, WS_WUQ), WSB(bf16_t, WS_WUKV), WSB(bf16_t, WS_D64), IN(I_QKQ) + l * 96, IN(I_QKK) + l * 96, QP, KP, VP, F1LAT, F1CTX, lds);
        ph_s5_sloc(lds, ZP, WSB(bf16_t, WS_MS), OSB(float, OS_SLOC));
        GRID_BAR();
        unsigned* kvc_ = WSB(unsigned, WS_BAR) + XCD_BAR_WORDS + 128 + 1024 * l;
        unsigned* f2c_ = kvc_ + 640;
        ph_f2a(lds, F1LAT, WSB(float, WS_TRIG), OSB(bf16_t, OS_BP));
        dep_signal_x(f2c_, f2c_ + 32 + 16 * bar.x, bar.st[0]);
        { const int G = l_grid(), bx = l_bid(), nf = G == 256 ? (LASTL ? 64 : 72) : 0;
          ph_ret_kv(lds, ZP, IN(I_RDEC) + l * 8, WSB(bf16_t, WS_KVF), OSB(bf16_t, OS_KVB), bx - nf, G - nf);
          dep_signal_x(kvc_, kvc_ + 32 + 16 * bar.x, bar.st[0]); }
        {
            const int bx = l_bid();
            if (bx < 64) { if (l_tid() == 0) dep_spin(f2c_, (unsigned)l_grid(), WSB(unsigned, WS_BAR)); __syncthreads();
                SchedFourier2 S; S.AT = (const char*)OSB(bf16_t, OS_AT); S.BP = (const char*)OSB(bf16_t, OS_BP); S.c = bx;
                EpiFourier2 E; E.Zp = ZP; E.scale = 0.0027621358640099515f; pg8::gemm_phase((LAS unsigned char*)lds, S, E); }
            else if (!LASTL && bx < 72) { SchedGrid S; S.A = (const char*)OSB(bf16_t, OS_DFTC); S.B = (const char*)F1CTX; S.lda = 1024; S.ldb = 1024; S.nt = 8; S.nM = 1; S.nN = 8; S.G = 8; S.c = bx - 64; S.kind = 0; S.aux = 0;
                EpiFourier E; E.Zp = ZP; E.rowbase = RL; E.L = 256; E.scale = 0.0078125f; pg8::gemm_phase((LAS unsigned char*)lds, S, E); }
            constexpr int NS5 = 16 * (LASTL ? 16 : 18);
            constexpr int NC = LASTL ? 0 : 32;
            constexpr int Q_ATT = 0, Q_ATTC = 256, Q_S5 = Q_ATTC + NC, Q_RET = Q_S5 + NS5, Q_RETC = Q_RET + 256, Q_END = Q_RETC + NC;
            volatile LAS int* qslot = (volatile LAS int*)((LAS unsigned char*)lds + LDS_BYTES - 32);
            unsigned* s5c_ = kvc_ + 320; bool s5sig_ = false;
            for (;;) {
                __syncthreads();
                if (l_tid() == 0) qslot[0] = (int)atomicAdd(WSB(unsigned, WS_BAR) + XCD_BAR_WORDS + 64 * l, 1u);
                __syncthreads();
                const int q = __builtin_amdgcn_readfirstlane(qslot[0]);
                if (!s5sig_ && q >= Q_RET) { dep_signal_x(s5c_, s5c_ + 32 + 16 * bar.x, bar.st[0]); s5sig_ = true; }
                if (q >= Q_END) break;
                if (q < Q_ATTC) ph_attn_mfma(lds, QP, KP, VP, ZP, WCTX, q - Q_ATT, 1 << 20);
                else if (q < Q_S5) ph_attn_mfma(lds, QP, KP, VP, ZP, WCTX, 256 + q - Q_ATTC, 1 << 20);
                else if (q < Q_RET) ph_s5_out(lds, ZP, OSB(bf16_t, OS_TZB), OSB(bf16_t, OS_CQ), WSB(float2, WS_LP), OSB(float, OS_SLOC), WSB(float, WS_LAMT), ZP, LASTL ? 16 : 18, q - Q_S5, 1 << 20);
                else if (q < Q_RETC) ph_ret_chunk(lds, ZP, WSB(bf16_t, WS_KVF), OSB(bf16_t, OS_KVB), IN(I_RDEC) + l * 8, IN(I_RGN) + l * 256, WCTX, q - Q_RET, 1 << 20, kvc_, WSB(unsigned, WS_BAR));
                else ph_ret_chunk(lds, ZP, WSB(bf16_t, WS_KVF), OSB(bf16_t, OS_KVB), IN(I_RDEC) + l * 8, IN(I_RGN) + l * 256, WCTX, 256 + q - Q_RETC, 1 << 20, kvc_, WSB(unsigned, WS_BAR));
            }
        }
        if (l_tid() == 0) dep_spin(kvc_ + 320, (unsigned)l_grid(), WSB(unsigned, WS_BAR));
        __syncthreads();
        { SchedGluDyn S; S.A = (const char*)(ZP + C_S5); S.B = (const char*)WSB(bf16_t, WS_WGLU); S.ctr = kvc_ + 960; S.slot = (volatile LAS int*)((LAS unsigned char*)lds + LDS_BYTES - 32); S.nunits = NMT * 2;
          EpiGlu E; E.OCp = OSB(bf16_t, OS_OC); pg8::gemm_phase((LAS unsigned char*)lds, S, E); }
        GRID_BAR();
        { SchedMerge S; S.Z = (const char*)ZP; S.XN = (const char*)XNP; S.WBR = (const char*)WSB(bf16_t, WS_WBR); S.WING = (const char*)(WSB(bf16_t, WS_WIN) + (size_t)2048 * 1024); S.OC = (const char*)OSB(bf16_t, OS_OC);
          S.G = l_grid(); { const int bx = l_bid(); S.vcu = (bx % 8) * (S.G / 8) + bx / 8; }
          const bool mini = !LASTL && S.G == 256;
          S.njobs = mini ? RL / 256 * 4 : NMT * 4; S.nmini = mini ? 128 : 0;
          EpiMerge E; E.stash = WSB(pg8::u32x4, WS_STASH) + (size_t)l_bid() * 8192; E.MMp = WSB(bf16_t, WS_MM); E.PMp = OSB(bf16_t, OS_PM); pg8::gemm_phase((LAS unsigned char*)lds, S, E); }
        GRID_BAR();
        if (!LASTL && l_grid() == 256) { ph_sum_mm(WSB(bf16_t, WS_MM), OSB(bf16_t, OS_PM)); GRID_BAR(); }
        { SchedGrid S; S.A = (const char*)WSB(bf16_t, WS_MM); S.B = (const char*)WSB(bf16_t, WS_WOUT); S.lda = 2048; S.ldb = 2048; S.nt = 16; S.nM = NMT; S.nN = 4; S.G = l_grid(); S.c = l_bid(); S.kind = 0; S.aux = 0;
          EpiResid<XIN, 1> E; E.xlat = XLAT; E.xctx = XCTX; E.olat = WSB(bf16_t, WS_R); E.octx = WSB(bf16_t, WS_XCB); E.mod = MODL; E.gch = 2; E.part = nullptr; E.an = XNP; E.wmf = WSB(float, WS_WMF); E.ss = OSB(float, OS_SS); E.red = (LAS float*)((LAS unsigned char*)lds + 131072); pg8::gemm_phase((LAS unsigned char*)lds, S, E); }
        GRID_BAR();
        { SchedGrid S; S.A = (const char*)XNP; S.B = (const char*)WSB(bf16_t, WS_W1); S.lda = 2048; S.ldb = 2048; S.nt = 16; S.nM = NMT; S.nN = 16; S.G = l_grid(); S.c = l_bid(); S.kind = 0; S.aux = 0;
          EpiFfnUp E; E.O = WSB(bf16_t, WS_H); E.ss = OSB(float, OS_SS); E.cf = WSB(float, WS_CF); E.red = (LAS float*)((LAS unsigned char*)lds + 131072); pg8::gemm_phase((LAS unsigned char*)lds, S, E); }
        GRID_BAR();
        { SchedFfnDown S; S.H = (const char*)WSB(bf16_t, WS_H); S.W2 = (const char*)WSB(bf16_t, WS_W2); S.G = l_grid(); S.c = l_bid(); S.nctx = (!LASTL && S.G == 256) ? 128 : 0;
          EpiResid<1, LASTL ? 0 : 1> E; E.xlat = WSB(bf16_t, WS_R); E.xctx = WSB(bf16_t, WS_XCB); E.olat = LASTL ? (void*)OUTP : (void*)WSB(bf16_t, WS_R); E.octx = WSB(bf16_t, WS_XCB); E.mod = MODL; E.gch = 5; E.part = WSB(float, WS_PD); E.an = nullptr; E.wmf = nullptr; E.ss = nullptr; E.red = nullptr;
          if (!LASTL && S.G != 256) { SchedGrid S2; S2.A = S.H; S2.B = S.W2; S2.lda = 8192; S2.ldb = 8192; S2.nt = 64; S2.nM = NMT; S2.nN = 4; S2.G = S.G; S2.c = S.c; S2.kind = 0; S2.aux = 0; pg8::gemm_phase((LAS unsigned char*)lds, S2, E); }
          else pg8::gemm_phase((LAS unsigned char*)lds, S, E); }
        if (!LASTL && l_grid() == 256) { GRID_BAR(); ph_sum_ffn(WSB(bf16_t, WS_XCB), WSB(float, WS_PD), MODL); }
        if (l + 1 < DEPTH) GRID_BAR();
}
__global__ void __launch_bounds__(NT, 2) mega(Args a_unused) {
    extern __shared__ __attribute__((aligned(16))) unsigned char lds[];
    volatile LAS unsigned* bst = (volatile LAS unsigned*)((LAS unsigned char*)lds + LDS_BYTES - 16);
    if (threadIdx.x < 4) bst[threadIdx.x] = 0u;
    __syncthreads();
    XcdBarrier bar = xcd_barrier_post(WSB(unsigned, WS_BAR), bst);

    ph_mod(lds, IN(I_C), IN(I_CCTX), IN(I_ADAW), IN(I_ADAB), WSB(float, WS_MOD));
    ph_trig(WSB(float, WS_TRIG), WSB(bf16_t, WS_D64));
    GRID_BAR();
    layer_body<0>(lds, bar);
    layer_body<1>(lds, bar);
}

extern "C" void kernel_launch(void* const* d_in, const int* in_sizes, int n_in, void* d_out, int out_size, void* d_ws, size_t ws_size, hipStream_t stream) {
    static int grid = 0;
    if (grid == 0) {
        if (n_in != 30 || ws_size < WS_END) { fprintf(stderr, "kernel_launch: unexpected n_in %d / ws_size %zu\n", n_in, ws_size); grid = -1; return; }
        int dev = 0, cus = 0, per_cu = 0;
        if (hipGetDevice(&dev) != hipSuccess || hipDeviceGetAttribute(&cus, hipDeviceAttributeMultiprocessorCount, dev) != hipSuccess) { grid = -1; return; }
        if (hipFuncSetAttribute((const void*)mega, hipFuncAttributeMaxDynamicSharedMemorySize, LDS_BYTES) != hipSuccess) { fprintf(stderr, "kernel_launch: hipFuncSetAttribute failed\n"); grid = -1; return; }
        if (hipOccupancyMaxActiveBlocksPerMultiprocessor(&per_cu, (const void*)mega, NT, LDS_BYTES) != hipSuccess || per_cu < 1) fprintf(stderr, "kernel_launch: occupancy query says %d\n", per_cu);
        (void)hipGetLastError();
        grid = cus;
    }
    if (grid < 0) return;
    (void)hipMemsetAsync((char*)d_ws + WS_BAR, 0, (XCD_BAR_WORDS + 128 + 2048) * 4, stream);
    Args a; memset((void*)&a, 0, sizeof(a));
    for (int i = 0; i < 30; ++i) a.in[i] = (const float*)d_in[i];
    a.out = (float*)d_out; a.ws = (unsigned char*)d_ws;
    hipLaunchKernelGGL(mega, dim3(grid), dim3(NT), LDS_BYTES, stream, a);
}
```

Before: 1.899 ms.

## Overlap weight conversion and S5 setup with GEMM phases, fuse out-proj into FFN-up via dependency counters

Splits weight conversion and S5 lambda-power setup into ranges that idle blocks run during earlier GEMM phases, including the previous layer's tail. The out-projection-to-FFN-up grid barrier is replaced by per-row-tile dependency counters. The context FFN partial-sum reduction moves into the next layer's adaLN RMSNorm. Attention and retention output stores are widened with permlane32 swaps, and the residual epilogue hoists gate and weight loads. The intent is to remove grid barriers and idle CU time, at the cost of complex scheduling that depends on a 256-block grid and buffer aliasing that could introduce races.

```diff
diff --git a/kernel.hip b/kernel.hip
--- a/kernel.hip
+++ b/kernel.hip
@@ -395,8 +395,8 @@
     const float xf = (float)xx;
     return make_double2(m * (double)cospif(xf), m * (double)sinpif(xf));
 }
-__device__ __forceinline__ void ph_s5_lp(int l, const float* lam_re, const float* lam_im, const float* log_step, const float* b_re, const float* b_im, float2* LP, float2* BB, float* lamT) { PH_IDS;
-    GSTRIDE(it, 2 * 16 * 64 * 81) {
+__device__ __forceinline__ void ph_s5_lp(int l, const float* lam_re, const float* lam_im, const float* log_step, const float* b_re, const float* b_im, float2* LP, float2* BB, float* lamT, int vb, int vg) { PH_IDS;
+    for (int it = vb * NT + tid_; it < 2 * 16 * 64 * 81; it += vg * NT) {
         const int i = it / 81, k = it % 81;
         const int d = i / 1024, g = (i / 64) % 16, p = i % 64;
         const size_t li = ((size_t)(l * 2 + d) * 16 + g) * 64 + p;
@@ -497,7 +497,7 @@
     __syncthreads();
 }
 template <int XIN>
-__device__ __forceinline__ void ph_adarms(const void* xlat, const void* xctx, const float* w, const float* mod, int sh_chunk, int sc_chunk, bf16_t* out, int nrows) { PH_IDS;
+__device__ __forceinline__ void ph_adarms(const void* xlat, const void* xctx, const float* w, const float* mod, int sh_chunk, int sc_chunk, bf16_t* out, int nrows, const float* pd, const float* pg) { PH_IDS;
     const int wave = (bid_ * NT + tid_) >> 6, lane = tid_ & 63, nw = (G_ * NT) >> 6;
     f32x4 wv[4];
 #pragma unroll
@@ -512,7 +512,13 @@
                     for (int j = 0; j < 4; ++j) v[k][j] = *(const f32x4*)(x + j * 256 + lane * 4); }
                 else { const bf16_t* x = row < RL ? (const bf16_t*)xlat + (size_t)row * DM : (const bf16_t*)xctx + (size_t)(row - RL) * DM;
 #pragma unroll
-                    for (int j = 0; j < 4; ++j) { const fa::u32x2 r = *(const fa::u32x2*)(x + j * 256 + lane * 4); v[k][j] = (f32x4){__uint_as_float(r.x << 16), __uint_as_float(r.x & 0xffff0000u), __uint_as_float(r.y << 16), __uint_as_float(r.y & 0xffff0000u)}; } }
+                    for (int j = 0; j < 4; ++j) { const fa::u32x2 r = *(const fa::u32x2*)(x + j * 256 + lane * 4); v[k][j] = (f32x4){__uint_as_float(r.x << 16), __uint_as_float(r.x & 0xffff0000u), __uint_as_float(r.y << 16), __uint_as_float(r.y & 0xffff0000u)}; }
+                    if (pd != nullptr && row >= RL) { const float* p = pd + (size_t)(row - RL) * DM;
+#pragma unroll
+                        for (int j = 0; j < 4; ++j) { const int c0 = j * 256 + lane * 4; f32x4 a = *(const f32x4*)(p + c0);
+#pragma unroll
+                            for (int n = 1; n < 4; ++n) a += *(const f32x4*)(p + (size_t)n * RC * DM + c0);
+                            v[k][j] += *(const f32x4*)(pg + c0) * a; } } }
                 const float* mrow = mod + (size_t)row_modidx(row) * 6144;
 #pragma unroll
                 for (int j = 0; j < 4; ++j) { const int c0 = j * 256 + lane * 4; sc[k][j] = *(const f32x4*)(mrow + sc_chunk * 1024 + c0); sh[k][j] = *(const f32x4*)(mrow + sh_chunk * 1024 + c0); }
@@ -1213,8 +1219,8 @@
     return fmaxf(ta, tb);
 }
 __device__ __forceinline__ void att_shift(float tm, bool first, float& mrun, float& lsum, fa::f32x16& o0, fa::f32x16& o1) {
-    tm = fmaxf(tm, __shfl_xor(tm, 32));
     if (first || __any(tm > mrun + 8.f)) {
+        tm = fmaxf(tm, __shfl_xor(tm, 32));
         const float dl = first ? 0.f : fmaxf(tm - mrun, 0.f), alpha = __builtin_amdgcn_exp2f(-dl);
         mrun = first ? tm : mrun + dl; lsum *= alpha;
 #pragma unroll
@@ -1336,12 +1342,18 @@
         const float inv = 1.f / lsum;
         const int b = bh >> 2, h = bh & 3;
         const int row = (lat ? b * 2048 + qb * 256 : RL + b * 256) + wid * 32 + r32;
-        bf16_t* op = Z + (size_t)row * ZW + C_QC + h * 64 + 4 * hi;
+        bf16_t* op = Z + (size_t)row * ZW + C_QC + h * 64 + 8 * hi;
+        u32x2 w0[4], w1[4];
 #pragma unroll
         for (int g = 0; g < 4; ++g) {
-            u32x2 w0, w1; w0.x = pk2(o0[4 * g] * inv, o0[4 * g + 1] * inv); w0.y = pk2(o0[4 * g + 2] * inv, o0[4 * g + 3] * inv);
-            w1.x = pk2(o1[4 * g] * inv, o1[4 * g + 1] * inv); w1.y = pk2(o1[4 * g + 2] * inv, o1[4 * g + 3] * inv);
-            *(u32x2*)(op + 8 * g) = w0; *(u32x2*)(op + 32 + 8 * g) = w1;
+            w0[g].x = pk2n(o0[4 * g] * inv, o0[4 * g + 1] * inv); w0[g].y = pk2n(o0[4 * g + 2] * inv, o0[4 * g + 3] * inv);
+            w1[g].x = pk2n(o1[4 * g] * inv, o1[4 * g + 1] * inv); w1[g].y = pk2n(o1[4 * g + 2] * inv, o1[4 * g + 3] * inv); }
+#pragma unroll
+        for (int g = 0; g < 4; g += 2) {
+            auto rx = __builtin_amdgcn_permlane32_swap(w0[g].x, w0[g + 1].x, false, false), ry = __builtin_amdgcn_permlane32_swap(w0[g].y, w0[g + 1].y, false, false);
+            *(u32x4*)(op + 8 * g) = (u32x4){(unsigned)rx[0], (unsigned)ry[0], (unsigned)rx[1], (unsigned)ry[1]};
+            auto sx = __builtin_amdgcn_permlane32_swap(w1[g].x, w1[g + 1].x, false, false), sy = __builtin_amdgcn_permlane32_swap(w1[g].y, w1[g + 1].y, false, false);
+            *(u32x4*)(op + 32 + 8 * g) = (u32x4){(unsigned)sx[0], (unsigned)sy[0], (unsigned)sx[1], (unsigned)sy[1]};
         }
     }
     __syncthreads();
@@ -1551,6 +1563,7 @@
         for (int r = 0; r < 16; ++r) { const float a = o0[r] - mu, c = o1[r] - mu; s2 += a * a + c * c; }
         s2 += __shfl_xor(s2, 32);
         const float rstd = rsqrtf(s2 * (1.f / 64) + EPS);
+        u32x2 wv[2][4];
 #pragma unroll
         for (int g = 0; g < 4; ++g)
 #pragma unroll
@@ -1562,8 +1575,14 @@
 #pragma unroll
                 for (int q = 0; q < 4; ++q) { const float ov = blk ? o1[4 * g + q] : o0[4 * g + q]; const unsigned gb = q < 2 ? gt.x : gt.y; const float gv = __uint_as_float((q & 1) ? (gb & 0xffff0000u) : (gb << 16));
                     y[q] = siluf_(gv) * ((ov - mu) * rstd * gw[q]); }
-                u32x2 w; w.x = pk2(y[0], y[1]); w.y = pk2(y[2], y[3]);
-                *(u32x2*)(zq + C_RQ + h * 64 + d) = w;
+                wv[blk][g].x = pk2n(y[0], y[1]); wv[blk][g].y = pk2n(y[2], y[3]);
+            }
+#pragma unroll
+        for (int blk = 0; blk < 2; ++blk)
+#pragma unroll
+            for (int g = 0; g < 4; g += 2) {
+                auto rx = __builtin_amdgcn_permlane32_swap(wv[blk][g].x, wv[blk][g + 1].x, false, false), ry = __builtin_amdgcn_permlane32_swap(wv[blk][g].y, wv[blk][g + 1].y, false, false);
+                *(u32x4*)(zq + C_RQ + h * 64 + blk * 32 + 8 * g + 8 * hi) = (u32x4){(unsigned)rx[0], (unsigned)ry[0], (unsigned)rx[1], (unsigned)ry[1]};
             }
     }
     __syncthreads();
@@ -1650,6 +1669,17 @@
     __device__ __forceinline__ bool next(int i, pg8::Unit& u) const {
         int pm, pn; if (!pg8::static_tile(nM, nN, G, c, i, pm, pn)) return false;
         u.A = A + (size_t)pm * 256 * lda; u.B = B + (size_t)pn * 256 * ldb; u.lda = lda; u.ldb = ldb; u.nt = nt; u.pm = pm; u.pn = pn; u.kind = kind; u.aux = aux; return true; }
+};
+struct SchedDep {
+    const char* A; const char* B; unsigned lda, ldb; int nt, nM, nN, G, c, mode; unsigned* dep; unsigned* barw; mutable int okpm;
+    __device__ __forceinline__ bool next(int i, pg8::Unit& u) const {
+        int pm, pn;
+        if (mode == 0) { if (!pg8::static_tile(nM, nN, G, c, i, pm, pn)) return false; }
+        else { const int x = c & 7, j = c >> 3;
+            if (mode == 1) { if (i > 1 || (i == 1 && j >= 4)) return false; const int o = 32 * i + j; pm = 9 * x + (o >> 2); pn = o & 3; }
+            else { if (i < 4) { pm = 9 * x + (j & 7); pn = 4 * i + (j >> 3); } else if (i == 4 && j >= 4 && j < 20) { pm = 9 * x + 8; pn = j - 4; } else return false;
+                if (pm != okpm) { if (threadIdx.x == 0) dep_spin(dep + pm, 4u, barw); __syncthreads(); okpm = pm; } } }
+        u.A = A + (size_t)pm * 256 * lda; u.B = B + (size_t)pn * 256 * ldb; u.lda = lda; u.ldb = ldb; u.nt = nt; u.pm = pm; u.pn = pn; u.kind = 0; u.aux = 0; return true; }
 };
 struct SchedGluDyn { static constexpr bool DEP = false;
     const char* A; const char* B; unsigned* ctr; volatile LAS int* slot; int nunits;
@@ -1721,6 +1751,7 @@
 template <int XIN, int XOUT>
 struct EpiResid { static constexpr bool PRE = false;
     const void* xlat; const void* xctx; void* olat; void* octx; const float* mod; int gch; float* part;
+    unsigned* dep;
     bf16_t* an; const float* wmf; float* ss; LAS float* red;
     __device__ __forceinline__ void operator()(const f32x4 (&acc)[2][2][4][2], const pg8::Unit& u, int wr, int wc, int fr, int fq) const {
         if (u.kind == 3) { float* pb = part + (size_t)u.aux * RC * DM - (size_t)RL * DM;
@@ -1728,20 +1759,79 @@
             return; }
         const bool lat = u.pm < 64; const void* xb = lat ? xlat : xctx; void* ob = lat ? olat : octx; const size_t rb = lat ? 0 : (size_t)RL * DM;
         const float* g = mod + (size_t)(lat ? (u.pm >> 3) : 8) * 6144 + gch * 1024;
+        if constexpr (XIN == 1) {
+            f32x4 G0[2], G1[2];
+#pragma unroll
+            for (int bj = 0; bj < 2; ++bj) { const int cb = u.pn * 256 + bj * 128 + wc * 32 + 8 * fq; G0[bj] = *(const f32x4*)(g + cb); G1[bj] = *(const f32x4*)(g + cb + 4); }
+            if (an == nullptr) {
+                pg8::u32x4 xr[16];
+                EPI_FOREACH( xr[(ai * 4 + m) * 2 + bj] = *(const pg8::u32x4*)((const bf16_t*)xb + ((size_t)row * DM + col - rb)); )
+                EPI_FOREACH( const size_t o = (size_t)row * DM + col - rb; f32x4 x0, x1; unpack8(xr[(ai * 4 + m) * 2 + bj], x0, x1); st8<XOUT>(ob, o, x0 + G0[bj] * v0, x1 + G1[bj] * v1); )
+                return; }
+            const float* wm = wmf + (size_t)(lat ? (u.pm >> 3) : 8) * 1024;
+            f32x4 W0[2], W1[2];
+#pragma unroll
+            for (int bj = 0; bj < 2; ++bj) { const int cb = u.pn * 256 + bj * 128 + wc * 32 + 8 * fq; W0[bj] = *(const f32x4*)(wm + cb); W1[bj] = *(const f32x4*)(wm + cb + 4); }
+#pragma unroll
+            for (int ai = 0; ai < 2; ++ai) {
+                pg8::u32x4 xr[8];
+#pragma unroll
+                for (int m = 0; m < 4; ++m)
+#pragma unroll
+                    for (int bj = 0; bj < 2; ++bj) { const int row = u.pm * 256 + ai * 128 + wr * 64 + m * 16 + fr, col = u.pn * 256 + bj * 128 + wc * 32 + 8 * fq; xr[m * 2 + bj] = *(const pg8::u32x4*)((const bf16_t*)xb + ((size_t)row * DM + col - rb)); }
+                float sq = 0.f;
+#pragma unroll
+                for (int m = 0; m < 4; ++m)
+#pragma unroll
+                    for (int bj = 0; bj < 2; ++bj) {
+                        const int row = u.pm * 256 + ai * 128 + wr * 64 + m * 16 + fr, col = u.pn * 256 + bj * 128 + wc * 32 + 8 * fq; const size_t o = (size_t)row * DM + col - rb;
+                        const f32x4 v0 = acc[ai][bj][m][0], v1 = acc[ai][bj][m][1];
+                        f32x4 x0, x1; unpack8(xr[m * 2 + bj], x0, x1); const f32x4 y0 = x0 + G0[bj] * v0, y1 = x1 + G1[bj] * v1; st8<XOUT>(ob, o, y0, y1);
+                        *(pg8::u32x4*)(an + (size_t)row * DM + col) = pack8(y0 * W0[bj], y1 * W1[bj]);
+                        sq += y0[0] * y0[0] + y0[1] * y0[1] + y0[2] * y0[2] + y0[3] * y0[3] + y1[0] * y1[0] + y1[1] * y1[1] + y1[2] * y1[2] + y1[3] * y1[3];
+                        if (bj) { sq += __shfl_xor(sq, 16); sq += __shfl_xor(sq, 32); if (fq == 0) red[wc * 256 + ai * 128 + wr * 64 + m * 16 + fr] = sq; sq = 0.f; }
+                    }
+            }
+            __syncthreads();
+            { int t = threadIdx.x; asm volatile("" : "+v"(t)); if (t < 256) ss[((size_t)u.pm * 256 + t) * 4 + u.pn] = red[t] + red[256 + t] + red[512 + t] + red[768 + t]; }
+            if (dep != nullptr) { asm volatile("s_waitcnt vmcnt(0)" ::: "memory"); __syncthreads();
+                if (threadIdx.x == 0) { __builtin_amdgcn_fence(__ATOMIC_RELEASE, "agent"); asm volatile("s_waitcnt vmcnt(0)" ::: "memory"); (void)xb_add(dep + u.pm, 1u); } }
+            return;
+        }
         if (an == nullptr) {
         EPI_FOREACH( const f32x4 g0 = *(const f32x4*)(g + col), g1 = *(const f32x4*)(g + col + 4); const size_t o = (size_t)row * DM + col - rb;
             f32x4 x0, x1; ld8<XIN>(xb, o, x0, x1); st8<XOUT>(ob, o, x0 + g0 * v0, x1 + g1 * v1); if (bj) asm volatile("" ::: "memory"); )
         return; }
         const float* wm = wmf + (size_t)(lat ? (u.pm >> 3) : 8) * 1024;
-        float sq = 0.f;
-        EPI_FOREACH( const f32x4 g0 = *(const f32x4*)(g + col), g1 = *(const f32x4*)(g + col + 4); const size_t o = (size_t)row * DM + col - rb;
-            f32x4 x0, x1; ld8<XIN>(xb, o, x0, x1); const f32x4 y0 = x0 + g0 * v0, y1 = x1 + g1 * v1; st8<XOUT>(ob, o, y0, y1);
-            const f32x4 w0 = *(const f32x4*)(wm + col), w1 = *(const f32x4*)(wm + col + 4);
-            *(pg8::u32x4*)(an + (size_t)row * DM + col) = pack8(y0 * w0, y1 * w1);
-            sq += y0[0] * y0[0] + y0[1] * y0[1] + y0[2] * y0[2] + y0[3] * y0[3] + y1[0] * y1[0] + y1[1] * y1[1] + y1[2] * y1[2] + y1[3] * y1[3];
-            if (bj) { sq += __shfl_xor(sq, 16); sq += __shfl_xor(sq, 32); if (fq == 0) red[wc * 256 + ai * 128 + wr * 64 + m * 16 + fr] = sq; sq = 0.f; asm volatile("" ::: "memory"); } )
+        {
+            f32x4 G0[2], G1[2], W0[2], W1[2];
+#pragma unroll
+            for (int bj = 0; bj < 2; ++bj) { const int cb = u.pn * 256 + bj * 128 + wc * 32 + 8 * fq; G0[bj] = *(const f32x4*)(g + cb); G1[bj] = *(const f32x4*)(g + cb + 4); W0[bj] = *(const f32x4*)(wm + cb); W1[bj] = *(const f32x4*)(wm + cb + 4); }
+#pragma unroll
+            for (int am = 0; am < 4; ++am) { const int ai = am >> 1, mh = am & 1;
+                f32x4 xa[4], xc[4];
+#pragma unroll
+                for (int m2 = 0; m2 < 2; ++m2)
+#pragma unroll
+                    for (int bj = 0; bj < 2; ++bj) { const int m = 2 * mh + m2; const int row = u.pm * 256 + ai * 128 + wr * 64 + m * 16 + fr, col = u.pn * 256 + bj * 128 + wc * 32 + 8 * fq; ld8<XIN>(xb, (size_t)row * DM + col - rb, xa[m2 * 2 + bj], xc[m2 * 2 + bj]); }
+                float sq = 0.f;
+#pragma unroll
+                for (int m2 = 0; m2 < 2; ++m2)
+#pragma unroll
+                    for (int bj = 0; bj < 2; ++bj) { const int m = 2 * mh + m2;
+                        const int row = u.pm * 256 + ai * 128 + wr * 64 + m * 16 + fr, col = u.pn * 256 + bj * 128 + wc * 32 + 8 * fq; const size_t o = (size_t)row * DM + col - rb;
+                        const f32x4 v0 = acc[ai][bj][m][0], v1 = acc[ai][bj][m][1];
+                        const f32x4 y0 = xa[m2 * 2 + bj] + G0[bj] * v0, y1 = xc[m2 * 2 + bj] + G1[bj] * v1; st8<XOUT>(ob, o, y0, y1);
+                        *(pg8::u32x4*)(an + (size_t)row * DM + col) = pack8(y0 * W0[bj], y1 * W1[bj]);
+                        sq += y0[0] * y0[0] + y0[1] * y0[1] + y0[2] * y0[2] + y0[3] * y0[3] + y1[0] * y1[0] + y1[1] * y1[1] + y1[2] * y1[2] + y1[3] * y1[3];
+                        if (bj) { sq += __shfl_xor(sq, 16); sq += __shfl_xor(sq, 32); if (fq == 0) red[wc * 256 + ai * 128 + wr * 64 + m * 16 + fr] = sq; sq = 0.f; }
+                    }
+            }
+        }
         __syncthreads();
         { int t = threadIdx.x; asm volatile("" : "+v"(t)); if (t < 256) ss[((size_t)u.pm * 256 + t) * 4 + u.pn] = red[t] + red[256 + t] + red[512 + t] + red[768 + t]; }
+        if (dep != nullptr) { asm volatile("s_waitcnt vmcnt(0)" ::: "memory"); __syncthreads();
+            if (threadIdx.x == 0) { __builtin_amdgcn_fence(__ATOMIC_RELEASE, "agent"); asm volatile("s_waitcnt vmcnt(0)" ::: "memory"); (void)xb_add(dep + u.pm, 1u); } }
     }
 };
 struct EpiMerge { static constexpr bool PRE = false;
@@ -1753,7 +1843,7 @@
                 _Pragma("unroll") for (int q = 0; q < 4; ++q) { t0[q] = sigmoidf_(v0[q]) * y0[q]; t1[q] = sigmoidf_(v1[q]) * y1[q]; }
                 pg8::u32x4* mp = (pg8::u32x4*)((u.kind == 2 && u.aux != 0 ? PMp + (size_t)(u.aux - 1) * RC * DM - (size_t)RL * DM : MMp) + (size_t)row * DM + col);
                 if (u.kind == 1 && u.aux != 0) { f32x4 p0, p1; unpack8(*mp, p0, p1); t0 += p0; t1 += p1; }
-                *mp = pack8(t0, t1); if (bj && (m & 1)) asm volatile("" ::: "memory"); ) }
+                *mp = pack8(t0, t1); ) }
     }
 };
 struct TItem { const float* W; bf16_t* WT; const float* kscale; int K, N, row_off, item; };
@@ -1777,17 +1867,18 @@
     asm volatile("s_waitcnt lgkmcnt(0)" ::: "memory");
 }
 __device__ __forceinline__ void ph_convert_weights(unsigned char* lds, int l, const float* w_in, const float* w1, const float* w2, const float* w_out, const float* w_br, const float* w_glu,
-                                                   const float* w_uq, const float* q_norm, const float* w_ukv, const float* kv_norm, unsigned char* ws) { PH_IDS;
+                                                   const float* w_uq, const float* q_norm, const float* w_ukv, const float* kv_norm, unsigned char* ws, int it_lo, int it_hi, int vb, int vg, int sk_lo, int sk_len, int heavy_from) { PH_IDS;
     const int wave = __builtin_amdgcn_readfirstlane(tid_ >> 6), lane = tid_ & 63;
     LAS float* scr = (LAS float*)((LAS unsigned char*)lds + wave * 16384);
-    const int gw = bid_ * 8 + wave, NGW = G_ * 8;
+    const int hf_ = heavy_from < vg ? heavy_from : vg;
+    const int NGW = hf_ * 8 + (vg - hf_) * 24, npass_ = vb >= hf_ ? 3 : 1;
     constexpr int I_IN = 16 * 189, I_1 = 16 * 128, I_2 = 64 * 32, I_O = 16 * 32, I_B = 4 * 32;
     constexpr int I_G = 4 * 16;
     constexpr int I_UQ = 4 * 12, I_UKV = 2 * 16;
     constexpr int NITEMS = I_IN + I_1 + I_2 + I_O + 4 * I_B + I_G + I_UQ + I_UKV;
     bf16_t* WIN_T = (bf16_t*)(ws + WS_WIN); bf16_t* W1_T = (bf16_t*)(ws + WS_W1); bf16_t* W2_T = (bf16_t*)(ws + WS_W2); bf16_t* WOUT_T = (bf16_t*)(ws + WS_WOUT); bf16_t* WBR_T = (bf16_t*)(ws + WS_WBR);
     auto decode = [&](int it) -> TItem {
-        TItem t; t.kscale = nullptr; t.row_off = 0; int r = it;
+        TItem t; t.kscale = nullptr; t.row_off = 0; int r = it; if (r >= sk_lo) r += sk_len;
         if (r < I_IN) { t.W = w_in + (size_t)l * DM * INC; t.K = DM; t.N = INC; t.WT = WIN_T; t.row_off = (r % 189) >= 61 ? 96 : 0; t.item = r; return t; } r -= I_IN;
         if (r < I_1) { t.W = w1 + (size_t)l * DM * DFF; t.K = DM; t.N = DFF; t.WT = W1_T; t.item = r; return t; } r -= I_1;
         if (r < I_2) { t.W = w2 + (size_t)l * DFF * DM; t.K = DFF; t.N = DM; t.WT = W2_T; t.item = r; return t; } r -= I_2;
@@ -1798,10 +1889,14 @@
         if (r < I_UQ) { t.W = w_uq + (size_t)l * 256 * 384; t.K = 256; t.N = 384; t.WT = (bf16_t*)(ws + WS_WUQ); t.kscale = q_norm + l * 256; t.item = r; return t; } r -= I_UQ;
         t.W = w_ukv + (size_t)l * 128 * 512; t.K = 128; t.N = 512; t.WT = (bf16_t*)(ws + WS_WUKV); t.kscale = kv_norm + l * 128; t.item = r; return t;
     };
-    if (gw < NITEMS) {
-        TItem cur = decode(gw); f32x4 v[8]; titem_load(cur, lane, v);
-        for (int it = gw; it < NITEMS; it += NGW) {
-            const bool more = it + NGW < NITEMS;
+    const int IT_HI = it_hi < 0 ? NITEMS - sk_len : it_hi;
+#pragma unroll 1
+    for (int ps_ = 0; ps_ < npass_; ++ps_) {
+    const int gw = vb < hf_ ? vb * 8 + wave : hf_ * 8 + (vb - hf_) * 24 + ps_ * 8 + wave;
+    if (it_lo + gw < IT_HI) {
+        TItem cur = decode(it_lo + gw); f32x4 v[8]; titem_load(cur, lane, v);
+        for (int it = it_lo + gw; it < IT_HI; it += NGW) {
+            const bool more = it + NGW < IT_HI;
             TItem nxt = cur; f32x4 vn[8];
             if (more) { nxt = decode(it + NGW); titem_load(nxt, lane, vn); }
             titem_store(cur, lane, v, scr);
@@ -1810,9 +1905,12 @@
                 for (int i = 0; i < 8; ++i) v[i] = vn[i]; }
         }
     }
-    GSTRIDE(gi, 96 * 1024 / 8) { *(pg8::u32x4*)(WIN_T + (size_t)1952 * 1024 + (size_t)gi * 8) = (pg8::u32x4){0u, 0u, 0u, 0u}; }
+    }
+    if (it_hi < 0) { GSTRIDE(gi, 96 * 1024 / 8) { *(pg8::u32x4*)(WIN_T + (size_t)1952 * 1024 + (size_t)gi * 8) = (pg8::u32x4){0u, 0u, 0u, 0u}; } }
     __syncthreads();
 }
+constexpr int CV_E3 = 16 * 189 + 16 * 128 + 64 * 32;
+constexpr int CV_E1 = 2400, CV_E2 = 16 * 189 + 16 * 128;
 
 struct EpiFourier { static constexpr bool PRE = false;
     bf16_t* Zp; int rowbase, L; float scale;
@@ -1961,9 +2059,9 @@
 #define F1CTX (WSB(bf16_t, WS_F1) + (size_t)8 * 256 * 2 * 2048)
 #define QRAWP WSB(bf16_t, WS_RAW)
 #define KVRAWP (WSB(bf16_t, WS_RAW) + (size_t)RT * 384)
-        ph_s5_lp(l, IN(I_LRE), IN(I_LIM), IN(I_LSTEP), IN(I_BRE), IN(I_BIM), WSB(float2, WS_LP), WSB(float2, WS_BB), WSB(float, WS_LAMT));
-        ph_adarms<XIN>(XLAT, XCTX, IN(I_NMIX) + l * DM, MODL, 0, 1, XNP, RT);
-        ph_convert_weights(lds, l, IN(I_WIN), IN(I_W1), IN(I_W2), IN(I_WOUT), IN(I_WBR), IN(I_WGLU), IN(I_WUQ), IN(I_QNORM), IN(I_WUKV), IN(I_KVNORM), kargs()->ws);
+        if (l != 0 && l_grid() != 256) ph_s5_lp(l, IN(I_LRE), IN(I_LIM), IN(I_LSTEP), IN(I_BRE), IN(I_BIM), WSB(float2, WS_LP), WSB(float2, WS_BB), WSB(float, WS_LAMT), l_bid(), l_grid());
+        ph_adarms<XIN>(XLAT, XCTX, IN(I_NMIX) + l * DM, MODL, 0, 1, XNP, RT, (l != 0 && l_grid() == 256) ? OSB(float, 1 * MiB) : nullptr, WSB(float, WS_MOD) + (size_t)(l > 0 ? l - 1 : 0) * 9 * 6144 + (size_t)8 * 6144 + 5 * 1024);
+        if (l != 0) ph_convert_weights(lds, l, IN(I_WIN), IN(I_W1), IN(I_W2), IN(I_WOUT), IN(I_WBR), IN(I_WGLU), IN(I_WUQ), IN(I_QNORM), IN(I_WUKV), IN(I_KVNORM), kargs()->ws, l_grid() == 256 ? CV_E2 : 0, -1, l_bid(), l_grid(), 1 << 30, 0, 1 << 30);
         if (l == 0) ph_dft_gen(WSB(float, WS_TRIG), OSB(bf16_t, OS_AT), OSB(bf16_t, OS_DFTC));
         ph_wmf(IN(I_NFFN) + l * DM, MODL, WSB(float, WS_WMF));
         GRID_BAR();
@@ -1980,6 +2078,8 @@
         ph_s5_sloc(lds, ZP, WSB(bf16_t, WS_MS), OSB(float, OS_SLOC));
         GRID_BAR();
         unsigned* kvc_ = WSB(unsigned, WS_BAR) + XCD_BAR_WORDS + 128 + 1024 * l;
+        bf16_t* MMP_ = l == 0 ? OSB(bf16_t, 1 * MiB) : WSB(bf16_t, WS_MM);
+        bf16_t* PMP_ = l == 0 ? WSB(bf16_t, WS_QKV) : OSB(bf16_t, OS_PM);
         unsigned* f2c_ = kvc_ + 640;
         ph_f2a(lds, F1LAT, WSB(float, WS_TRIG), OSB(bf16_t, OS_BP));
         dep_signal_x(f2c_, f2c_ + 32 + 16 * bar.x, bar.st[0]);
@@ -2021,20 +2121,27 @@
           S.G = l_grid(); { const int bx = l_bid(); S.vcu = (bx % 8) * (S.G / 8) + bx / 8; }
           const bool mini = !LASTL && S.G == 256;
           S.njobs = mini ? RL / 256 * 4 : NMT * 4; S.nmini = mini ? 128 : 0;
-          EpiMerge E; E.stash = WSB(pg8::u32x4, WS_STASH) + (size_t)l_bid() * 8192; E.MMp = WSB(bf16_t, WS_MM); E.PMp = OSB(bf16_t, OS_PM); pg8::gemm_phase((LAS unsigned char*)lds, S, E); }
+          EpiMerge E; E.stash = WSB(pg8::u32x4, WS_STASH) + (size_t)l_bid() * 8192; E.MMp = MMP_; E.PMp = PMP_; pg8::gemm_phase((LAS unsigned char*)lds, S, E);
+          if (mini && S.vcu >= 128) { ph_s5_lp(l + 1, IN(I_LRE), IN(I_LIM), IN(I_LSTEP), IN(I_BRE), IN(I_BIM), WSB(float2, WS_LP), WSB(float2, WS_BB), WSB(float, WS_LAMT), S.vcu - 128, 128);
+              if (l == 0) ph_convert_weights(lds, l, IN(I_WIN), IN(I_W1), IN(I_W2), IN(I_WOUT), IN(I_WBR), IN(I_WGLU), IN(I_WUQ), IN(I_QNORM), IN(I_WUKV), IN(I_KVNORM), kargs()->ws, CV_E2, CV_E3, S.vcu - 128, 128, 1 << 30, 0, 1 << 30); } }
         GRID_BAR();
-        if (!LASTL && l_grid() == 256) { ph_sum_mm(WSB(bf16_t, WS_MM), OSB(bf16_t, OS_PM)); GRID_BAR(); }
-        { SchedGrid S; S.A = (const char*)WSB(bf16_t, WS_MM); S.B = (const char*)WSB(bf16_t, WS_WOUT); S.lda = 2048; S.ldb = 2048; S.nt = 16; S.nM = NMT; S.nN = 4; S.G = l_grid(); S.c = l_bid(); S.kind = 0; S.aux = 0;
-          EpiResid<XIN, 1> E; E.xlat = XLAT; E.xctx = XCTX; E.olat = WSB(bf16_t, WS_R); E.octx = WSB(bf16_t, WS_XCB); E.mod = MODL; E.gch = 2; E.part = nullptr; E.an = XNP; E.wmf = WSB(float, WS_WMF); E.ss = OSB(float, OS_SS); E.red = (LAS float*)((LAS unsigned char*)lds + 131072); pg8::gemm_phase((LAS unsigned char*)lds, S, E); }
-        GRID_BAR();
-        { SchedGrid S; S.A = (const char*)XNP; S.B = (const char*)WSB(bf16_t, WS_W1); S.lda = 2048; S.ldb = 2048; S.nt = 16; S.nM = NMT; S.nN = 16; S.G = l_grid(); S.c = l_bid(); S.kind = 0; S.aux = 0;
+        if (!LASTL && l_grid() == 256) { ph_sum_mm(MMP_, PMP_); GRID_BAR(); }
+        const bool fuse_ = !LASTL && l_grid() == 256;
+        unsigned* jlc_ = kvc_ + 480;
+        { SchedDep S; S.A = (const char*)MMP_; S.B = (const char*)WSB(bf16_t, WS_WOUT); S.lda = 2048; S.ldb = 2048; S.nt = 16; S.nM = NMT; S.nN = 4; S.G = l_grid(); S.c = l_bid(); S.mode = fuse_ ? 1 : 0; S.dep = nullptr; S.barw = nullptr; S.okpm = -1;
+          EpiResid<XIN, 1> E; E.xlat = XLAT; E.xctx = XCTX; E.olat = WSB(bf16_t, WS_R); E.octx = WSB(bf16_t, WS_XCB); E.mod = MODL; E.gch = 2; E.part = nullptr; E.dep = fuse_ ? jlc_ : nullptr; E.an = XNP; E.wmf = WSB(float, WS_WMF); E.ss = OSB(float, OS_SS); E.red = (LAS float*)((LAS unsigned char*)lds + 131072); pg8::gemm_phase((LAS unsigned char*)lds, S, E); }
+        if (!fuse_) GRID_BAR();
+        { SchedDep S; S.A = (const char*)XNP; S.B = (const char*)WSB(bf16_t, WS_W1); S.lda = 2048; S.ldb = 2048; S.nt = 16; S.nM = NMT; S.nN = 16; S.G = l_grid(); S.c = l_bid(); S.mode = fuse_ ? 2 : 0; S.dep = jlc_; S.barw = WSB(unsigned, WS_BAR); S.okpm = -1;
           EpiFfnUp E; E.O = WSB(bf16_t, WS_H); E.ss = OSB(float, OS_SS); E.cf = WSB(float, WS_CF); E.red = (LAS float*)((LAS unsigned char*)lds + 131072); pg8::gemm_phase((LAS unsigned char*)lds, S, E); }
+        if (fuse_ && (l_bid() >> 3) >= 20)
+            ph_convert_weights(lds, l + 1, IN(I_WIN), IN(I_W1), IN(I_W2), IN(I_WOUT), IN(I_WBR), IN(I_WGLU), IN(I_WUQ), IN(I_QNORM), IN(I_WUKV), IN(I_KVNORM), kargs()->ws, 0, CV_E1, (l_bid() & 7) * 12 + (l_bid() >> 3) - 20, 96, 1 << 30, 0, 1 << 30);
         GRID_BAR();
         { SchedFfnDown S; S.H = (const char*)WSB(bf16_t, WS_H); S.W2 = (const char*)WSB(bf16_t, WS_W2); S.G = l_grid(); S.c = l_bid(); S.nctx = (!LASTL && S.G == 256) ? 128 : 0;
-          EpiResid<1, LASTL ? 0 : 1> E; E.xlat = WSB(bf16_t, WS_R); E.xctx = WSB(bf16_t, WS_XCB); E.olat = LASTL ? (void*)OUTP : (void*)WSB(bf16_t, WS_R); E.octx = WSB(bf16_t, WS_XCB); E.mod = MODL; E.gch = 5; E.part = WSB(float, WS_PD); E.an = nullptr; E.wmf = nullptr; E.ss = nullptr; E.red = nullptr;
+          EpiResid<1, LASTL ? 0 : 1> E; E.xlat = WSB(bf16_t, WS_R); E.xctx = WSB(bf16_t, WS_XCB); E.olat = LASTL ? (void*)OUTP : (void*)WSB(bf16_t, WS_R); E.octx = WSB(bf16_t, WS_XCB); E.mod = MODL; E.gch = 5; E.part = OSB(float, 1 * MiB); E.dep = nullptr; E.an = nullptr; E.wmf = nullptr; E.ss = nullptr; E.red = nullptr;
           if (!LASTL && S.G != 256) { SchedGrid S2; S2.A = S.H; S2.B = S.W2; S2.lda = 8192; S2.ldb = 8192; S2.nt = 64; S2.nM = NMT; S2.nN = 4; S2.G = S.G; S2.c = S.c; S2.kind = 0; S2.aux = 0; pg8::gemm_phase((LAS unsigned char*)lds, S2, E); }
           else pg8::gemm_phase((LAS unsigned char*)lds, S, E); }
-        if (!LASTL && l_grid() == 256) { GRID_BAR(); ph_sum_ffn(WSB(bf16_t, WS_XCB), WSB(float, WS_PD), MODL); }
+        if (!LASTL && l_grid() == 256 && l_bid() >= 128)
+            ph_convert_weights(lds, l + 1, IN(I_WIN), IN(I_W1), IN(I_W2), IN(I_WOUT), IN(I_WBR), IN(I_WGLU), IN(I_WUQ), IN(I_QNORM), IN(I_WUKV), IN(I_KVNORM), kargs()->ws, CV_E1, CV_E2, l_bid() - 128, 128, 1 << 30, 0, 1 << 30);
         if (l + 1 < DEPTH) GRID_BAR();
 }
 __global__ void __launch_bounds__(NT, 2) mega(Args a_unused) {
@@ -2046,6 +2153,8 @@
 
     ph_mod(lds, IN(I_C), IN(I_CCTX), IN(I_ADAW), IN(I_ADAB), WSB(float, WS_MOD));
     ph_trig(WSB(float, WS_TRIG), WSB(bf16_t, WS_D64));
+    ph_s5_lp(0, IN(I_LRE), IN(I_LIM), IN(I_LSTEP), IN(I_BRE), IN(I_BIM), WSB(float2, WS_LP), WSB(float2, WS_BB), WSB(float, WS_LAMT), l_bid(), l_grid());
+    ph_convert_weights(lds, 0, IN(I_WIN), IN(I_W1), IN(I_W2), IN(I_WOUT), IN(I_WBR), IN(I_WGLU), IN(I_WUQ), IN(I_QNORM), IN(I_WUKV), IN(I_KVNORM), kargs()->ws, 0, -1, l_bid(), l_grid(), l_grid() == 256 ? CV_E2 : (1 << 30), l_grid() == 256 ? CV_E3 - CV_E2 : 0, 192);
     GRID_BAR();
     layer_body<0>(lds, bar);
     layer_body<1>(lds, bar);
```

After: 1.856 ms. 2.3% less time.
